# Kernel tuning notes

Measured on AMD Instinct MI355X. Metric: run time of the kernel, lower is better.

## Reference

```python
"""Two-layer hybrid bidirectional encoder trunk with parallel head groups.

Each layer applies one combined input projection to the residual stream x (B, L, D_MODEL).
Its column blocks feed four token mixers that run side by side on the same input:
  A) GQA softmax attention with per-head RMS-normed q/k and 2-D axial rotary positions,
     swept in 128-query blocks;
  B) HGRN2 gated linear recurrence with state expansion and a per-layer forget lower bound
     (forward and backward scans, summed);
  C) Mamba-2 SSD with grouped B/C heads and a centred depthwise conv (forward and backward, summed);
  D) GLA linear attention with a low-rank data-dependent gate (forward and backward, summed).
Each branch output is multiplied by a SiLU gate path of its own width. The four branch outputs
are concatenated (D_INNER = 2 * D_MODEL) and sent through one output projection. Each layer ends
with DeepNorm post-LayerNorm: x <- LN(alpha * x + out).
Input x: (BATCH, SEQ, D_MODEL) float32.  Output: (BATCH, SEQ, D_MODEL).
"""
import math
import jax, jax.numpy as jnp
from jax import lax

D_MODEL = 1024
BATCH = 4
SEQ = 4096
DEPTH = 2

D_INNER = 2 * D_MODEL
GROUP_WIDTH = D_INNER // 4
GRID_W = 64

ATTN_HEADS = 8
ATTN_KV_HEADS = 2
ATTN_HEAD_DIM = GROUP_WIDTH // ATTN_HEADS
Q_BLOCK = 128
ROPE_THETA = 10000.0

HGRN_HEADS = 4
HGRN_WIDTH = GROUP_WIDTH
HGRN_HEAD_V = HGRN_WIDTH // HGRN_HEADS
HGRN_EXPAND = 128
HGRN_KEY_WIDTH = HGRN_HEADS * HGRN_EXPAND

SSD_HEADS = 8
SSD_HEAD_DIM = GROUP_WIDTH // SSD_HEADS
SSD_WIDTH = SSD_HEADS * SSD_HEAD_DIM
SSD_GROUPS = 2
SSD_STATE = 128
SSD_CONV_WIDTH = 5
SSD_CONV_CH = SSD_WIDTH + 2 * SSD_GROUPS * SSD_STATE
SSD_CHUNK = 128

GLA_HEADS = 4
GLA_WIDTH = GROUP_WIDTH
GLA_KEY_WIDTH = GLA_WIDTH // 2
GLA_HEAD_K = GLA_KEY_WIDTH // GLA_HEADS
GLA_HEAD_V = GLA_WIDTH // GLA_HEADS
GLA_GATE_RANK = 16
GLA_GATE_NORMALIZER = 16.0

LIN_CHUNK = 64

DEEPNORM_ALPHA = (2 * DEPTH) ** 0.25
DEEPNORM_BETA = (8 * DEPTH) ** -0.25

IN_SPLITS = (
    ATTN_HEADS * ATTN_HEAD_DIM, ATTN_KV_HEADS * ATTN_HEAD_DIM, ATTN_KV_HEADS * ATTN_HEAD_DIM, GROUP_WIDTH,
    HGRN_KEY_WIDTH, HGRN_KEY_WIDTH, HGRN_KEY_WIDTH, HGRN_WIDTH, HGRN_WIDTH,
    SSD_CONV_CH, SSD_HEADS, SSD_HEADS, SSD_WIDTH,
    GLA_KEY_WIDTH, GLA_KEY_WIDTH, GLA_WIDTH, GLA_GATE_RANK, GLA_GATE_RANK, GLA_WIDTH,
)
N_IN = sum(IN_SPLITS)


def rms_norm(x, gain, eps=1e-6):
    xf = x.astype(jnp.float32)
    y = xf * lax.rsqrt(jnp.mean(xf * xf, axis=-1, keepdims=True) + eps)
    return (y * gain.astype(jnp.float32)).astype(x.dtype)


def layer_norm(x, gain, bias, eps=1e-5):
    xf = x.astype(jnp.float32)
    mu = jnp.mean(xf, axis=-1, keepdims=True)
    xc = xf - mu
    var = jnp.mean(xc * xc, axis=-1, keepdims=True)
    return (xc * lax.rsqrt(var + eps) * gain.astype(jnp.float32) + bias.astype(jnp.float32)).astype(x.dtype)


def split_columns(h, sizes):
    cuts = []
    acc = 0
    for w in sizes[:-1]:
        acc += w
        cuts.append(acc)
    return jnp.split(h, cuts, axis=-1)


def flip_seq(t):
    return jnp.flip(t, axis=1)


def axial_rope_tables(n_tokens):
    rows = n_tokens // GRID_W
    row_pos = jnp.repeat(jnp.arange(rows, dtype=jnp.float32), GRID_W)
    col_pos = jnp.tile(jnp.arange(GRID_W, dtype=jnp.float32), rows)
    axis_dim = ATTN_HEAD_DIM // 2
    inv_freq = jnp.power(ROPE_THETA, -jnp.arange(0, axis_dim, 2, dtype=jnp.float32) / axis_dim)
    ang_r = row_pos[:, None] * inv_freq
    ang_c = col_pos[:, None] * inv_freq
    return (jnp.cos(ang_r), jnp.sin(ang_r), jnp.cos(ang_c), jnp.sin(ang_c))


def _rotate(x, cos, sin):
    x1, x2 = jnp.split(x, 2, axis=-1)
    cos = cos[None, :, None, :].astype(x.dtype)
    sin = sin[None, :, None, :].astype(x.dtype)
    return jnp.concatenate([x1 * cos - x2 * sin, x2 * cos + x1 * sin], axis=-1)


def apply_axial_rope(x, rope):
    cos_r, sin_r, cos_c, sin_c = rope
    x_row, x_col = jnp.split(x, 2, axis=-1)
    return jnp.concatenate([_rotate(x_row, cos_r, sin_r), _rotate(x_col, cos_c, sin_c)], axis=-1)


def attention_branch(q_raw, k_raw, v_raw, z, q_gain, k_gain, rope):
    Bsz, L, _ = q_raw.shape
    group = ATTN_HEADS // ATTN_KV_HEADS
    q = rms_norm(q_raw.reshape(Bsz, L, ATTN_HEADS, ATTN_HEAD_DIM), q_gain)
    k = rms_norm(k_raw.reshape(Bsz, L, ATTN_KV_HEADS, ATTN_HEAD_DIM), k_gain)
    v = v_raw.reshape(Bsz, L, ATTN_KV_HEADS, ATTN_HEAD_DIM)
    q = apply_axial_rope(q, rope)
    k = apply_axial_rope(k, rope)
    q = q.reshape(Bsz, L // Q_BLOCK, Q_BLOCK, ATTN_KV_HEADS, group, ATTN_HEAD_DIM).transpose(1, 0, 2, 3, 4, 5)
    scale = ATTN_HEAD_DIM ** -0.5

    def attend(q_blk):
        s = jnp.einsum('bqkgd,bskd->bkgqs', q_blk, k).astype(jnp.float32) * scale
        p = jax.nn.softmax(s, axis=-1).astype(v.dtype)
        return jnp.einsum('bkgqs,bskd->bqkgd', p, v)

    o = lax.map(attend, q)
    o = o.transpose(1, 0, 2, 3, 4, 5).reshape(Bsz, L, ATTN_HEADS * ATTN_HEAD_DIM)
    return o * jax.nn.silu(z)


def chunked_gated_scan(q, k, v, log_g):
    '''S_t = diag(exp(log_g_t)) S_{t-1} + k_t v_t^T ;  o_t = S_t^T q_t.
    q, k, log_g: (B, L, H, K); v: (B, L, H, V) -> o: (B, L, H, V).'''
    Bsz, L, H, K = q.shape
    V = v.shape[-1]
    n_chunks = L // LIN_CHUNK
    f32 = jnp.float32

    def to_chunks(t):
        return t.astype(f32).reshape(Bsz, n_chunks, LIN_CHUNK, H, t.shape[-1]).transpose(1, 0, 3, 2, 4)

    qc, kc, vc, gc = to_chunks(q), to_chunks(k), to_chunks(v), to_chunks(log_g)
    lower = jnp.tril(jnp.ones((LIN_CHUNK, LIN_CHUNK), bool))[:, :, None]

    def step(state, blk):
        qi, ki, vi, gi = blk
        b = jnp.cumsum(gi, axis=2)
        rel = jnp.where(lower, b[:, :, :, None, :] - b[:, :, None, :, :], -jnp.inf)
        scores = jnp.einsum('bhtk,bhsk,bhtsk->bhts', qi, ki, jnp.exp(rel))
        out = (jnp.einsum('bhts,bhsv->bhtv', scores, vi)
               + jnp.einsum('bhtk,bhkv->bhtv', qi * jnp.exp(b), state))
        b_end = b[:, :, -1:, :]
        state = (jnp.exp(b_end[:, :, 0, :])[..., None] * state
                 + jnp.einsum('bhsk,bhsv->bhkv', ki * jnp.exp(b_end - b), vi))
        return state, out

    state0 = jnp.zeros((Bsz, H, K, V), f32)
    _, out = lax.scan(step, state0, (qc, kc, vc, gc))
    return out.transpose(1, 0, 3, 2, 4).reshape(Bsz, L, H, V).astype(v.dtype)


def bidirectional_gated_scan(q, k_fwd, log_g_fwd, k_bwd, log_g_bwd, v):
    o_f = chunked_gated_scan(q, k_fwd, v, log_g_fwd)
    o_b = flip_seq(chunked_gated_scan(flip_seq(q), flip_seq(k_bwd), flip_seq(v), flip_seq(log_g_bwd)))
    return o_f + o_b


def hgrn2_branch(q_raw, f_fwd_raw, f_bwd_raw, i_raw, z, lower_bound, norm_gain):
    Bsz, L, _ = q_raw.shape
    key_shape = (Bsz, L, HGRN_HEADS, HGRN_EXPAND)
    q = jax.nn.silu(q_raw).reshape(key_shape) * (HGRN_EXPAND ** -0.5)
    v = i_raw.reshape(Bsz, L, HGRN_HEADS, HGRN_HEAD_V)
    lb = jnp.maximum(lower_bound.astype(jnp.float32), 0.0).reshape(HGRN_HEADS, HGRN_EXPAND)
    log_lb = jnp.log(lb)
    log_1m_lb = jnp.log1p(-lb)

    def forget(f_raw):
        f = f_raw.astype(jnp.float32).reshape(key_shape)
        log_f = jnp.logaddexp(log_lb, log_1m_lb + jax.nn.log_sigmoid(f))
        one_minus_f = jnp.exp(log_1m_lb + jax.nn.log_sigmoid(-f))
        return one_minus_f, log_f

    k_f, g_f = forget(f_fwd_raw)
    k_b, g_b = forget(f_bwd_raw)
    o = bidirectional_gated_scan(q, k_f, g_f, k_b, g_b, v).reshape(Bsz, L, HGRN_WIDTH)
    return rms_norm(o, norm_gain) * jax.nn.silu(z)


def segsum(a):
    T = a.shape[-1]
    ae = jnp.broadcast_to(a[..., None], a.shape + (T,))
    cs = jnp.cumsum(jnp.where(jnp.tril(jnp.ones((T, T), bool), -1), ae, 0.0), axis=-2)
    return jnp.where(jnp.tril(jnp.ones((T, T), bool)), cs, -jnp.inf)


def ssd_scan(x, dt, a_coef, b_in, c_in):
    '''h_t = exp(dt_t A) h_{t-1} + dt_t B_t x_t^T ; y_t = h_t^T C_t  (chunked SSD form).
    x: (B,L,H,P), dt: (B,L,H) f32, a_coef: (H,) negative, b_in/c_in: (B,L,G,N) -> (B,L,H,P) f32.'''
    Bsz, L, H, P = x.shape
    G, N = b_in.shape[-2], b_in.shape[-1]
    R = H // G
    C = SSD_CHUNK
    nc = L // C
    f32 = jnp.float32
    xdt = (x.astype(f32) * dt[..., None]).reshape(Bsz, nc, C, G, R, P)
    a = (dt * a_coef).reshape(Bsz, nc, C, H).transpose(0, 1, 3, 2)
    a_cs = jnp.cumsum(a, axis=-1)
    bc = b_in.astype(f32).reshape(Bsz, nc, C, G, N)
    cc = c_in.astype(f32).reshape(Bsz, nc, C, G, N)
    decay_in = jnp.exp(segsum(a)).reshape(Bsz, nc, G, R, C, C)
    cb = jnp.einsum('bclgn,bcsgn->bcgls', cc, bc)
    y_diag = jnp.einsum('bcgls,bcgrls,bcsgrp->bclgrp', cb, decay_in, xdt)
    decay_to_end = jnp.exp(a_cs[..., -1:] - a_cs).reshape(Bsz, nc, G, R, C)
    states = jnp.einsum('bclgn,bcgrl,bclgrp->bcgrpn', bc, decay_to_end, xdt)
    states = jnp.concatenate([jnp.zeros_like(states[:, :1]), states], axis=1)
    chunk_a = jnp.pad(a_cs[..., -1].transpose(0, 2, 1), ((0, 0), (0, 0), (1, 0)))
    decay_chunk = jnp.exp(segsum(chunk_a)).reshape(Bsz, G, R, nc + 1, nc + 1)
    states = jnp.einsum('bgrzc,bcgrpn->bzgrpn', decay_chunk, states)[:, :-1]
    y_off = jnp.einsum('bclgn,bcgrpn,bcgrl->bclgrp', cc, states, jnp.exp(a_cs).reshape(Bsz, nc, G, R, C))
    return (y_diag + y_off).reshape(Bsz, L, H, P)


def centred_depthwise_conv(u, w, b):
    width, ch = w.shape
    y = lax.conv_general_dilated(u, w[:, None, :].astype(u.dtype), window_strides=(1,),
                                 padding=[((width - 1) // 2, width // 2)],
                                 dimension_numbers=('NWC', 'WIO', 'NWC'),
                                 feature_group_count=ch)
    return y + b.astype(u.dtype)


def ssd_branch(xbc, dt_fwd_raw, dt_bwd_raw, z, conv_w, conv_b, dt_bias, a_log, d_skip, norm_gain):
    Bsz, L, _ = xbc.shape
    f32 = jnp.float32
    u = jax.nn.silu(centred_depthwise_conv(xbc, conv_w, conv_b))
    xs, b_in, c_in = jnp.split(u, [SSD_WIDTH, SSD_WIDTH + SSD_GROUPS * SSD_STATE], axis=-1)
    xs = xs.reshape(Bsz, L, SSD_HEADS, SSD_HEAD_DIM)
    b_in = b_in.reshape(Bsz, L, SSD_GROUPS, SSD_STATE)
    c_in = c_in.reshape(Bsz, L, SSD_GROUPS, SSD_STATE)
    dt_f = jax.nn.softplus(dt_fwd_raw.astype(f32) + dt_bias[0].astype(f32))
    dt_b = jax.nn.softplus(dt_bwd_raw.astype(f32) + dt_bias[1].astype(f32))
    a_f = -jnp.exp(a_log[0].astype(f32))
    a_b = -jnp.exp(a_log[1].astype(f32))
    y_f = ssd_scan(xs, dt_f, a_f, b_in, c_in)
    y_b = flip_seq(ssd_scan(flip_seq(xs), flip_seq(dt_b), a_b, flip_seq(b_in), flip_seq(c_in)))
    y = y_f + y_b + d_skip.astype(f32)[:, None] * xs.astype(f32)
    y = y.reshape(Bsz, L, SSD_WIDTH).astype(z.dtype)
    return rms_norm(y * jax.nn.silu(z), norm_gain)


def gla_branch(q_raw, k_raw, v_raw, gk_fwd_low, gk_bwd_low, z, gk_w2, gk_b, norm_gain):
    Bsz, L, _ = q_raw.shape
    key_shape = (Bsz, L, GLA_HEADS, GLA_HEAD_K)
    q = q_raw.reshape(key_shape) * (GLA_HEAD_K ** -0.5)
    k = k_raw.reshape(key_shape)
    v = v_raw.reshape(Bsz, L, GLA_HEADS, GLA_HEAD_V)

    def log_gate(low, w2, b2):
        gk = jnp.einsum('bsr,rk->bsk', low, w2) + b2
        return (jax.nn.log_sigmoid(gk.astype(jnp.float32)) / GLA_GATE_NORMALIZER).reshape(key_shape)

    g_f = log_gate(gk_fwd_low, gk_w2[0], gk_b[0])
    g_b = log_gate(gk_bwd_low, gk_w2[1], gk_b[1])
    o = bidirectional_gated_scan(q, k, g_f, k, g_b, v)
    o = rms_norm(o, norm_gain).reshape(Bsz, L, GLA_WIDTH)
    return o * jax.nn.silu(z)


def setup_inputs(seed: int = 0) -> dict:
    key = jax.random.key(seed)
    ks = jax.random.split(key, 20)
    f32 = jnp.float32

    def nrm(k, shape, scale):
        return jax.random.normal(k, shape, f32) * scale

    x = nrm(ks[0], (BATCH, SEQ, D_MODEL), 1.0)
    w_in = nrm(ks[1], (DEPTH, D_MODEL, N_IN), D_MODEL ** -0.5)
    attn_q_norm = 1.0 + nrm(ks[2], (DEPTH, ATTN_HEAD_DIM), 0.02)
    attn_k_norm = 1.0 + nrm(ks[3], (DEPTH, ATTN_HEAD_DIM), 0.02)
    hgrn_lb_logits = nrm(ks[4], (DEPTH, HGRN_KEY_WIDTH), 0.1)
    hgrn_norm = 1.0 + nrm(ks[5], (DEPTH, HGRN_WIDTH), 0.02)
    ssd_conv_w = nrm(ks[6], (DEPTH, SSD_CONV_WIDTH, SSD_CONV_CH), SSD_CONV_WIDTH ** -0.5)
    ssd_conv_b = nrm(ks[7], (DEPTH, SSD_CONV_CH), 0.02)
    dt0 = jnp.exp(jax.random.uniform(ks[8], (DEPTH, 2, SSD_HEADS), f32,
                                     minval=math.log(1e-3), maxval=math.log(1e-1)))
    ssd_dt_bias = dt0 + jnp.log(-jnp.expm1(-dt0))
    ssd_a_log = jnp.log(jax.random.uniform(ks[9], (DEPTH, 2, SSD_HEADS), f32, minval=1.0, maxval=16.0))
    ssd_d = 1.0 + nrm(ks[10], (DEPTH, SSD_HEADS), 0.02)
    ssd_norm = 1.0 + nrm(ks[11], (DEPTH, SSD_WIDTH), 0.02)
    gla_gk_w2 = nrm(ks[12], (DEPTH, 2, GLA_GATE_RANK, GLA_KEY_WIDTH), GLA_GATE_RANK ** -0.5)
    gla_gk_b = nrm(ks[13], (DEPTH, 2, GLA_KEY_WIDTH), 0.02)
    gla_norm = 1.0 + nrm(ks[14], (DEPTH, GLA_HEAD_V), 0.02)
    w_out = nrm(ks[15], (DEPTH, D_INNER, D_MODEL), (D_INNER ** -0.5) * DEEPNORM_BETA)
    ln_g = 1.0 + nrm(ks[16], (DEPTH, D_MODEL), 0.02)
    ln_b = nrm(ks[17], (DEPTH, D_MODEL), 0.02)
    return {'x': x, 'w_in': w_in, 'attn_q_norm': attn_q_norm, 'attn_k_norm': attn_k_norm,
            'hgrn_lb_logits': hgrn_lb_logits, 'hgrn_norm': hgrn_norm,
            'ssd_conv_w': ssd_conv_w, 'ssd_conv_b': ssd_conv_b, 'ssd_dt_bias': ssd_dt_bias,
            'ssd_a_log': ssd_a_log, 'ssd_d': ssd_d, 'ssd_norm': ssd_norm,
            'gla_gk_w2': gla_gk_w2, 'gla_gk_b': gla_gk_b, 'gla_norm': gla_norm,
            'w_out': w_out, 'ln_g': ln_g, 'ln_b': ln_b}


def reference(x, w_in, attn_q_norm, attn_k_norm, hgrn_lb_logits, hgrn_norm,
              ssd_conv_w, ssd_conv_b, ssd_dt_bias, ssd_a_log, ssd_d, ssd_norm,
              gla_gk_w2, gla_gk_b, gla_norm, w_out, ln_g, ln_b):
    L = x.shape[1]
    rope = axial_rope_tables(L)
    lower_bounds = jnp.cumsum(jax.nn.softmax(hgrn_lb_logits.astype(jnp.float32), axis=0), axis=0)
    lower_bounds = lower_bounds - lower_bounds[0]
    for i in range(DEPTH):
        h = jnp.einsum('bsd,dn->bsn', x, w_in[i])
        (a_q, a_k, a_v, a_z,
         h_q, h_ff, h_fb, h_i, h_z,
         s_xbc, s_dtf, s_dtb, s_z,
         g_q, g_k, g_v, g_lf, g_lb, g_z) = split_columns(h, IN_SPLITS)
        y_a = attention_branch(a_q, a_k, a_v, a_z, attn_q_norm[i], attn_k_norm[i], rope)
        y_h = hgrn2_branch(h_q, h_ff, h_fb, h_i, h_z, lower_bounds[i], hgrn_norm[i])
        y_s = ssd_branch(s_xbc, s_dtf, s_dtb, s_z, ssd_conv_w[i], ssd_conv_b[i],
                         ssd_dt_bias[i], ssd_a_log[i], ssd_d[i], ssd_norm[i])
        y_g = gla_branch(g_q, g_k, g_v, g_lf, g_lb, g_z, gla_gk_w2[i], gla_gk_b[i], gla_norm[i])
        mixed = jnp.concatenate([y_a.astype(x.dtype), y_h.astype(x.dtype),
                                 y_s.astype(x.dtype), y_g.astype(x.dtype)], axis=-1)
        out = jnp.einsum('bsn,nd->bsd', mixed, w_out[i])
        x = layer_norm(DEEPNORM_ALPHA * x + out, ln_g[i], ln_b[i])
    return x
```

## Files before the change

### kernel.hip

```cpp
#include <hip/hip_runtime.h>
#include <hip/hip_cooperative_groups.h>
#include <stdint.h>
#include <stdio.h>
namespace cg = cooperative_groups;

#ifndef ONE_LAUNCH
#define ONE_LAUNCH 1
#endif

#ifndef PH_MASK
#define PH_MASK 0xFFF
#endif
#ifndef PROBE_ST
#define PROBE_ST -1
#endif
#ifndef PROBE_REP
#define PROBE_REP 0
#endif
#ifndef PROBE_PHMAX
#define PROBE_PHMAX 0
#endif
#ifndef PROBE_PHMIN
#define PROBE_PHMIN 0
#endif
#ifndef PROBE_TYPE
#define PROBE_TYPE -1
#endif
#ifndef PROBE_LO
#define PROBE_LO 0
#endif
#ifndef PROBE_HI
#define PROBE_HI 100000
#endif
#define DEV __device__ __forceinline__
typedef unsigned short bf16_t;
typedef short bf16x8 __attribute__((ext_vector_type(8)));
typedef float f32x16 __attribute__((ext_vector_type(16)));
typedef unsigned u32x4 __attribute__((ext_vector_type(4)));
typedef float f32x4 __attribute__((ext_vector_type(4)));

constexpr int NT = 512;
constexpr int T_ALL = 16384, TH = 8192, SEQ = 4096, DM = 1024, NPAD = 7168, DI = 2048, NIN = 6960;
constexpr int A_Q = 0, A_K = 512, A_V = 640, A_Z = 768, H_Q = 1280, H_FF = 1792, H_FB = 2304, H_I = 2816, H_Z = 3328,
              S_X = 3840, S_Z = 4864, G_Q = 5376, G_K = 5632, G_V = 5888, G_Z = 6400, SM0 = 6912;
constexpr size_t OFF_CTRL = 0, OFF_TAB = 65536, OFF_XB = 131072;
constexpr size_t OFF_WIN = OFF_XB + (size_t)T_ALL * DM * 2;
constexpr size_t OFF_WOUT = OFF_WIN + (size_t)NPAD * DM * 2;
constexpr size_t OFF_H = OFF_WOUT + (size_t)DM * DI * 2;
constexpr size_t OFF_SMALL = OFF_H + (size_t)TH * NPAD * 2;
constexpr size_t OFF_OBUF = OFF_SMALL + (size_t)TH * 48 * 4;
constexpr size_t OFF_VT = OFF_OBUF + (size_t)6 * TH * 512 * 2;
constexpr size_t OFF_DB = OFF_VT + (size_t)2 * 2 * 64 * SEQ * 2;
constexpr int NSEG = 8, SLEN = 64 / NSEG;
constexpr size_t OFF_MIXED = OFF_DB + (size_t)64 * NSEG * 128 * 4;
constexpr size_t OFF_SB0 = OFF_MIXED, OFF_SB1 = OFF_SB0 + (size_t)16 * NSEG * 16384 * 2, OFF_SB2 = OFF_SB1 + (size_t)16 * NSEG * 8192 * 2;
constexpr size_t OFF_U = OFF_SB2 + (size_t)32 * NSEG * 8192 * 2;
constexpr size_t OFF_G = OFF_U + (size_t)TH * 1024 * 2;
constexpr size_t WS_END = (OFF_G + (size_t)TH * 512 * 2 > OFF_MIXED + (size_t)TH * DI * 2) ? (OFF_G + (size_t)TH * 512 * 2) : (OFF_MIXED + (size_t)TH * DI * 2);
static_assert(OFF_MIXED + (size_t)TH * DI * 2 <= WS_END, "MIXED must fit");
static_assert(WS_END <= 268435456, "workspace");
constexpr size_t CTRL_BYTES = 65536;
constexpr int CTR_WORD0 = 4096;
constexpr int LDS_BYTES = 148480;
constexpr float LOG2E = 1.4426950408889634f;
constexpr float QSCALE = 0.125f * LOG2E;
constexpr float DN_ALPHA = 1.4142135623730951f;
constexpr int NPHASE = 23;
constexpr int ATT_SPLIT = 256;

struct Params {
  const float* x; const float* w_in; const float* q_gain; const float* k_gain; const float* lb_logits; const float* hgrn_norm;
  const float* conv_w; const float* conv_b; const float* dt_bias; const float* a_log; const float* ssd_d; const float* ssd_norm;
  const float* gk_w2; const float* gk_b; const float* gla_norm; const float* w_out; const float* ln_g; const float* ln_b;
  float* out; unsigned char* ws;
  int phase_begin, phase_end;
};
#define GAS __attribute__((address_space(1)))
struct ParamsG {
  GAS const float* x; GAS const float* w_in; GAS const float* q_gain; GAS const float* k_gain; GAS const float* lb_logits; GAS const float* hgrn_norm;
  GAS const float* conv_w; GAS const float* conv_b; GAS const float* dt_bias; GAS const float* a_log; GAS const float* ssd_d; GAS const float* ssd_norm;
  GAS const float* gk_w2; GAS const float* gk_b; GAS const float* gla_norm; GAS const float* w_out; GAS const float* ln_g; GAS const float* ln_b;
  GAS float* out; GAS unsigned char* ws;
};

DEV void lds_barrier() { asm volatile("s_waitcnt lgkmcnt(0)" ::: "memory"); __builtin_amdgcn_s_barrier(); asm volatile("" ::: "memory"); }
DEV int launder(int v) { asm volatile("" : "+v"(v)); return v; }
DEV float bf2f(bf16_t v) { return __uint_as_float(((unsigned)v) << 16); }
DEV bf16_t f2bf(float f) { unsigned u = __float_as_uint(f); u += 0x7fffu + ((u >> 16) & 1u); return (bf16_t)(u >> 16); }
typedef __bf16 bf16x2_t __attribute__((ext_vector_type(2)));
typedef float f32x2_t __attribute__((ext_vector_type(2)));
DEV unsigned pk2(float lo, float hi) { const f32x2_t f = {lo, hi}; const bf16x2_t b = __builtin_convertvector(f, bf16x2_t); return __builtin_bit_cast(unsigned, b); }
DEV float fsigmoid(float x) { return 1.f / (1.f + __expf(-x)); }
DEV float fsilu(float x) { return x / (1.f + __expf(-x)); }
DEV unsigned cvtpk(float lo, float hi) { return pk2(lo, hi); }
DEV float ex2(float x) { return __builtin_amdgcn_exp2f(x); }
DEV float lg2(float x) { return __builtin_amdgcn_logf(x); }
DEV float frcp(float x) { return __builtin_amdgcn_rcpf(x); }
DEV float lo16(unsigned u) { return __uint_as_float(u << 16); }
DEV float hi16(unsigned u) { return __uint_as_float(u & 0xffff0000u); }
DEV int rowoff(int reg, int h) { return (reg & 3) + 8 * (reg >> 2) + 4 * h; }
DEV f32x16 zero16() { f32x16 z;
#pragma unroll
  for (int i = 0; i < 16; ++i) z[i] = 0.f; return z; }

template <int KD>
DEV void mma32(f32x16& acc, const bf16_t* a, int lda, const bf16_t* b, int ldb, int lane) {
  const int r = lane & 31, h = lane >> 5;
  const bf16_t* ap = a + r * lda + 8 * h;
  const bf16_t* bp = b + r * ldb + 8 * h;
#pragma unroll 1
  for (int k0 = 0; k0 < KD; k0 += 64) {
    bf16x8 av[4], bv[4];
#pragma unroll
    for (int j = 0; j < 4; ++j) { av[j] = *(const bf16x8*)(ap + k0 + 16 * j); bv[j] = *(const bf16x8*)(bp + k0 + 16 * j); }
    __builtin_amdgcn_sched_barrier(0);
#pragma unroll
    for (int j = 0; j < 4; ++j) acc = __builtin_amdgcn_mfma_f32_32x32x16_bf16(av[j], bv[j], acc, 0, 0, 0);
  }
}

DEV int orig_col(int n) {
  if (n < 4864) return n;
  if (n < 6400) return n + 16;
  if (n < 6912) return n + 48;
  if (n < 6928) return n - 2048;
  if (n < 6960) return n - 512;
  return -1;
}

DEV void convert_weights(const ParamsG& p, int l, int which, unsigned char* smem) {
  float* s = (float*)smem;
  const int tid = launder(threadIdx.x);
  const float* win = (const float*)(p.w_in + (size_t)l * DM * NIN);
  const float* wout = (const float*)(p.w_out + (size_t)l * DI * DM);
  bf16_t* wint = (bf16_t*)(p.ws + OFF_WIN);
  bf16_t* woutt = (bf16_t*)(p.ws + OFF_WOUT);
  const int n_in_tiles = (NPAD / 64) * (DM / 64);
  const int n_out_tiles = (DM / 64) * (DI / 64);
  const int it_lo = (which & 1) ? 0 : n_in_tiles, it_hi = (which & 2) ? (n_in_tiles + n_out_tiles) : n_in_tiles;
  for (int it = it_lo + blockIdx.x; it < it_hi; it += gridDim.x) {
    lds_barrier();
    if (it < n_in_tiles) {
      const int n0 = (it / 16) * 64, k0 = (it % 16) * 64;
#pragma unroll
      for (int e = 0; e < 8; ++e) {
        const int idx = e * NT + tid, kk = idx >> 6, nn = idx & 63;
        const int oc = orig_col(n0 + nn);
        s[kk * 65 + nn] = (oc >= 0) ? win[(size_t)(k0 + kk) * NIN + oc] : 0.f;
      }
      lds_barrier();
      const int n = tid >> 3, kc = (tid & 7) * 8;
      uint4 o;
      o.x = pk2(s[(kc + 0) * 65 + n], s[(kc + 1) * 65 + n]); o.y = pk2(s[(kc + 2) * 65 + n], s[(kc + 3) * 65 + n]);
      o.z = pk2(s[(kc + 4) * 65 + n], s[(kc + 5) * 65 + n]); o.w = pk2(s[(kc + 6) * 65 + n], s[(kc + 7) * 65 + n]);
      *(uint4*)(wint + (size_t)(n0 + n) * DM + k0 + kc) = o;
    } else {
      const int j = it - n_in_tiles;
      const int n0 = (j / 32) * 64, k0 = (j % 32) * 64;
#pragma unroll
      for (int e = 0; e < 8; ++e) {
        const int idx = e * NT + tid, kk = idx >> 6, nn = idx & 63;
        s[kk * 65 + nn] = wout[(size_t)(k0 + kk) * DM + n0 + nn];
      }
      lds_barrier();
      const int n = tid >> 3, kc = (tid & 7) * 8;
      uint4 o;
      o.x = pk2(s[(kc + 0) * 65 + n], s[(kc + 1) * 65 + n]); o.y = pk2(s[(kc + 2) * 65 + n], s[(kc + 3) * 65 + n]);
      o.z = pk2(s[(kc + 4) * 65 + n], s[(kc + 5) * 65 + n]); o.w = pk2(s[(kc + 6) * 65 + n], s[(kc + 7) * 65 + n]);
      *(uint4*)(woutt + (size_t)(n0 + n) * DI + k0 + kc) = o;
    }
  }
  lds_barrier();
}

DEV void fsincos(float x, float& s, float& c) {
  const float k = rintf(x * 0.63661977236758134308f);
  float r = fmaf(-k, 1.5707855225e+00f, x);
  r = fmaf(-k, 1.0804273188e-05f, r);
  r = fmaf(-k, 6.0770999344e-11f, r);
  const float r2 = r * r;
  float ps = fmaf(r2, 2.7557319224e-06f, -1.9841269841e-04f);
  ps = fmaf(ps, r2, 8.3333333333e-03f); ps = fmaf(ps, r2, -1.6666666667e-01f);
  const float sinr = fmaf(ps * r2, r, r);
  float pc = fmaf(r2, -2.7557319224e-07f, 2.4801587302e-05f);
  pc = fmaf(pc, r2, -1.3888888889e-03f); pc = fmaf(pc, r2, 4.1666666667e-02f); pc = fmaf(pc, r2, -0.5f);
  const float cosr = fmaf(pc, r2, 1.0f);
  const int q = ((int)k) & 3;
  if (q == 0) { s = sinr; c = cosr; }
  else if (q == 1) { s = cosr; c = -sinr; }
  else if (q == 2) { s = -sinr; c = -cosr; }
  else { s = -cosr; c = sinr; }
}

DEV void phase_pro(const ParamsG& p, unsigned char* smem) {
  const int tid = launder(threadIdx.x);
  const size_t gtid = (size_t)blockIdx.x * NT + tid, gsz = (size_t)gridDim.x * NT;
  const float4* x4 = (const float4*)p.x;
  uint4* xb4 = (uint4*)(p.ws + OFF_XB);
  for (size_t i = gtid; i < (size_t)T_ALL * DM / 8; i += gsz) {
    const float4 a = x4[2 * i], b = x4[2 * i + 1];
    uint4 o; o.x = pk2(a.x, a.y); o.y = pk2(a.z, a.w); o.z = pk2(b.x, b.y); o.w = pk2(b.z, b.w);
    xb4[i] = o;
  }
  if (blockIdx.x == 0) {
    float2* tab = (float2*)(p.ws + OFF_TAB);
    for (int i = tid; i < 64 * 16; i += NT) {
      const int pos = i >> 4, fi = i & 15;
      const float invf = exp2f(-(float)fi * (13.287712379549449f / 16.0f));
      const float ang = (float)pos * invf;
      float sn, cs; fsincos(ang, sn, cs);
      tab[i] = make_float2(cs, sn);
    }
  }
}

namespace pg8 {
#define PG8_LAS __attribute__((address_space(3)))
typedef unsigned short bf16_t;
typedef short bf16x8 __attribute__((ext_vector_type(8)));
typedef float f32x4 __attribute__((ext_vector_type(4)));
typedef unsigned u32x4 __attribute__((ext_vector_type(4)));
constexpr int BM = 256, BK = 64, HALF = 128, HTB = HALF * BK * 2  , STAGE_BYTES = 8 * HTB, NXCD = 8, WGM = 8;

__host__ __device__ __forceinline__ int lds_byte(int r, int c) { const int st = (r >> 4) * 2 + (c >> 5), rr = r & 15, cc = c & 31, ob = rr * 64 + cc * 2; return st * 1024 + (ob ^ (((ob >> 9) & 1) << 5)); }
__host__ __device__ __forceinline__ void stage_rc(int b, int& R, int& C) { const int st = b / 1024, sb = b % 1024, swz = sb ^ (((sb >> 9) & 1) << 5); R = (st >> 1) * 16 + swz / 64; C = (st & 1) * 32 + (swz % 64) / 2; }
__host__ __device__ __forceinline__ int perm32(int rho) { const int n = rho >> 4, i = rho & 15; return 8 * (i >> 2) + 4 * n + (i & 3); }

struct Unit { int pm, pn; };
struct Gemm { const bf16_t* A; const bf16_t* Bt; int M, N, K; };

__device__ __forceinline__ unsigned cvt_pk_bf16(float lo, float hi) { unsigned r; asm volatile("v_cvt_pk_bf16_f32 %0, %1, %2" : "=v"(r) : "v"(lo), "v"(hi)); return r; }

struct XcdOrder {
    int rpx, nN, x, c, ncu, skew;
    __device__ void init(int M, int N, int skew_ = 0) { rpx = (M / BM) / NXCD; nN = N / BM; x = blockIdx.x & 7; c = blockIdx.x >> 3; ncu = gridDim.x >> 3; skew = skew_; }
    __device__ bool next(int i, Unit& u) const {
        const int total = rpx * nN, full = (total / ncu) * ncu;
        int j = c + i * ncu;
        if (skew < 0 && j >= full) return false;
        if (skew > 0 && j >= full) { const int cc = c - skew; j = (cc >= 0 && i == total / ncu) ? full + cc : total; }
        if (j >= total) return false; u.pm = rpx * x + (j % rpx); u.pn = j / rpx; return true; }
    __device__ bool tail(int q, Unit& u, int& hh) const {
        const int total = rpx * nN, full = (total / ncu) * ncu, left = total - full;
        if (q >= 2 * left) return false;
        const int j = full + (q % left); hh = q / left; u.pm = rpx * x + (j % rpx); u.pn = j / rpx; return true; }
    __device__ __forceinline__ void a_ready(const Unit&) const {}
    __device__ __forceinline__ void done(const Unit&) const {}
};
struct EpiIn {
    static constexpr bool PERM = true, AFTER_DRAIN = false;
    bf16_t* O; int ldc; float* small; int small_pn;
    __device__ __forceinline__ void one(const f32x4 (&a)[2][4][2], int pn, int row0, int wc, int fq) const {
        const int col0 = pn * BM + wc * 32 + 8 * fq;
        if (pn == small_pn) {
            const int c = wc * 32 + 8 * fq;
            if (c < 48) {
#pragma unroll
                for (int m = 0; m < 4; ++m) { float* rp = small + (size_t)(row0 + m * 16) * 48 + c; *(f32x4*)rp = a[0][m][0]; *(f32x4*)(rp + 4) = a[0][m][1]; }
            }
            return;
        }
        const int act = (pn == 5 || pn == 6) ? 1 : ((pn == 21) ? 2 : 0);
#pragma unroll
        for (int m = 0; m < 4; ++m) { bf16_t* rowp = O + (size_t)(row0 + m * 16) * ldc + col0;
#pragma unroll
            for (int bj = 0; bj < 2; ++bj) { f32x4 v0 = a[bj][m][0], v1 = a[bj][m][1];
                if (act == 1) {
#pragma unroll
                    for (int e = 0; e < 4; ++e) {
                        v0[e] = v0[e] * __builtin_amdgcn_rcpf(1.f + __builtin_amdgcn_exp2f(fminf(-v0[e] * 1.4426950408889634f, 80.f))) * 0.08838834764831845f;
                        v1[e] = v1[e] * __builtin_amdgcn_rcpf(1.f + __builtin_amdgcn_exp2f(fminf(-v1[e] * 1.4426950408889634f, 80.f))) * 0.08838834764831845f; }
                } else if (act == 2) { v0 = v0 * 0.125f; v1 = v1 * 0.125f; }
                u32x4 w; w.x = cvt_pk_bf16(v0[0], v0[1]); w.y = cvt_pk_bf16(v0[2], v0[3]); w.z = cvt_pk_bf16(v1[0], v1[1]); w.w = cvt_pk_bf16(v1[2], v1[3]);
                *(u32x4*)(rowp + bj * HALF) = w; } }
    }
    __device__ __forceinline__ void operator()(const f32x4 (&acc)[2][2][4][2], const Unit& u, int wr, int wc, int fr, int fq) const {
        const int row0 = u.pm * BM + wr * 64 + fr;
#pragma unroll
        for (int ai = 0; ai < 2; ++ai) one(acc[ai], u.pn, row0 + ai * HALF, wc, fq);
    }
};
struct EpiOut {
    static constexpr bool PERM = true, AFTER_DRAIN = false;
    const float* X; float* Y; int ldc; float alpha;
    __device__ __forceinline__ void one(const f32x4 (&a)[2][4][2], int pn, int row0, int wc, int fq) const {
        const int col0 = pn * BM + wc * 32 + 8 * fq;
#pragma unroll
        for (int m = 0; m < 4; ++m) { const size_t off = (size_t)(row0 + m * 16) * ldc + col0;
#pragma unroll
            for (int bj = 0; bj < 2; ++bj) { const f32x4 x0 = *(const f32x4*)(X + off + bj * HALF), x1 = *(const f32x4*)(X + off + bj * HALF + 4);
                *(f32x4*)(Y + off + bj * HALF) = x0 * alpha + a[bj][m][0]; *(f32x4*)(Y + off + bj * HALF + 4) = x1 * alpha + a[bj][m][1]; } }
    }
    __device__ __forceinline__ void operator()(const f32x4 (&acc)[2][2][4][2], const Unit& u, int wr, int wc, int fr, int fq) const {
        const int row0 = u.pm * BM + wr * 64 + fr;
#pragma unroll
        for (int ai = 0; ai < 2; ++ai) one(acc[ai], u.pn, row0 + ai * HALF, wc, fq);
    }
};

template <class Epi, class Sched, bool ALIGN_EPI = false, bool SP2 = false>
__device__ __forceinline__ void gemm_phase(PG8_LAS unsigned char* lds, const Gemm g, const Sched& S, const Epi& E) {
    const int tid = launder((int)threadIdx.x), wid = __builtin_amdgcn_readfirstlane(tid >> 6), lane = tid & 63, wr = wid >> 2, wc = wid & 3, fr = lane & 15, fq = lane >> 4;
    const int K = g.K, nt = K / BK;
    unsigned voffA[2], voffB[2];
#pragma unroll
    for (int i = 0; i < 2; ++i) { int R, C; stage_rc(tid * 16 + i * 8192, R, C); const int Rb = Epi::PERM ? ((R & ~31) + perm32(R & 31)) : R;
        voffA[i] = (unsigned)(R * K + C) * 2u; voffB[i] = (unsigned)(Rb * K + C) * 2u; }
    const size_t kstep = (size_t)(BK * 2);
    const size_t hstep = (size_t)HALF * K * 2;
    const size_t tstep = 2 * hstep;
    const unsigned ldsw = (unsigned)wid * 1024u;
    const int aoff = lds_byte(wr * 64 + fr, fq * 8), boff = lds_byte(wc * 32 + fr, fq * 8);
#define PG8_SA(b, h) (((b) * 2 + (h)) * HTB)
#define PG8_SB(b, h) ((4 + (b) * 2 + (h)) * HTB)
#define PG8_STAGE(bufoff, gbase, voff) do { _Pragma("unroll") for (int _i = 0; _i < 2; ++_i) \
        __builtin_amdgcn_global_load_lds((const unsigned*)((const char*)(gbase) + (voff)[_i]), (PG8_LAS unsigned*)(lds + (bufoff) + ldsw + _i * 8192), 16, 0, 0); } while (0)
#define PG8_LDA(dst, b, h) do { _Pragma("unroll") for (int m = 0; m < 4; ++m) _Pragma("unroll") for (int k = 0; k < 2; ++k) dst[m][k] = *(const PG8_LAS bf16x8*)(lds + PG8_SA(b, h) + aoff + m * 2048 + k * 1024); } while (0)
#define PG8_LDB(dst, b, h) do { _Pragma("unroll") for (int n = 0; n < 2; ++n) _Pragma("unroll") for (int k = 0; k < 2; ++k) dst[n][k] = *(const PG8_LAS bf16x8*)(lds + PG8_SB(b, h) + boff + n * 2048 + k * 1024); } while (0)
#define PG8_MMA(ai, bj, At, Bt) do { __builtin_amdgcn_s_setprio(1); _Pragma("unroll") for (int m = 0; m < 4; ++m) _Pragma("unroll") for (int n = 0; n < 2; ++n) _Pragma("unroll") for (int k = 0; k < 2; ++k) \
        acc[ai][bj][m][n] = __builtin_amdgcn_mfma_f32_16x16x32_bf16(Bt[n][k], At[m][k], acc[ai][bj][m][n], 0, 0, 0); __builtin_amdgcn_s_setprio(0); } while (0)
#define PG8_WAIT_V(n) asm volatile("s_waitcnt vmcnt(" #n ")" ::: "memory")
#define PG8_WAIT_L(n) asm volatile("s_waitcnt lgkmcnt(" #n ")" ::: "memory")
#define PG8_BAR __builtin_amdgcn_s_barrier()
#define PG8_SCHED __builtin_amdgcn_sched_barrier(0)
    Unit cur, nxt; int ui = 0;
    if (!S.next(0, cur)) return;
    f32x4 acc[2][2][4][2];
#pragma unroll
    for (int a = 0; a < 2; ++a)
#pragma unroll
        for (int b = 0; b < 2; ++b)
#pragma unroll
            for (int m = 0; m < 4; ++m)
#pragma unroll
                for (int n = 0; n < 2; ++n) acc[a][b][m][n] = (f32x4){0.f, 0.f, 0.f, 0.f};
    bf16x8 At[4][2], B0[2][2], B1[2][2];
    const char* cA = (const char*)g.A + (size_t)cur.pm * tstep; const char* cB = (const char*)g.Bt + (size_t)cur.pn * tstep;
    S.a_ready(cur);
    if constexpr (SP2) {
        PG8_STAGE(PG8_SB(0, 0), cB, voffB); PG8_STAGE(PG8_SB(0, 1), cB + hstep, voffB); PG8_STAGE(PG8_SA(0, 0), cA, voffA); PG8_STAGE(PG8_SA(0, 1), cA + hstep, voffA);
        if (wr == 1) PG8_BAR;
        PG8_WAIT_V(2); PG8_BAR;
        PG8_STAGE(PG8_SB(1, 0), cB + kstep, voffB); PG8_STAGE(PG8_SA(1, 0), cA + kstep, voffA); PG8_STAGE(PG8_SB(1, 1), cB + hstep + kstep, voffB);
        PG8_WAIT_V(6); PG8_BAR;
    } else {
        PG8_STAGE(PG8_SB(0, 0), cB, voffB); PG8_STAGE(PG8_SA(0, 0), cA, voffA); PG8_STAGE(PG8_SB(0, 1), cB + hstep, voffB); PG8_STAGE(PG8_SA(0, 1), cA + hstep, voffA);
        if (wr == 1) PG8_BAR;
        PG8_WAIT_V(4); PG8_BAR;
        PG8_STAGE(PG8_SB(1, 0), cB + kstep, voffB); PG8_STAGE(PG8_SA(1, 0), cA + kstep, voffA); PG8_STAGE(PG8_SB(1, 1), cB + hstep + kstep, voffB);
        PG8_WAIT_V(6); PG8_BAR;
    }
    for (;;) {
        const bool has_next = S.next(ui + 1, nxt);
        const char* nA = has_next ? (const char*)g.A + (size_t)nxt.pm * tstep : cA; const char* nB = has_next ? (const char*)g.Bt + (size_t)nxt.pn * tstep : cB;
        for (int t = 0; t < nt; t += 2) {
            const bool last = (t == nt - 2);
            const char* a1 = cA + (size_t)(t + 1) * kstep;
            const char* a2 = last ? nA : cA + (size_t)(t + 2) * kstep; const char* b2 = last ? nB : cB + (size_t)(t + 2) * kstep;
            const char* a3 = a2 + kstep; const char* b3 = b2 + kstep;
            if (last && has_next) S.a_ready(nxt);
            if constexpr (SP2) {
            PG8_LDB(B0, 0, 0); PG8_LDB(B1, 0, 1); PG8_SCHED; PG8_LDA(At, 0, 0); PG8_STAGE(PG8_SA(1, 1), a1 + hstep, voffA);
            PG8_WAIT_V(8); PG8_WAIT_L(0); PG8_BAR; PG8_MMA(0, 0, At, B0); PG8_MMA(0, 1, At, B1); PG8_BAR; PG8_SCHED;
            PG8_LDA(At, 0, 1); PG8_STAGE(PG8_SB(0, 0), b2, voffB); PG8_STAGE(PG8_SB(0, 1), b2 + hstep, voffB); PG8_STAGE(PG8_SA(0, 0), a2, voffA);
            PG8_WAIT_V(8); PG8_WAIT_L(0); PG8_BAR; PG8_MMA(1, 0, At, B0); PG8_MMA(1, 1, At, B1); PG8_BAR; PG8_SCHED;
            PG8_LDB(B0, 1, 0); PG8_LDB(B1, 1, 1); PG8_SCHED; PG8_LDA(At, 1, 0); PG8_STAGE(PG8_SA(0, 1), a2 + hstep, voffA);
            PG8_WAIT_V(8); PG8_WAIT_L(0); PG8_BAR; PG8_MMA(0, 0, At, B0); PG8_MMA(0, 1, At, B1); PG8_BAR; PG8_SCHED;
            PG8_LDA(At, 1, 1); PG8_STAGE(PG8_SB(1, 0), b3, voffB); PG8_STAGE(PG8_SB(1, 1), b3 + hstep, voffB); PG8_STAGE(PG8_SA(1, 0), a3, voffA);
            PG8_WAIT_V(8); PG8_WAIT_L(0); PG8_BAR; PG8_MMA(1, 0, At, B0); PG8_MMA(1, 1, At, B1); PG8_BAR; PG8_SCHED;
            } else {
            PG8_LDB(B0, 0, 0); PG8_SCHED; PG8_LDA(At, 0, 0); PG8_STAGE(PG8_SA(1, 1), a1 + hstep, voffA);
            PG8_WAIT_L(8); PG8_BAR; PG8_WAIT_L(0); PG8_MMA(0, 0, At, B0); PG8_BAR; PG8_SCHED;
            PG8_LDB(B1, 0, 1); PG8_STAGE(PG8_SB(0, 0), b2, voffB);
            PG8_BAR; PG8_WAIT_L(0); PG8_MMA(0, 1, At, B1); PG8_BAR;
            PG8_LDA(At, 0, 1); PG8_STAGE(PG8_SA(0, 0), a2, voffA);
            PG8_BAR; PG8_WAIT_L(0); PG8_MMA(1, 0, At, B0); PG8_BAR; PG8_SCHED;
            PG8_STAGE(PG8_SB(0, 1), b2 + hstep, voffB);
            PG8_WAIT_V(6); PG8_BAR; PG8_MMA(1, 1, At, B1); PG8_BAR;
            PG8_LDB(B0, 1, 0); PG8_SCHED; PG8_LDA(At, 1, 0); PG8_STAGE(PG8_SA(0, 1), a2 + hstep, voffA);
            PG8_WAIT_L(8); PG8_BAR; PG8_WAIT_L(0); PG8_MMA(0, 0, At, B0); PG8_BAR; PG8_SCHED;
            PG8_LDB(B1, 1, 1); PG8_STAGE(PG8_SB(1, 0), b3, voffB);
            PG8_BAR; PG8_WAIT_L(0); PG8_MMA(0, 1, At, B1); PG8_BAR;
            PG8_LDA(At, 1, 1); PG8_STAGE(PG8_SA(1, 0), a3, voffA);
            PG8_BAR; PG8_WAIT_L(0); PG8_MMA(1, 0, At, B0); PG8_BAR; PG8_SCHED;
            PG8_STAGE(PG8_SB(1, 1), b3 + hstep, voffB);
            PG8_WAIT_V(6); PG8_BAR; PG8_MMA(1, 1, At, B1); PG8_BAR;
            }
        }
        if constexpr (ALIGN_EPI) { if (wr == 0) PG8_BAR; }
        if constexpr (!Epi::AFTER_DRAIN) { E(acc, cur, wr, wc, fr, fq); S.done(cur); }
        if (!has_next) break;
#pragma unroll
        for (int a = 0; a < 2; ++a)
#pragma unroll
            for (int b = 0; b < 2; ++b)
#pragma unroll
                for (int m = 0; m < 4; ++m)
#pragma unroll
                    for (int n = 0; n < 2; ++n) acc[a][b][m][n] = (f32x4){0.f, 0.f, 0.f, 0.f};
        cur = nxt; cA = nA; cB = nB; ++ui;
        if constexpr (ALIGN_EPI) { if (wr == 1) PG8_BAR; }
    }
    PG8_WAIT_V(0);
    if constexpr (!ALIGN_EPI) { if (wr == 0) PG8_BAR; }
    PG8_BAR;
    if constexpr (Epi::AFTER_DRAIN) { E.fused(acc, cur, wr, wc, fr, fq, lds, wid, lane); S.done(cur); }
#undef PG8_SA
#undef PG8_SB
#undef PG8_STAGE
#undef PG8_LDA
#undef PG8_LDB
#undef PG8_MMA
#undef PG8_WAIT_V
#undef PG8_WAIT_L
#undef PG8_BAR
#undef PG8_SCHED
}

template <class Epi>
__device__ __forceinline__ void gemm_half(PG8_LAS unsigned char* lds, const Gemm g, int pm, int pn, int hh, const Epi& E) {
    const int tid = launder((int)threadIdx.x), wid = __builtin_amdgcn_readfirstlane(tid >> 6), lane = tid & 63, wr = wid >> 2, wc = wid & 3, fr = lane & 15, fq = lane >> 4;
    const int K = g.K, nt = K / BK;
    unsigned voffA[2], voffB[2];
#pragma unroll
    for (int i = 0; i < 2; ++i) { int R, C; stage_rc(tid * 16 + i * 8192, R, C); const int Rb = Epi::PERM ? ((R & ~31) + perm32(R & 31)) : R;
        voffA[i] = (unsigned)(R * K + C) * 2u; voffB[i] = (unsigned)(Rb * K + C) * 2u; }
    const size_t kstep = (size_t)(BK * 2);
    const size_t hstep = (size_t)HALF * K * 2;
    const unsigned ldsw = (unsigned)wid * 1024u;
    const int aoff = lds_byte(wr * 64 + fr, fq * 8), boff = lds_byte(wc * 32 + fr, fq * 8);
    constexpr int SETB = 3 * HTB;
#define HU_STAGE(bufoff, gbase, voff) do { _Pragma("unroll") for (int _i = 0; _i < 2; ++_i) \
        __builtin_amdgcn_global_load_lds((const unsigned*)((const char*)(gbase) + (voff)[_i]), (PG8_LAS unsigned*)(lds + (bufoff) + ldsw + _i * 8192), 16, 0, 0); } while (0)
#define HU_STAGE3(so, kt) do { HU_STAGE((so), cB + (size_t)(kt) * kstep, voffB); HU_STAGE((so) + HTB, cB + hstep + (size_t)(kt) * kstep, voffB); HU_STAGE((so) + 2 * HTB, cA + (size_t)(kt) * kstep, voffA); } while (0)
#define HU_LDA(dst, so) do { _Pragma("unroll") for (int m = 0; m < 4; ++m) _Pragma("unroll") for (int k = 0; k < 2; ++k) dst[m][k] = *(const PG8_LAS bf16x8*)(lds + (so) + 2 * HTB + aoff + m * 2048 + k * 1024); } while (0)
#define HU_LDB(dst, so, h) do { _Pragma("unroll") for (int n = 0; n < 2; ++n) _Pragma("unroll") for (int k = 0; k < 2; ++k) dst[n][k] = *(const PG8_LAS bf16x8*)(lds + (so) + (h) * HTB + boff + n * 2048 + k * 1024); } while (0)
#define HU_MMA(bj, At, Bt) do { __builtin_amdgcn_s_setprio(1); _Pragma("unroll") for (int m = 0; m < 4; ++m) _Pragma("unroll") for (int n = 0; n < 2; ++n) _Pragma("unroll") for (int k = 0; k < 2; ++k) \
        acc[bj][m][n] = __builtin_amdgcn_mfma_f32_16x16x32_bf16(Bt[n][k], At[m][k], acc[bj][m][n], 0, 0, 0); __builtin_amdgcn_s_setprio(0); } while (0)
#define HU_WAIT_V(n) asm volatile("s_waitcnt vmcnt(" #n ")" ::: "memory")
#define HU_WAIT_L(n) asm volatile("s_waitcnt lgkmcnt(" #n ")" ::: "memory")
#define HU_BAR __builtin_amdgcn_s_barrier()
#define HU_SCHED __builtin_amdgcn_sched_barrier(0)
    f32x4 acc[2][4][2];
#pragma unroll
    for (int b = 0; b < 2; ++b)
#pragma unroll
        for (int m = 0; m < 4; ++m)
#pragma unroll
            for (int n = 0; n < 2; ++n) acc[b][m][n] = (f32x4){0.f, 0.f, 0.f, 0.f};
    bf16x8 At[4][2], B0[2][2], B1[2][2];
    const char* cA = (const char*)g.A + ((size_t)pm * 2 + hh) * hstep; const char* cB = (const char*)g.Bt + (size_t)pn * 2 * hstep;
    HU_STAGE3(0, 0);
    if (wr == 1) HU_BAR;
    HU_WAIT_V(0); HU_BAR;
    HU_STAGE3(SETB, 1);
    HU_BAR;
    int so = 0, so2 = 2 * SETB;
    for (int t = 0; t < nt; ++t) {
        HU_LDB(B0, so, 0); HU_LDB(B1, so, 1); HU_SCHED; HU_LDA(At, so);
        if (t + 2 < nt) { HU_STAGE3(so2, t + 2); HU_WAIT_V(6); } else { HU_WAIT_V(0); }
        HU_WAIT_L(0); HU_BAR; HU_MMA(0, At, B0); HU_MMA(1, At, B1); HU_BAR; HU_SCHED;
        so = (so == 2 * SETB) ? 0 : so + SETB; so2 = (so2 == 2 * SETB) ? 0 : so2 + SETB;
    }
    if (wr == 0) HU_BAR;
    E.one(acc, pn, pm * BM + hh * HALF + wr * 64 + fr, wc, fq);
    HU_BAR;
#undef HU_STAGE
#undef HU_STAGE3
#undef HU_LDA
#undef HU_LDB
#undef HU_MMA
#undef HU_WAIT_V
#undef HU_WAIT_L
#undef HU_BAR
#undef HU_SCHED
}
}

DEV void phase_inproj(const ParamsG& p, int l, int hf, int skew, unsigned char* smem) {
  pg8::Gemm g{(const bf16_t*)(p.ws + OFF_XB) + (size_t)hf * TH * DM, (const bf16_t*)(p.ws + OFF_WIN), TH, NPAD, DM};
  pg8::XcdOrder S; S.init(TH, NPAD, -1);
  pg8::EpiIn E{(bf16_t*)(p.ws + OFF_H), NPAD, (float*)(p.ws + OFF_SMALL), SM0 / 256};
  pg8::gemm_phase<pg8::EpiIn, pg8::XcdOrder, true, true>((PG8_LAS unsigned char*)smem, g, S, E);
  for (int q = S.c; ; q += S.ncu) { pg8::Unit u; int hh; if (!S.tail(q, u, hh)) break; pg8::gemm_half<pg8::EpiIn>((PG8_LAS unsigned char*)smem, g, u.pm, u.pn, hh, E); }
}

DEV void phase_outproj(const ParamsG& p, int l, int hf, unsigned char* smem) {
  pg8::Gemm g{(const bf16_t*)(p.ws + OFF_MIXED), (const bf16_t*)(p.ws + OFF_WOUT), TH, DM, DI};
  pg8::XcdOrder S; S.init(TH, DM, -1);
  const float* xin = (const float*)(((l == 0) ? p.x : (GAS const float*)p.out) + (size_t)hf * TH * DM);
  pg8::EpiOut E{xin, (float*)(p.out + (size_t)hf * TH * DM), DM, DN_ALPHA};
  const int total = S.rpx * S.nN;
  for (int q = S.c; q < 2 * total; q += S.ncu) {
    const int j = q % total, hh = q / total;
    pg8::gemm_half<pg8::EpiOut>((PG8_LAS unsigned char*)smem, g, S.rpx * S.x + (j % S.rpx), j / S.rpx, hh, E);
  }
}

DEV void phase_ln(const ParamsG& p, int l, int hf) {
  const int tid = launder(threadIdx.x), lane = tid & 63, w = tid >> 6;
  const float* g = (const float*)(p.ln_g + l * DM); const float* b = (const float*)(p.ln_b + l * DM);
  bf16_t* xb = (bf16_t*)(p.ws + OFF_XB);
  for (int r0 = (blockIdx.x * 8 + w) * 4; r0 < TH; r0 += gridDim.x * 32) {
    f32x4 v[4][4];
#pragma unroll
    for (int i = 0; i < 4; ++i)
#pragma unroll
      for (int j = 0; j < 4; ++j) v[i][j] = __builtin_nontemporal_load((const f32x4*)(p.out + (size_t)(hf * TH + r0 + i) * DM) + j * 64 + lane);
    f32x4 gg[4], bb[4];
#pragma unroll
    for (int j = 0; j < 4; ++j) { gg[j] = ((const f32x4*)g)[j * 64 + lane]; bb[j] = ((const f32x4*)b)[j * 64 + lane]; }
#pragma unroll
    for (int i = 0; i < 4; ++i) {
      const int row = hf * TH + r0 + i;
      float sm = 0.f;
#pragma unroll
      for (int j = 0; j < 4; ++j) sm += (v[i][j][0] + v[i][j][1]) + (v[i][j][2] + v[i][j][3]);
#pragma unroll
      for (int o = 32; o >= 1; o >>= 1) sm += __shfl_xor(sm, o);
      const float mu = sm * (1.f / DM);
      float q = 0.f;
#pragma unroll
      for (int j = 0; j < 4; ++j) { const f32x4 d = v[i][j] - mu; q += (d[0] * d[0] + d[1] * d[1]) + (d[2] * d[2] + d[3] * d[3]); }
#pragma unroll
      for (int o = 32; o >= 1; o >>= 1) q += __shfl_xor(q, o);
      const float rstd = rsqrtf(q * (1.f / DM) + 1e-5f);
#pragma unroll
      for (int j = 0; j < 4; ++j) {
        const f32x4 o = (v[i][j] - mu) * rstd * gg[j] + bb[j];
        ((f32x4*)(p.out + (size_t)row * DM))[j * 64 + lane] = o;
        if (l == 0) *(uint2*)(xb + (size_t)row * DM + (j * 64 + lane) * 4) = make_uint2(pk2(o[0], o[1]), pk2(o[2], o[3]));
      }
    }
  }
}

DEV void attn_item(const ParamsG& p, int l, int item, unsigned char* smem) {
  const int tid = launder(threadIdx.x), lane = tid & 63, w = tid >> 6, r = lane & 31, h = lane >> 5;
  const int qt = item & 15, head = (item >> 4) & 7, bl = item >> 7;
  const int kvh = head >> 2;
  bf16_t* Hh = (bf16_t*)(p.ws + OFF_H);
  const bf16_t* VT = (const bf16_t*)(p.ws + OFF_VT);
  const size_t rowbase = (size_t)bl * SEQ;
  float mq = fabsf(p.q_gain[l * 64 + lane]), mk = fabsf(p.k_gain[l * 64 + lane]);
#pragma unroll
  for (int o = 32; o >= 1; o >>= 1) { mq = fmaxf(mq, __shfl_xor(mq, o)); mk = fmaxf(mk, __shfl_xor(mk, o)); }
  const float M2 = 8.f * mq * mk * LOG2E * 1.01f;
  const int qrow = qt * 256 + w * 32 + r;
  const bf16_t* qp = Hh + (rowbase + qrow) * NPAD + A_Q + head * 64 + 8 * h;
  bf16x8 qf[4];
#pragma unroll
  for (int ks = 0; ks < 4; ++ks) qf[ks] = *(const bf16x8*)(qp + ks * 16);
  f32x16 o0 = zero16(), o1 = zero16();
  f32x2_t lsum2 = {0.f, 0.f};
  const int srow = tid >> 3, sch = (tid & 7) * 8;
  const bf16_t* kp = Hh + (rowbase + srow) * NPAD + A_K + kvh * 64 + sch;
  const bf16_t* vp = VT + ((size_t)((bl * 2 + kvh) * 64 + srow)) * SEQ + sch;
  union PB { bf16x8 v; unsigned u[4]; };
  auto qk = [&](int st, f32x16& s0, f32x16& s1) __attribute__((always_inline)) {
    const bf16_t* sK = (const bf16_t*)(smem + st * 18432);
#pragma unroll
    for (int i = 0; i < 16; ++i) { s0[i] = -M2; s1[i] = -M2; }
    bf16x8 a0[4], a1[4];
#pragma unroll
    for (int ks = 0; ks < 4; ++ks) { a0[ks] = *(const bf16x8*)(sK + r * 72 + ks * 16 + 8 * h); a1[ks] = *(const bf16x8*)(sK + (32 + r) * 72 + ks * 16 + 8 * h); }
    __builtin_amdgcn_sched_barrier(0);
#pragma unroll
    for (int ks = 0; ks < 4; ++ks) {
      s0 = __builtin_amdgcn_mfma_f32_32x32x16_bf16(a0[ks], qf[ks], s0, 0, 0, 0);
      s1 = __builtin_amdgcn_mfma_f32_32x32x16_bf16(a1[ks], qf[ks], s1, 0, 0, 0);
    }
  };
  auto soft = [&](f32x16& s0, f32x16& s1, PB (&pb)[2][2]) __attribute__((always_inline)) {
#pragma unroll
    for (int i = 0; i < 16; ++i) { s0[i] = __builtin_amdgcn_exp2f(s0[i]); s1[i] = __builtin_amdgcn_exp2f(s1[i]); lsum2 += (f32x2_t){s0[i], s1[i]}; }
#pragma unroll
    for (int s = 0; s < 2; ++s)
#pragma unroll
      for (int j = 0; j < 4; ++j) {
        pb[0][s].u[j] = pk2(s0[8 * s + 2 * j], s0[8 * s + 2 * j + 1]);
        pb[1][s].u[j] = pk2(s1[8 * s + 2 * j], s1[8 * s + 2 * j + 1]);
      }
  };
  auto pv = [&](int st, const PB (&pb)[2][2]) __attribute__((always_inline)) {
    const bf16_t* sV = (const bf16_t*)(smem + st * 18432 + 9216);
    union VF { bf16x8 v; uint2 u[2]; };
    VF a0[2][2], a1[2][2];
#pragma unroll
    for (int kt2 = 0; kt2 < 2; ++kt2)
#pragma unroll
      for (int s = 0; s < 2; ++s) {
        const int kb = kt2 * 32 + 16 * s + 4 * h;
        a0[kt2][s].u[0] = *(const uint2*)(sV + r * 72 + kb); a0[kt2][s].u[1] = *(const uint2*)(sV + r * 72 + kb + 8);
        a1[kt2][s].u[0] = *(const uint2*)(sV + (32 + r) * 72 + kb); a1[kt2][s].u[1] = *(const uint2*)(sV + (32 + r) * 72 + kb + 8);
      }
    __builtin_amdgcn_sched_barrier(0);
#pragma unroll
    for (int kt2 = 0; kt2 < 2; ++kt2)
#pragma unroll
      for (int s = 0; s < 2; ++s) {
        o0 = __builtin_amdgcn_mfma_f32_32x32x16_bf16(a0[kt2][s].v, pb[kt2][s].v, o0, 0, 0, 0);
        o1 = __builtin_amdgcn_mfma_f32_32x32x16_bf16(a1[kt2][s].v, pb[kt2][s].v, o1, 0, 0, 0);
      }
  };
  auto compute2 = [&](int sta, int stb) __attribute__((always_inline)) {
    f32x16 sa0, sa1, sb0, sb1; PB pa[2][2], pbb[2][2];
    qk(sta, sa0, sa1); qk(stb, sb0, sb1);
    soft(sa0, sa1, pa); pv(sta, pa);
    soft(sb0, sb1, pbb); pv(stb, pbb);
  };
  constexpr int NKT = SEQ / 64;
  auto sstore = [&](int st, const u32x4& kk, const u32x4& vv) __attribute__((always_inline)) {
    *(u32x4*)(smem + st * 18432 + srow * 144 + sch * 2) = kk;
    *(u32x4*)(smem + st * 18432 + 9216 + srow * 144 + sch * 2) = vv;
  };
  u32x4 k0 = *(const u32x4*)kp, v0 = *(const u32x4*)vp;
  u32x4 k1 = *(const u32x4*)(kp + (size_t)64 * NPAD), v1 = *(const u32x4*)(vp + 64);
  sstore(0, k0, v0); sstore(1, k1, v1);
  k0 = *(const u32x4*)(kp + (size_t)2 * 64 * NPAD); v0 = *(const u32x4*)(vp + 2 * 64);
  k1 = *(const u32x4*)(kp + (size_t)3 * 64 * NPAD); v1 = *(const u32x4*)(vp + 3 * 64);
  lds_barrier();
  for (int kt = 0; kt < NKT; kt += 4) {
    sstore(2, k0, v0); sstore(3, k1, v1);
    if (kt + 4 < NKT) {
      k0 = *(const u32x4*)(kp + (size_t)(kt + 4) * 64 * NPAD); v0 = *(const u32x4*)(vp + (kt + 4) * 64);
      k1 = *(const u32x4*)(kp + (size_t)(kt + 5) * 64 * NPAD); v1 = *(const u32x4*)(vp + (kt + 5) * 64);
    }
    compute2(0, 1);
    lds_barrier();
    if (kt + 4 < NKT) {
      sstore(0, k0, v0); sstore(1, k1, v1);
      if (kt + 6 < NKT) {
        k0 = *(const u32x4*)(kp + (size_t)(kt + 6) * 64 * NPAD); v0 = *(const u32x4*)(vp + (kt + 6) * 64);
        k1 = *(const u32x4*)(kp + (size_t)(kt + 7) * 64 * NPAD); v1 = *(const u32x4*)(vp + (kt + 7) * 64);
      }
    }
    compute2(2, 3);
    lds_barrier();
  }
  float lsum = lsum2[0] + lsum2[1];
  lsum += __shfl_xor(lsum, 32);
  const float inv = 1.f / lsum;
  const bf16_t* zp = Hh + (rowbase + qrow) * NPAD + A_Z + head * 64;
  bf16_t* op = Hh + (rowbase + qrow) * NPAD + A_Q + head * 64;
#pragma unroll
  for (int dt = 0; dt < 2; ++dt)
#pragma unroll
    for (int g = 0; g < 4; ++g) {
      const int d0 = dt * 32 + 8 * g + 4 * h;
      const uint2 zz = *(const uint2*)(zp + d0);
      const float z0 = bf2f((bf16_t)(zz.x & 0xffff)), z1 = bf2f((bf16_t)(zz.x >> 16)), z2 = bf2f((bf16_t)(zz.y & 0xffff)), z3 = bf2f((bf16_t)(zz.y >> 16));
      const f32x16& oo = dt ? o1 : o0;
      uint2 ov;
      ov.x = pk2(oo[4 * g + 0] * inv * fsilu(z0), oo[4 * g + 1] * inv * fsilu(z1));
      ov.y = pk2(oo[4 * g + 2] * inv * fsilu(z2), oo[4 * g + 3] * inv * fsilu(z3));
      *(uint2*)(op + d0) = ov;
    }
  lds_barrier();
}

constexpr int L_QT = 0, L_KT = 17408, L_QC = 34816, L_KHT = 52224, L_VT = 70656, L_ST = 89088,
              L_D = 123904, L_TOT = 124416, L_ACS = 128512, L_DT = 129024;

template <int K, int V> struct ScanGeom {
  static constexpr int KP = K + 8;
  static constexpr int NS = (K / 32) * (V / 32) / 8;
};

template <int K, int V>
DEV void scan_write_state(unsigned char* smem, const f32x16* S, int w, int lane) {
  constexpr int KP = K + 8, NS = ScanGeom<K, V>::NS, NVT = V / 32;
  bf16_t* sST = (bf16_t*)(smem + L_ST);
  const int c = lane & 31, h = lane >> 5;
#pragma unroll
  for (int i = 0; i < NS; ++i) {
    const int tile = w * NS + i, kt = tile / NVT, nt = tile % NVT;
#pragma unroll
    for (int g = 0; g < 4; ++g) {
      uint2 o; o.x = pk2(S[i][4 * g + 0], S[i][4 * g + 1]); o.y = pk2(S[i][4 * g + 2], S[i][4 * g + 3]);
      *(uint2*)(sST + (nt * 32 + c) * KP + kt * 32 + 8 * g + 4 * h) = o;
    }
  }
}

template <int K, int V, bool SSDM>
DEV void scan_core(unsigned char* smem, f32x16* S, bf16_t* orow0, int dir, int w, int lane, bool do_out, const float* sAcs) {
  constexpr int KP = K + 8, NS = ScanGeom<K, V>::NS, NVT = V / 32, NOT = 2 * NVT;
  const bf16_t* sQt = (const bf16_t*)(smem + L_QT); const bf16_t* sKt = (const bf16_t*)(smem + L_KT);
  const bf16_t* sQc = (const bf16_t*)(smem + L_QC); const bf16_t* sKhT = (const bf16_t*)(smem + L_KHT);
  const bf16_t* sVT = (const bf16_t*)(smem + L_VT);
  const bf16_t* sST = (const bf16_t*)(smem + L_ST); const float* sD = (const float*)(smem + L_D);
  const int c = lane & 31, h = lane >> 5;
  if (do_out && w < NOT) {
    const int tt = w / NVT, nt = w % NVT;
    f32x16 acc = zero16();
    union VB { bf16x8 v; uint2 u[2]; };
    VB vbf[2][2];
#pragma unroll
    for (int st = 0; st < 2; ++st)
#pragma unroll
      for (int s2 = 0; s2 < 2; ++s2) {
        const int kb = st * 32 + 16 * s2 + 4 * h;
        vbf[st][s2].u[0] = *(const uint2*)(sVT + (nt * 32 + c) * 72 + kb); vbf[st][s2].u[1] = *(const uint2*)(sVT + (nt * 32 + c) * 72 + kb + 8);
      }
#pragma unroll
    for (int st = 0; st < 2; ++st) {
      if (st <= tt) {
        f32x16 pt = zero16();
        mma32<K>(pt, sKt + st * 32 * KP, KP, sQt + tt * 32 * KP, KP, lane);
        const int tau = tt * 32 + c;
        const float at = SSDM ? sAcs[tau] : 0.f;
        f32x4 asg[4];
#pragma unroll
        for (int g = 0; g < 4; ++g) asg[g] = SSDM ? *(const f32x4*)(sAcs + st * 32 + 8 * g + 4 * h) : (f32x4){0.f, 0.f, 0.f, 0.f};
#pragma unroll
        for (int reg = 0; reg < 16; ++reg) {
          const int sig = st * 32 + rowoff(reg, h);
          float v = pt[reg];
          if (SSDM) v *= ex2(at - asg[reg >> 2][reg & 3]);
          pt[reg] = (sig <= tau) ? v : 0.f;
        }
#pragma unroll
        for (int s2 = 0; s2 < 2; ++s2) {
          union { bf16x8 v; unsigned u[4]; } pa;
#pragma unroll
          for (int j = 0; j < 4; ++j) pa.u[j] = pk2(pt[8 * s2 + 2 * j], pt[8 * s2 + 2 * j + 1]);
          acc = __builtin_amdgcn_mfma_f32_32x32x16_bf16(pa.v, vbf[st][s2].v, acc, 0, 0, 0);
        }
      }
    }
    mma32<K>(acc, sQc + tt * 32 * KP, KP, sST + nt * 32 * KP, KP, lane);
    {
      const int l1 = lane & 1, l2 = (lane >> 1) & 1;
#pragma unroll
      for (int g = 0; g < 4; ++g) {
        const float a0 = acc[4 * g], a1 = acc[4 * g + 1], a2 = acc[4 * g + 2], a3 = acc[4 * g + 3];
        const float n0 = __builtin_bit_cast(float, __builtin_amdgcn_update_dpp(0, __builtin_bit_cast(int, a0), 0xB1, 0xF, 0xF, false));
        const float n1 = __builtin_bit_cast(float, __builtin_amdgcn_update_dpp(0, __builtin_bit_cast(int, a1), 0xB1, 0xF, 0xF, false));
        const float n2 = __builtin_bit_cast(float, __builtin_amdgcn_update_dpp(0, __builtin_bit_cast(int, a2), 0xB1, 0xF, 0xF, false));
        const float n3 = __builtin_bit_cast(float, __builtin_amdgcn_update_dpp(0, __builtin_bit_cast(int, a3), 0xB1, 0xF, 0xF, false));
        const unsigned A = l1 ? pk2(n1, a1) : pk2(a0, n0);
        const unsigned B = l1 ? pk2(n3, a3) : pk2(a2, n2);
        const unsigned send = l2 ? A : B, keep = l2 ? B : A;
        const unsigned recv = (unsigned)__builtin_amdgcn_update_dpp(0, (int)send, 0x4E, 0xF, 0xF, false);
        const int tau = tt * 32 + 8 * g + 4 * h + 2 * l2 + l1;
        const int tok = dir ? (63 - tau) : tau;
        *(uint2*)(orow0 + (size_t)tok * 512 + nt * 32 + 4 * (c >> 2)) = l2 ? make_uint2(recv, keep) : make_uint2(keep, recv);
      }
    }
  }
  {
    const int kt = (w * NS) / NVT;
    f32x4 dv[4];
#pragma unroll
    for (int g = 0; g < 4; ++g) dv[g] = *(const f32x4*)(sD + kt * 32 + 8 * g + 4 * h);
#pragma unroll
    for (int i = 0; i < NS; ++i) {
      const int nt = (w * NS + i) % NVT;
      const bf16_t* ap = sKhT + kt * 32 * 72 + c * 72 + 8 * h;
      const bf16_t* bp = sVT + nt * 32 * 72 + c * 72 + 8 * h;
      bf16x8 av[4], bv[4];
#pragma unroll
      for (int j = 0; j < 4; ++j) { av[j] = *(const bf16x8*)(ap + 16 * j); bv[j] = *(const bf16x8*)(bp + 16 * j); }
      __builtin_amdgcn_sched_barrier(0);
#pragma unroll
      for (int reg = 0; reg < 16; ++reg) S[i][reg] *= dv[reg >> 2][reg & 3];
#pragma unroll
      for (int j = 0; j < 4; ++j) S[i] = __builtin_amdgcn_mfma_f32_32x32x16_bf16(av[j], bv[j], S[i], 0, 0, 0);
    }
  }
}

template <int K, int V>
DEV void state_store(bf16_t* buf, const f32x16* S, int w, int lane) {
  constexpr int NS = ScanGeom<K, V>::NS, NVT = V / 32;
  const int c = lane & 31, h = lane >> 5;
#pragma unroll
  for (int i = 0; i < NS; ++i) {
    const int tile = w * NS + i, kt = tile / NVT, nt = tile % NVT;
#pragma unroll
    for (int reg = 0; reg < 16; ++reg) buf[(kt * 32 + rowoff(reg, h)) * V + nt * 32 + c] = f2bf(S[i][reg]);
  }
}
template <int K, int V>
DEV void state_load(const float* buf, f32x16* S, int w, int lane) {
  constexpr int NS = ScanGeom<K, V>::NS, NVT = V / 32;
  const int c = lane & 31, h = lane >> 5;
#pragma unroll
  for (int i = 0; i < NS; ++i) {
    const int tile = w * NS + i, kt = tile / NVT, nt = tile % NVT;
#pragma unroll
    for (int reg = 0; reg < 16; ++reg) S[i][reg] = buf[(kt * 32 + rowoff(reg, h)) * V + nt * 32 + c];
  }
}

template <int K, int V>
DEV void state_combine(const bf16_t* ubase, int ustride, const float* dbase, int seg, f32x16* S, int w, int lane) {
  constexpr int NS = ScanGeom<K, V>::NS, NVT = V / 32;
  const int c = lane & 31, h = lane >> 5;
  for (int j = 0; j < seg; ++j) {
    const bf16_t* buf = ubase + (size_t)j * ustride;
    const float* dj = dbase + j * 128;
    float u[NS][16]; f32x4 dv[NS][4];
#pragma unroll
    for (int i = 0; i < NS; ++i) {
      const int tile = w * NS + i, kt = tile / NVT, nt = tile % NVT;
#pragma unroll
      for (int g = 0; g < 4; ++g) dv[i][g] = *(const f32x4*)(dj + kt * 32 + 8 * g + 4 * h);
#pragma unroll
      for (int reg = 0; reg < 16; ++reg) u[i][reg] = bf2f(buf[(kt * 32 + rowoff(reg, h)) * V + nt * 32 + c]);
    }
#pragma unroll
    for (int i = 0; i < NS; ++i)
#pragma unroll
      for (int reg = 0; reg < 16; ++reg) S[i][reg] = (j > 0 ? dv[i][reg >> 2][reg & 3] * S[i][reg] : 0.f) + u[i][reg];
  }
}

#define PACK8_LO(v) (u32x4){((v)[0] & 0xffffu) | ((v)[1] << 16), ((v)[2] & 0xffffu) | ((v)[3] << 16), ((v)[4] & 0xffffu) | ((v)[5] << 16), ((v)[6] & 0xffffu) | ((v)[7] << 16)}
#define PACK8_HI(v) (u32x4){((v)[0] >> 16) | ((v)[1] & 0xffff0000u), ((v)[2] >> 16) | ((v)[3] & 0xffff0000u), ((v)[4] >> 16) | ((v)[5] & 0xffff0000u), ((v)[6] >> 16) | ((v)[7] & 0xffff0000u)}
#define CVT8(f) (u32x4){pk2((f)[0], (f)[1]), pk2((f)[2], (f)[3]), pk2((f)[4], (f)[5]), pk2((f)[6], (f)[7])}


DEV void hgrn_item(const ParamsG& p, int l, int it, int seg, int mode, unsigned char* smem) {
  const int bl = it >> 3, head = (it >> 1) & 3, dir = it & 1;
  const bool do_out = (mode == 3);
  constexpr int K = 128, V = 128, KPW = 68;
  const int tid = launder(threadIdx.x), lane = tid & 63, w = tid >> 6;
  const int cp = tid & 63, tg = tid >> 6, ch0 = 2 * cp;
  const bf16_t* Hh = (const bf16_t*)(p.ws + OFF_H);
  bf16_t* OB = (bf16_t*)(p.ws + OFF_OBUF) + (size_t)(0 * 2 + dir) * TH * 512;
  const size_t rowbase = (size_t)bl * SEQ;
  float lb0 = 0.f, lb1 = 0.f;
  if (l > 0) {
    lb0 = fsigmoid(p.lb_logits[512 + head * 128 + ch0] - p.lb_logits[head * 128 + ch0]);
    lb1 = fsigmoid(p.lb_logits[512 + head * 128 + ch0 + 1] - p.lb_logits[head * 128 + ch0 + 1]);
  }
  const float om0 = 1.f - lb0, om1 = 1.f - lb1;
  const int fbase = dir ? H_FB : H_FF;
  unsigned* sQt = (unsigned*)(smem + L_QT); unsigned* sKt = (unsigned*)(smem + L_KT); unsigned* sQc = (unsigned*)(smem + L_QC);
  bf16_t* sKhT = (bf16_t*)(smem + L_KHT); bf16_t* sVT = (bf16_t*)(smem + L_VT);
  float* sD = (float*)(smem + L_D); float* sTot = (float*)(smem + L_TOT);
  f32x16 S[2]; S[0] = zero16(); S[1] = zero16();
  bf16_t* sbuf = (bf16_t*)(p.ws + OFF_SB0) + ((size_t)it * NSEG + seg) * 16384;
  if (do_out) state_combine<K, V>((const bf16_t*)(p.ws + OFF_SB0) + (size_t)it * NSEG * 16384, 16384, (const float*)(p.ws + OFF_DB) + (size_t)it * NSEG * 128, seg, S, w, lane);
  float dlog0 = 0.f, dlog1 = 0.f;
  unsigned pf[8], qq[8], vv[8];
  float g0[8], g1[8], kx0[8], kx1[8];
  auto gloadA = [&](int cidx) __attribute__((always_inline)) {
    const int chunk = dir ? (63 - cidx) : cidx;
#pragma unroll
    for (int i = 0; i < 8; ++i) {
      const int tau = 8 * tg + i;
      const int tok = chunk * 64 + (dir ? (63 - tau) : tau);
      pf[i] = ((const unsigned*)(Hh + (rowbase + tok) * NPAD + head * 128 + fbase))[cp];
    }
  };
  auto gloadB = [&](int cidx) __attribute__((always_inline)) {
    const int chunk = dir ? (63 - cidx) : cidx;
#pragma unroll
    for (int i = 0; i < 8; ++i) {
      const int tau = 8 * tg + i;
      const int tok = chunk * 64 + (dir ? (63 - tau) : tau);
      const unsigned* rp = (const unsigned*)(Hh + (rowbase + tok) * NPAD + head * 128) + cp;
      vv[i] = rp[H_I / 2];
      qq[i] = do_out ? rp[H_Q / 2] : 0u;
    }
  };
  auto stage1 = [&]() __attribute__((always_inline)) {
    float r0 = 0.f, r1 = 0.f;
#pragma unroll
    for (int i = 0; i < 8; ++i) {
      const float e0 = ex2(fminf(-lo16(pf[i]) * LOG2E, 80.f)), e1 = ex2(fminf(-hi16(pf[i]) * LOG2E, 80.f));
      const float s0 = frcp(1.f + e0), s1 = frcp(1.f + e1);
      r0 += lg2(lb0 + om0 * s0); r1 += lg2(lb1 + om1 * s1);
      g0[i] = r0; g1[i] = r1;
      kx0[i] = om0 * e0 * s0; kx1[i] = om1 * e1 * s1;
    }
    *(float2*)(sTot + tg * 128 + ch0) = make_float2(r0, r1);
  };
  gloadA(seg * SLEN); gloadB(seg * SLEN);
  stage1();
  if (SLEN > 1) gloadA(seg * SLEN + 1);
  for (int ci = 0; ci < SLEN; ++ci) {
    const int cidx = seg * SLEN + ci;
    const int chunk = dir ? (63 - cidx) : cidx;
    lds_barrier();
    float off0 = 0.f, off1 = 0.f, ref0 = 0.f, ref1 = 0.f, be0 = 0.f, be1 = 0.f;
    float2 tl[8];
#pragma unroll
    for (int j = 0; j < 8; ++j) tl[j] = *(const float2*)(sTot + j * 128 + ch0);
    __builtin_amdgcn_sched_barrier(0);
#pragma unroll
    for (int j = 0; j < 8; ++j) {
      const float2 t = tl[j];
      if (j < tg) { off0 += t.x; off1 += t.y; }
      if (j < 4) { ref0 += t.x; ref1 += t.y; }
      be0 += t.x; be1 += t.y;
    }
    dlog0 += be0; dlog1 += be1;
    const float eref0 = ex2(ref0), eref1 = ex2(ref1), ebr0 = ex2(be0 - ref0), ebr1 = ex2(be1 - ref1);
    const float d0 = off0 - ref0, d1 = off1 - ref1;
    float kh0[8], kh1[8];
#pragma unroll
    for (int i = 0; i < 8; ++i) {
      const int tau = 8 * tg + i;
      const float E0 = ex2(g0[i] + d0), E1 = ex2(g1[i] + d1);
      const float kt0 = kx0[i] * frcp(E0), kt1 = kx1[i] * frcp(E1);
      if (do_out) {
        const float qt0 = lo16(qq[i]) * E0, qt1 = hi16(qq[i]) * E1;
        sQt[tau * KPW + cp] = pk2(qt0, qt1);
        sKt[tau * KPW + cp] = pk2(kt0, kt1);
        sQc[tau * KPW + cp] = pk2(qt0 * eref0, qt1 * eref1);
      }
      kh0[i] = kt0 * ebr0; kh1[i] = kt1 * ebr1;
    }
    *(u32x4*)(sKhT + ch0 * 72 + 8 * tg) = CVT8(kh0);
    *(u32x4*)(sKhT + (ch0 + 1) * 72 + 8 * tg) = CVT8(kh1);
    *(u32x4*)(sVT + ch0 * 72 + 8 * tg) = PACK8_LO(vv);
    *(u32x4*)(sVT + (ch0 + 1) * 72 + 8 * tg) = PACK8_HI(vv);
    if (tg == 0) *(float2*)(sD + ch0) = make_float2(ex2(be0), ex2(be1));
    if (do_out) scan_write_state<K, V>(smem, S, w, lane);
    if (ci + 1 < SLEN) gloadB(cidx + 1);
    lds_barrier();
    scan_core<K, V, false>(smem, S, OB + (rowbase + (size_t)chunk * 64) * 512 + head * 128, dir, w, lane, do_out, nullptr);
    if (ci + 1 < SLEN) { stage1(); if (ci + 2 < SLEN) gloadA(cidx + 2); }
  }
  if (!do_out) {
    state_store<K, V>(sbuf, S, w, lane);
    if (tg == 0) *(float2*)((float*)(p.ws + OFF_DB) + ((size_t)it * NSEG + seg) * 128 + ch0) = make_float2(ex2(dlog0), ex2(dlog1));
  }
  lds_barrier();
}

DEV void gla_item(const ParamsG& p, int l, int it, int seg, int mode, unsigned char* smem) {
  const int j16 = it - 16, bl = j16 >> 3, head = (j16 >> 1) & 3, dir = j16 & 1;
  const bool do_out = (mode == 3);
  constexpr int K = 64, V = 128, KPW = 36;
  const int tid = launder(threadIdx.x), lane = tid & 63, w = tid >> 6;
  const int cp = tid & 31, tg = tid >> 5, ch0 = 2 * cp;
  const int vp2 = tid & 63, vg = tid >> 6;
  const bf16_t* Hh = (const bf16_t*)(p.ws + OFF_H);
  const bf16_t* Gb = (const bf16_t*)(p.ws + OFF_G);
  bf16_t* OB = (bf16_t*)(p.ws + OFF_OBUF) + (size_t)(2 * 2 + dir) * TH * 512;
  const size_t rowbase = (size_t)bl * SEQ;
  unsigned* sQt = (unsigned*)(smem + L_QT); unsigned* sKt = (unsigned*)(smem + L_KT); unsigned* sQc = (unsigned*)(smem + L_QC);
  bf16_t* sKhT = (bf16_t*)(smem + L_KHT); bf16_t* sVT = (bf16_t*)(smem + L_VT);
  float* sD = (float*)(smem + L_D); float* sTot = (float*)(smem + L_TOT);
  f32x16 S[1]; S[0] = zero16();
  bf16_t* sbuf = (bf16_t*)(p.ws + OFF_SB1) + ((size_t)j16 * NSEG + seg) * 8192;
  if (do_out) state_combine<K, V>((const bf16_t*)(p.ws + OFF_SB1) + (size_t)j16 * NSEG * 8192, 8192, (const float*)(p.ws + OFF_DB) + (size_t)it * NSEG * 128, seg, S, w, lane);
  float dlog0 = 0.f, dlog1 = 0.f;
  unsigned pg[4];
  float g0[4], g1[4]; unsigned kk[4], qq[4], vv[8];
  auto gloadA = [&](int cidx) __attribute__((always_inline)) {
    const int chunk = dir ? (63 - cidx) : cidx;
#pragma unroll
    for (int i = 0; i < 4; ++i) {
      const int tau = 4 * tg + i;
      const int tok = chunk * 64 + (dir ? (63 - tau) : tau);
      pg[i] = ((const unsigned*)(Gb + (rowbase + tok) * 512 + dir * 256 + head * 64))[cp];
    }
  };
  auto gloadB = [&](int cidx) __attribute__((always_inline)) {
    const int chunk = dir ? (63 - cidx) : cidx;
#pragma unroll
    for (int i = 0; i < 4; ++i) {
      const int tau = 4 * tg + i;
      const int tok = chunk * 64 + (dir ? (63 - tau) : tau);
      const unsigned* rp = (const unsigned*)(Hh + (rowbase + tok) * NPAD + head * 64) + cp;
      kk[i] = rp[G_K / 2]; qq[i] = do_out ? rp[G_Q / 2] : 0u;
    }
#pragma unroll
    for (int i = 0; i < 8; ++i) {
      const int tau = 8 * vg + i;
      const int tok = chunk * 64 + (dir ? (63 - tau) : tau);
      vv[i] = ((const unsigned*)(Hh + (rowbase + tok) * NPAD + G_V + head * 128))[vp2];
    }
  };
  auto stage1 = [&]() __attribute__((always_inline)) {
    float r0 = 0.f, r1 = 0.f;
#pragma unroll
    for (int i = 0; i < 4; ++i) { r0 += lo16(pg[i]); r1 += hi16(pg[i]); g0[i] = r0; g1[i] = r1; }
    *(float2*)(sTot + tg * 64 + ch0) = make_float2(r0, r1);
  };
  gloadA(seg * SLEN); gloadB(seg * SLEN);
  stage1();
  if (SLEN > 1) gloadA(seg * SLEN + 1);
  for (int ci = 0; ci < SLEN; ++ci) {
    const int cidx = seg * SLEN + ci;
    const int chunk = dir ? (63 - cidx) : cidx;
    lds_barrier();
    float off0 = 0.f, off1 = 0.f, ref0 = 0.f, ref1 = 0.f, be0 = 0.f, be1 = 0.f;
    float2 tl[16];
#pragma unroll
    for (int j = 0; j < 16; ++j) tl[j] = *(const float2*)(sTot + j * 64 + ch0);
    __builtin_amdgcn_sched_barrier(0);
#pragma unroll
    for (int j = 0; j < 16; ++j) {
      const float2 t = tl[j];
      if (j < tg) { off0 += t.x; off1 += t.y; }
      if (j < 8) { ref0 += t.x; ref1 += t.y; }
      be0 += t.x; be1 += t.y;
    }
    dlog0 += be0; dlog1 += be1;
    const float eref0 = ex2(ref0), eref1 = ex2(ref1), ebr0 = ex2(be0 - ref0), ebr1 = ex2(be1 - ref1);
    const float d0 = off0 - ref0, d1 = off1 - ref1;
    float kh0[4], kh1[4];
#pragma unroll
    for (int i = 0; i < 4; ++i) {
      const int tau = 4 * tg + i;
      const float E0 = ex2(g0[i] + d0), E1 = ex2(g1[i] + d1);
      const float kt0 = lo16(kk[i]) * frcp(E0), kt1 = hi16(kk[i]) * frcp(E1);
      if (do_out) {
        const float qt0 = lo16(qq[i]) * E0, qt1 = hi16(qq[i]) * E1;
        sQt[tau * KPW + cp] = pk2(qt0, qt1);
        sKt[tau * KPW + cp] = pk2(kt0, kt1);
        sQc[tau * KPW + cp] = pk2(qt0 * eref0, qt1 * eref1);
      }
      kh0[i] = kt0 * ebr0; kh1[i] = kt1 * ebr1;
    }
    *(uint2*)(sKhT + ch0 * 72 + 4 * tg) = make_uint2(pk2(kh0[0], kh0[1]), pk2(kh0[2], kh0[3]));
    *(uint2*)(sKhT + (ch0 + 1) * 72 + 4 * tg) = make_uint2(pk2(kh1[0], kh1[1]), pk2(kh1[2], kh1[3]));
    *(u32x4*)(sVT + (2 * vp2) * 72 + 8 * vg) = PACK8_LO(vv);
    *(u32x4*)(sVT + (2 * vp2 + 1) * 72 + 8 * vg) = PACK8_HI(vv);
    if (tg == 0) *(float2*)(sD + ch0) = make_float2(ex2(be0), ex2(be1));
    if (do_out) scan_write_state<K, V>(smem, S, w, lane);
    if (ci + 1 < SLEN) gloadB(cidx + 1);
    lds_barrier();
    scan_core<K, V, false>(smem, S, OB + (rowbase + (size_t)chunk * 64) * 512 + head * 128, dir, w, lane, do_out, nullptr);
    if (ci + 1 < SLEN) { stage1(); if (ci + 2 < SLEN) gloadA(cidx + 2); }
  }
  if (!do_out) {
    state_store<K, V>(sbuf, S, w, lane);
    if (tg == 0) *(float2*)((float*)(p.ws + OFF_DB) + ((size_t)it * NSEG + seg) * 128 + ch0) = make_float2(ex2(dlog0), ex2(dlog1));
  }
  lds_barrier();
}

DEV void ssd_item(const ParamsG& p, int l, int it, int seg, int mode, unsigned char* smem) {
  const int j32 = it - 32, bl = j32 >> 4, head = (j32 >> 1) & 7, dir = j32 & 1;
  const bool do_out = (mode == 3);
  constexpr int K = 128, V = 64, KPW = 68;
  const int tid = launder(threadIdx.x), lane = tid & 63, w = tid >> 6;
  const int cp = tid & 63, tg = tid >> 6, n0 = 2 * cp;
  const int xp = tid & 31, xg = tid >> 5;
  const int grp = head >> 2;
  const bf16_t* U = (const bf16_t*)(p.ws + OFF_U);
  const float* SMALL = (const float*)(p.ws + OFF_SMALL);
  bf16_t* OB = (bf16_t*)(p.ws + OFF_OBUF) + (size_t)(1 * 2 + dir) * TH * 512;
  const size_t rowbase = (size_t)bl * SEQ;
  unsigned* sQt = (unsigned*)(smem + L_QT); unsigned* sKt = (unsigned*)(smem + L_KT); unsigned* sQc = (unsigned*)(smem + L_QC);
  bf16_t* sKhT = (bf16_t*)(smem + L_KHT); bf16_t* sVT = (bf16_t*)(smem + L_VT);
  float* sD = (float*)(smem + L_D);
  const float dtb = p.dt_bias[(l * 2 + dir) * 8 + head];
  const float Acoef = -__expf(p.a_log[(l * 2 + dir) * 8 + head]) * LOG2E;
  f32x16 S[1]; S[0] = zero16();
  bf16_t* sbuf = (bf16_t*)(p.ws + OFF_SB2) + ((size_t)j32 * NSEG + seg) * 8192;
  if (do_out) state_combine<K, V>((const bf16_t*)(p.ws + OFF_SB2) + (size_t)j32 * NSEG * 8192, 8192, (const float*)(p.ws + OFF_DB) + (size_t)it * NSEG * 128, seg, S, w, lane);
  float dlog = 0.f;
  unsigned bb[8], cc[8], xx[4];
  float rdt = 0.f;
  auto gloadA = [&](int cidx) __attribute__((always_inline)) {
    const int chunk = dir ? (63 - cidx) : cidx;
    if (w == 0) {
      const int tok = chunk * 64 + (dir ? (63 - lane) : lane);
      rdt = SMALL[(rowbase + tok) * 48 + dir * 8 + head];
    }
  };
  auto gloadB = [&](int cidx) __attribute__((always_inline)) {
    const int chunk = dir ? (63 - cidx) : cidx;
#pragma unroll
    for (int i = 0; i < 8; ++i) {
      const int tau = 8 * tg + i;
      const int tok = chunk * 64 + (dir ? (63 - tau) : tau);
      const unsigned* rp = (const unsigned*)(U + (rowbase + tok) * 1024 + grp * 128) + cp;
      bb[i] = rp[512 / 2]; cc[i] = do_out ? rp[768 / 2] : 0u;
    }
#pragma unroll
    for (int i = 0; i < 4; ++i) {
      const int tau = 4 * xg + i;
      const int tok = chunk * 64 + (dir ? (63 - tau) : tau);
      xx[i] = ((const unsigned*)(U + (rowbase + tok) * 1024 + head * 64))[xp];
    }
  };
  auto stage1 = [&](int par) __attribute__((always_inline)) {
    if (w == 0) {
      const float xv = rdt + dtb;
      const float dt = (xv > 20.f) ? xv : log1pf(__expf(xv));
      float a = dt * Acoef;
#pragma unroll
      for (int o = 1; o < 64; o <<= 1) { const float t = __shfl_up(a, o); if (lane >= o) a += t; }
      ((float*)(smem + L_ACS))[par * 64 + lane] = a; ((float*)(smem + L_DT))[par * 64 + lane] = dt;
    }
  };
  gloadA(seg * SLEN); gloadB(seg * SLEN);
  stage1(0);
  if (SLEN > 1) gloadA(seg * SLEN + 1);
  for (int ci = 0; ci < SLEN; ++ci) {
    const int cidx = seg * SLEN + ci;
    const int chunk = dir ? (63 - cidx) : cidx;
    const float* sAcs = (const float*)(smem + L_ACS) + (ci & 1) * 64;
    const float* sDt = (const float*)(smem + L_DT) + (ci & 1) * 64;
    lds_barrier();
    const float aend = sAcs[63];
    dlog += aend;
    {
      float kh0[8], kh1[8];
      const f32x4 acv0 = *(const f32x4*)(sAcs + 8 * tg), acv1 = *(const f32x4*)(sAcs + 8 * tg + 4);
      const f32x4 dtv4 = *(const f32x4*)(sDt + 4 * xg);
#pragma unroll
      for (int i = 0; i < 8; ++i) {
        const int tau = 8 * tg + i;
        const float ac = (i < 4) ? acv0[i & 3] : acv1[i & 3];
        const float eb = ex2(aend - ac);
        kh0[i] = lo16(bb[i]) * eb; kh1[i] = hi16(bb[i]) * eb;
        if (do_out) {
          const float ea = ex2(ac);
          sKt[tau * KPW + cp] = bb[i];
          sQt[tau * KPW + cp] = cc[i];
          sQc[tau * KPW + cp] = pk2(lo16(cc[i]) * ea, hi16(cc[i]) * ea);
        }
      }
      *(u32x4*)(sKhT + n0 * 72 + 8 * tg) = CVT8(kh0);
      *(u32x4*)(sKhT + (n0 + 1) * 72 + 8 * tg) = CVT8(kh1);
      float x0[4], x1[4];
#pragma unroll
      for (int i = 0; i < 4; ++i) { const float dtv = dtv4[i]; x0[i] = lo16(xx[i]) * dtv; x1[i] = hi16(xx[i]) * dtv; }
      *(uint2*)(sVT + (2 * xp) * 72 + 4 * xg) = make_uint2(pk2(x0[0], x0[1]), pk2(x0[2], x0[3]));
      *(uint2*)(sVT + (2 * xp + 1) * 72 + 4 * xg) = make_uint2(pk2(x1[0], x1[1]), pk2(x1[2], x1[3]));
      if (tg == 0) *(float2*)(sD + n0) = make_float2(ex2(aend), ex2(aend));
    }
    if (do_out) scan_write_state<K, V>(smem, S, w, lane);
    if (ci + 1 < SLEN) gloadB(cidx + 1);
    lds_barrier();
    scan_core<K, V, true>(smem, S, OB + (rowbase + (size_t)chunk * 64) * 512 + head * 64, dir, w, lane, do_out, sAcs);
    if (ci + 1 < SLEN) { stage1((ci + 1) & 1); if (ci + 2 < SLEN) gloadA(cidx + 2); }
  }
  if (!do_out) {
    state_store<K, V>(sbuf, S, w, lane);
    if (tg == 0) *(float2*)((float*)(p.ws + OFF_DB) + ((size_t)it * NSEG + seg) * 128 + n0) = make_float2(ex2(dlog), ex2(dlog));
  }
  lds_barrier();
}

DEV void ssd_pass1_item(const ParamsG& p, int l, int it, int seg, unsigned char* smem) {
  const int j32 = it - 32, bl = j32 >> 4, head = (j32 >> 1) & 7, dir = j32 & 1;
  constexpr int K = 128, V = 64;
  const int tid = launder(threadIdx.x), lane = tid & 63, w = tid >> 6;
  const int cp = tid & 63, tg = tid >> 6, n0 = 2 * cp;
  const int xp = tid & 31, xg = tid >> 5;
  const int grp = head >> 2;
  const bf16_t* U = (const bf16_t*)(p.ws + OFF_U);
  const float* SMALL = (const float*)(p.ws + OFF_SMALL);
  const size_t rowbase = (size_t)bl * SEQ;
  float* sW = (float*)(smem + L_TOT); float* sWT = (float*)(smem + L_D);
  unsigned bb[SLEN][8], xx[SLEN][4];
#pragma unroll
  for (int ci = 0; ci < SLEN; ++ci) {
    const int cidx = seg * SLEN + ci, chunk = dir ? (63 - cidx) : cidx;
#pragma unroll
    for (int i = 0; i < 8; ++i) {
      const int tau = 8 * tg + i, tok = chunk * 64 + (dir ? (63 - tau) : tau);
      bb[ci][i] = ((const unsigned*)(U + (rowbase + tok) * 1024 + grp * 128 + 512))[cp];
    }
#pragma unroll
    for (int i = 0; i < 4; ++i) {
      const int tau = 4 * xg + i, tok = chunk * 64 + (dir ? (63 - tau) : tau);
      xx[ci][i] = ((const unsigned*)(U + (rowbase + tok) * 1024 + head * 64))[xp];
    }
  }
  float dlog;
  {
    const float dtb = p.dt_bias[(l * 2 + dir) * 8 + head];
    const float Acoef = -__expf(p.a_log[(l * 2 + dir) * 8 + head]) * LOG2E;
    const int n = seg * (SLEN * 64) + tid, pos = dir ? (SEQ - 1 - n) : n;
    const float xv = SMALL[(rowbase + pos) * 48 + dir * 8 + head] + dtb;
    const float dt = (xv > 20.f) ? xv : log1pf(__expf(xv));
    float a = dt * Acoef;
#pragma unroll
    for (int o = 1; o < 64; o <<= 1) { const float t = __shfl_up(a, o); if (lane >= o) a += t; }
    if (lane == 63) sWT[w] = a;
    lds_barrier();
    float off = 0.f, tot = 0.f;
#pragma unroll
    for (int j = 0; j < 8; ++j) { const float t = sWT[j]; if (j < w) off += t; tot += t; }
    sW[tid] = dt * ex2(tot - (a + off));
    dlog = tot;
    lds_barrier();
  }
  f32x16 S[1]; S[0] = zero16();
#pragma unroll
  for (int ci = 0; ci < SLEN; ++ci) {
    bf16_t* sBT = (bf16_t*)(smem + (ci & 1) * 27648); bf16_t* sXT = sBT + 128 * 72;
    *(u32x4*)(sBT + n0 * 72 + 8 * tg) = PACK8_LO(bb[ci]);
    *(u32x4*)(sBT + (n0 + 1) * 72 + 8 * tg) = PACK8_HI(bb[ci]);
    float x0[4], x1[4];
#pragma unroll
    for (int i = 0; i < 4; ++i) { const float wv = sW[ci * 64 + 4 * xg + i]; x0[i] = lo16(xx[ci][i]) * wv; x1[i] = hi16(xx[ci][i]) * wv; }
    *(uint2*)(sXT + (2 * xp) * 72 + 4 * xg) = make_uint2(pk2(x0[0], x0[1]), pk2(x0[2], x0[3]));
    *(uint2*)(sXT + (2 * xp + 1) * 72 + 4 * xg) = make_uint2(pk2(x1[0], x1[1]), pk2(x1[2], x1[3]));
    lds_barrier();
    mma32<64>(S[0], sBT + (w >> 1) * 32 * 72, 72, sXT + (w & 1) * 32 * 72, 72, lane);
  }
  state_store<K, V>((bf16_t*)(p.ws + OFF_SB2) + ((size_t)j32 * NSEG + seg) * 8192, S, w, lane);
  if (tg == 0) *(float2*)((float*)(p.ws + OFF_DB) + ((size_t)it * NSEG + seg) * 128 + n0) = make_float2(ex2(dlog), ex2(dlog));
  lds_barrier();
}

DEV void phase_prep(const ParamsG& p, int l, int hf, int rep, unsigned char* smem) {
  const int tid = launder(threadIdx.x), lane = tid & 63;
  bf16_t* Hh = (bf16_t*)(p.ws + OFF_H);
  bf16_t* U = (bf16_t*)(p.ws + OFF_U);
  bf16_t* Gb = (bf16_t*)(p.ws + OFF_G);
  bf16_t* VT = (bf16_t*)(p.ws + OFF_VT);
  const float* SMALLp = (const float*)(p.ws + OFF_SMALL);
  float2* stab = (float2*)smem;
  float* slow = (float*)(smem + 8192);
  bf16_t* sT = (bf16_t*)(smem + 12288);
  {
    const float2* tabg = (const float2*)(p.ws + OFF_TAB);
    for (int i = tid; i < 1024; i += NT) stab[i] = tabg[i];
  }
  const int cg8 = (tid & 127) * 8, rsub = tid >> 7;
  const float* cw = (const float*)(p.conv_w + (size_t)l * 5 * 1024); const float* cb = (const float*)(p.conv_b + (size_t)l * 1024);
  float wv[5][8], bv[8];
#pragma unroll
  for (int j = 0; j < 5; ++j)
#pragma unroll
    for (int e = 0; e < 8; ++e) wv[j][e] = cw[j * 1024 + cg8 + e];
#pragma unroll
  for (int e = 0; e < 8; ++e) bv[e] = cb[cg8 + e];
  const int gd = tid >> 8, gc = tid & 255;
  const int i16 = lane & 15;
  const float* gq = (const float*)(p.q_gain + l * 64 + 4 * i16); const float* gk = (const float*)(p.k_gain + l * 64 + 4 * i16);
  const float gqv[4] = {gq[0], gq[1], gq[2], gq[3]}, gkv[4] = {gk[0], gk[1], gk[2], gk[3]};
  for (int grp = blockIdx.x; grp < TH / 32; grp += gridDim.x) {
    const int r0 = grp * 32;
    lds_barrier();
    const u32x4 vt = *(const u32x4*)(Hh + (size_t)(r0 + (tid >> 4)) * NPAD + A_V + (tid & 15) * 8);
    const float2 lowv = *(const float2*)(SMALLp + (size_t)(r0 + (tid >> 4)) * 48 + 16 + (tid & 15) * 2);
    *(u32x4*)(sT + (tid >> 4) * 136 + (tid & 15) * 8) = vt;
    *(float2*)(slow + (tid >> 4) * 32 + (tid & 15) * 2) = lowv;
#pragma unroll 1
    for (int ps = 0; ps < 2; ++ps) {
      const int ra = r0 + 16 * ps + 4 * rsub, ta = ra & (SEQ - 1);
      u32x4 xc[8];
#pragma unroll
      for (int m = 0; m < 8; ++m) {
        const int sq = ta + m - 2;
        xc[m] = (u32x4){0u, 0u, 0u, 0u};
        if (sq >= 0 && sq < SEQ) xc[m] = *(const u32x4*)(Hh + (size_t)(ra + m - 2) * NPAD + S_X + cg8);
      }
#pragma unroll
      for (int o4 = 0; o4 < 4; ++o4) {
        float u[8];
#pragma unroll
        for (int e = 0; e < 8; ++e) u[e] = bv[e];
#pragma unroll
        for (int j = 0; j < 5; ++j)
#pragma unroll
          for (int e = 0; e < 4; ++e) { u[2 * e] += wv[j][2 * e] * lo16(xc[o4 + j][e]); u[2 * e + 1] += wv[j][2 * e + 1] * hi16(xc[o4 + j][e]); }
        u32x4 o;
#pragma unroll
        for (int e = 0; e < 4; ++e) {
          const float a = u[2 * e] * frcp(1.f + ex2(fminf(-u[2 * e] * LOG2E, 80.f)));
          const float b = u[2 * e + 1] * frcp(1.f + ex2(fminf(-u[2 * e + 1] * LOG2E, 80.f)));
          o[e] = pk2(a, b);
        }
        *(u32x4*)(U + (size_t)(ra + o4) * 1024 + cg8) = o;
      }
    }
    lds_barrier();
    if (rep == 0) {
#pragma unroll 1
      for (int ub = 0; ub < 10; ub += 5) {
        uint2 xq[5];
#pragma unroll
        for (int u = 0; u < 5; ++u) {
          const int pi = (ub + u) * 32 + (tid >> 4), row = r0 + pi / 10, hd = pi % 10;
          xq[u] = *(const uint2*)(Hh + (size_t)row * NPAD + ((hd < 8) ? (A_Q + hd * 64) : (A_K + (hd - 8) * 64)) + 4 * i16);
        }
#pragma unroll
        for (int u = 0; u < 5; ++u) {
          const int pi = (ub + u) * 32 + (tid >> 4), row = r0 + pi / 10, hd = pi % 10;
          const bool isq = hd < 8;
          const float x[4] = {lo16(xq[u].x), hi16(xq[u].x), lo16(xq[u].y), hi16(xq[u].y)};
          float ss = x[0] * x[0] + x[1] * x[1] + x[2] * x[2] + x[3] * x[3];
          ss += __shfl_xor(ss, 1); ss += __shfl_xor(ss, 2); ss += __shfl_xor(ss, 4); ss += __shfl_xor(ss, 8);
          const float rstd = rsqrtf(ss * (1.f / 64.f) + 1e-6f);
          const int t = row & (SEQ - 1);
          const int pos = (i16 < 8) ? (t >> 6) : (t & 63);
          const float osc = isq ? QSCALE : 1.f;
          float o[4];
#pragma unroll
          for (int e = 0; e < 4; ++e) {
            const float v = x[e] * rstd * (isq ? gqv[e] : gkv[e]);
            const float pv = __shfl_xor(v, 4);
            const float2 cs = stab[pos * 16 + 4 * (i16 & 3) + e];
            o[e] = ((i16 & 4) ? (v * cs.x + pv * cs.y) : (v * cs.x - pv * cs.y)) * osc;
          }
          *(uint2*)(Hh + (size_t)row * NPAD + (isq ? (A_Q + hd * 64) : (A_K + (hd - 8) * 64)) + 4 * i16) = make_uint2(pk2(o[0], o[1]), pk2(o[2], o[3]));
        }
      }
    }
    float w2c[16];
#pragma unroll
    for (int r = 0; r < 16; ++r) w2c[r] = p.gk_w2[((size_t)(l * 2 + gd) * 16 + r) * 256 + gc];
    const float gbias = p.gk_b[(l * 2 + gd) * 256 + gc];
#pragma unroll 4
    for (int rr = 0; rr < 32; ++rr) {
      const float4* lp4 = (const float4*)(slow + rr * 32 + gd * 16);
      float gkk = gbias;
#pragma unroll
      for (int r4 = 0; r4 < 4; ++r4) { const float4 lw = lp4[r4]; gkk += lw.x * w2c[4 * r4] + lw.y * w2c[4 * r4 + 1] + lw.z * w2c[4 * r4 + 2] + lw.w * w2c[4 * r4 + 3]; }
      const float l2 = (fminf(gkk, 0.f) * LOG2E - lg2(1.f + ex2(-fabsf(gkk) * LOG2E))) * (1.f / 16.f);
      Gb[(size_t)(r0 + rr) * 512 + tid] = f2bf(l2);
    }
    {
      const int c = tid >> 2, tq = (tid & 3) * 8;
      unsigned v[8];
#pragma unroll
      for (int i = 0; i < 8; ++i) v[i] = sT[(tq + i) * 136 + c];
      const int bl = r0 >> 12, t0 = (r0 & (SEQ - 1)) + tq;
      *(u32x4*)(VT + ((size_t)((bl * 2 + (c >> 6)) * 64 + (c & 63))) * SEQ + t0) = (u32x4){v[0] | (v[1] << 16), v[2] | (v[3] << 16), v[4] | (v[5] << 16), v[6] | (v[7] << 16)};
    }
  }
  lds_barrier();
}

DEV void phase_mix(const ParamsG& p, int l, int hf, int slot, int mode, int att_lo, int att_hi, int vid_lo, int vid_hi, unsigned char* smem) {
  unsigned* ctr = (unsigned*)(p.ws + OFF_CTRL) + CTR_WORD0 + slot * 16;
  volatile int* sItem = (volatile int*)(smem + LDS_BYTES - 16);
  const int n_scan = 64 * NSEG;
  int hi = n_scan + (att_hi - att_lo); if (vid_hi < hi) hi = vid_hi;
  bool first = true;
  for (;;) {
    lds_barrier();
    if (threadIdx.x == 0) *sItem = vid_lo + (first ? (int)blockIdx.x : (int)(gridDim.x + atomicAdd(ctr, 1u)));
    first = false;
    lds_barrier();
    const int vid = *sItem;
    if (vid >= hi) break;
    if (vid < n_scan) {
      int seg = vid >> 6, it = vid & 63;
      {
        if (vid < 16 * NSEG) { it = vid & 15; seg = vid >> 4; }
        else if (mode == 1) {
          if (vid < 32 * NSEG) { const int v2 = vid - 16 * NSEG; it = 16 + (v2 & 15); seg = v2 >> 4; }
          else { const int v2 = vid - 32 * NSEG; it = 32 + (v2 & 31); seg = v2 >> 5; }
        }
        else if (vid < 48 * NSEG) { const int v2 = vid - 16 * NSEG; it = 32 + (v2 & 31); seg = v2 >> 5; }
        else { const int v2 = vid - 48 * NSEG; it = 16 + (v2 & 15); seg = v2 >> 4; }
      }
      if (mode == 1 && seg == NSEG - 1) continue;
#if PROBE_REP > 0
      if (slot >= 40 && PROBE_TYPE >= 0 && ((it < 16) ? 0 : (it < 32) ? 1 : 2) != PROBE_TYPE) continue;
#endif
      if (it < 16) { if (PH_MASK & 0x100) hgrn_item(p, l, it, seg, mode, smem); }
      else if (it < 32) { if (PH_MASK & 0x200) gla_item(p, l, it, seg, mode, smem); }
      else { if (PH_MASK & 0x400) { if (mode == 1) ssd_pass1_item(p, l, it, seg, smem); else ssd_item(p, l, it, seg, mode, smem); } }
    } else { if (PH_MASK & 0x800) attn_item(p, l, att_lo + (vid - n_scan), smem); }
  }
}

DEV void phase_scan2(const ParamsG& p) {
  const size_t gtid = (size_t)blockIdx.x * NT + threadIdx.x, gsz = (size_t)gridDim.x * NT;
  const float* DB = (const float*)(p.ws + OFF_DB);
  for (size_t e = gtid; e < 655360; e += gsz) {
    float* buf; const float* dp; int stride;
    if (e < 262144) { const int it = (int)(e >> 14), idx = (int)(e & 16383); buf = (float*)(p.ws + OFF_SB0) + (size_t)it * NSEG * 16384 + idx; stride = 16384; dp = DB + (size_t)it * NSEG * 128 + (idx >> 7); }
    else if (e < 393216) { const int e2 = (int)(e - 262144), j = e2 >> 13, idx = e2 & 8191; buf = (float*)(p.ws + OFF_SB1) + (size_t)j * NSEG * 8192 + idx; stride = 8192; dp = DB + (size_t)(16 + j) * NSEG * 128 + (idx >> 7); }
    else { const int e3 = (int)(e - 393216), j = e3 >> 13, idx = e3 & 8191; buf = (float*)(p.ws + OFF_SB2) + (size_t)j * NSEG * 8192 + idx; stride = 8192; dp = DB + (size_t)(32 + j) * NSEG * 128 + (idx >> 6); }
    float u[NSEG - 1], d[NSEG - 1];
#pragma unroll
    for (int sg = 0; sg < NSEG - 1; ++sg) { u[sg] = buf[(size_t)sg * stride]; d[sg] = dp[sg * 128]; }
    float st = 0.f;
#pragma unroll
    for (int sg = 0; sg < NSEG; ++sg) { buf[(size_t)sg * stride] = st; if (sg < NSEG - 1) st = d[sg] * st + u[sg]; }
  }
}

DEV float bfe(const u32x4& v, int j) { return (j & 1) ? hi16(v[j >> 1]) : lo16(v[j >> 1]); }
DEV void phase_fin(const ParamsG& p, int l, int hf) {
  const int tid = launder(threadIdx.x), lane = tid & 63, w = tid >> 6;
  const bf16_t* Hh = (const bf16_t*)(p.ws + OFF_H);
  const bf16_t* OB = (const bf16_t*)(p.ws + OFF_OBUF);
  bf16_t* MX = (bf16_t*)(p.ws + OFF_MIXED);
  const int c0 = lane * 8;
  const float* cw = (const float*)(p.conv_w + (size_t)l * 5 * 1024); const float* cb = (const float*)(p.conv_b + (size_t)l * 1024);
  for (int r0 = (blockIdx.x * 8 + w) * 4; r0 < TH; r0 += gridDim.x * 32) {
    {
      u32x4 at[4], a[4], b[4], z[4];
#pragma unroll
      for (int i = 0; i < 4; ++i) {
        const bf16_t* hrow = Hh + (size_t)(r0 + i) * NPAD;
        at[i] = __builtin_nontemporal_load((const u32x4*)(hrow + A_Q + c0));
        a[i] = __builtin_nontemporal_load((const u32x4*)(OB + ((size_t)0 * TH + r0 + i) * 512 + c0)); b[i] = __builtin_nontemporal_load((const u32x4*)(OB + ((size_t)1 * TH + r0 + i) * 512 + c0));
        z[i] = __builtin_nontemporal_load((const u32x4*)(hrow + H_Z + c0));
      }
      float gn[8];
#pragma unroll
      for (int j = 0; j < 8; ++j) gn[j] = p.hgrn_norm[l * 512 + c0 + j];
#pragma unroll
      for (int i = 0; i < 4; ++i) {
        *(u32x4*)(MX + (size_t)(r0 + i) * DI + c0) = at[i];
        float o[8]; float ss = 0.f;
#pragma unroll
        for (int j = 0; j < 8; ++j) { o[j] = bfe(a[i], j) + bfe(b[i], j); ss += o[j] * o[j]; }
#pragma unroll
        for (int of = 32; of >= 1; of >>= 1) ss += __shfl_xor(ss, of);
        const float rstd = rsqrtf(ss * (1.f / 512.f) + 1e-6f);
        float y[8];
#pragma unroll
        for (int j = 0; j < 8; ++j) { const float zz = bfe(z[i], j); y[j] = o[j] * rstd * gn[j] * (zz * frcp(1.f + ex2(fminf(-zz * LOG2E, 80.f)))); }
        *(u32x4*)(MX + (size_t)(r0 + i) * DI + 512 + c0) = (u32x4){pk2(y[0], y[1]), pk2(y[2], y[3]), pk2(y[4], y[5]), pk2(y[6], y[7])};
      }
    }
    {
      u32x4 a[4], b[4], z[4];
#pragma unroll
      for (int i = 0; i < 4; ++i) {
        a[i] = __builtin_nontemporal_load((const u32x4*)(OB + ((size_t)4 * TH + r0 + i) * 512 + c0)); b[i] = __builtin_nontemporal_load((const u32x4*)(OB + ((size_t)5 * TH + r0 + i) * 512 + c0));
        z[i] = __builtin_nontemporal_load((const u32x4*)(Hh + (size_t)(r0 + i) * NPAD + G_Z + c0));
      }
      float gn[8];
#pragma unroll
      for (int j = 0; j < 8; ++j) gn[j] = p.gla_norm[l * 128 + ((c0 + j) & 127)];
#pragma unroll
      for (int i = 0; i < 4; ++i) {
        float o[8]; float ss = 0.f;
#pragma unroll
        for (int j = 0; j < 8; ++j) { o[j] = bfe(a[i], j) + bfe(b[i], j); ss += o[j] * o[j]; }
#pragma unroll
        for (int of = 8; of >= 1; of >>= 1) ss += __shfl_xor(ss, of);
        const float rstd = rsqrtf(ss * (1.f / 128.f) + 1e-6f);
        float y[8];
#pragma unroll
        for (int j = 0; j < 8; ++j) { const float zz = bfe(z[i], j); y[j] = o[j] * rstd * gn[j] * (zz * frcp(1.f + ex2(fminf(-zz * LOG2E, 80.f)))); }
        *(u32x4*)(MX + (size_t)(r0 + i) * DI + 1536 + c0) = (u32x4){pk2(y[0], y[1]), pk2(y[2], y[3]), pk2(y[4], y[5]), pk2(y[6], y[7])};
      }
    }
    {
      u32x4 a[4], b[4], z[4], xr[8];
      const int t0 = r0 & (SEQ - 1);
#pragma unroll
      for (int i = 0; i < 4; ++i) {
        a[i] = __builtin_nontemporal_load((const u32x4*)(OB + ((size_t)2 * TH + r0 + i) * 512 + c0)); b[i] = __builtin_nontemporal_load((const u32x4*)(OB + ((size_t)3 * TH + r0 + i) * 512 + c0));
        z[i] = __builtin_nontemporal_load((const u32x4*)(Hh + (size_t)(r0 + i) * NPAD + S_Z + c0));
      }
#pragma unroll
      for (int m = 0; m < 8; ++m) {
        const int sq = t0 + m - 2;
        xr[m] = (u32x4){0u, 0u, 0u, 0u};
        if (sq >= 0 && sq < SEQ) xr[m] = __builtin_nontemporal_load((const u32x4*)(Hh + (size_t)(r0 + m - 2) * NPAD + S_X + c0));
      }
      float gn[8], cbv[8];
#pragma unroll
      for (int j = 0; j < 8; ++j) { gn[j] = p.ssd_norm[l * 512 + c0 + j]; cbv[j] = cb[c0 + j]; }
      const float dsk = p.ssd_d[l * 8 + (c0 >> 6)];
#pragma unroll
      for (int i = 0; i < 4; ++i) {
        float u[8];
#pragma unroll
        for (int j = 0; j < 8; ++j) u[j] = cbv[j];
#pragma unroll
        for (int jj = 0; jj < 5; ++jj)
#pragma unroll
          for (int j = 0; j < 8; ++j) u[j] += cw[jj * 1024 + c0 + j] * bfe(xr[i + jj], j);
        float y[8]; float ss = 0.f;
#pragma unroll
        for (int j = 0; j < 8; ++j) {
          const float zz = bfe(z[i], j);
          const float xs = u[j] * frcp(1.f + ex2(fminf(-u[j] * LOG2E, 80.f)));
          y[j] = (bfe(a[i], j) + bfe(b[i], j) + dsk * xs) * (zz * frcp(1.f + ex2(fminf(-zz * LOG2E, 80.f))));
          ss += y[j] * y[j];
        }
#pragma unroll
        for (int of = 32; of >= 1; of >>= 1) ss += __shfl_xor(ss, of);
        const float rstd = rsqrtf(ss * (1.f / 512.f) + 1e-6f);
#pragma unroll
        for (int j = 0; j < 8; ++j) y[j] = y[j] * rstd * gn[j];
        *(u32x4*)(MX + (size_t)(r0 + i) * DI + 1024 + c0) = (u32x4){pk2(y[0], y[1]), pk2(y[2], y[3]), pk2(y[4], y[5]), pk2(y[6], y[7])};
      }
    }
  }
}

#define XB_TMO      128
#define XB_XCNT(j)  (256  + 64 * (j))
#define XB_XSUB(j)  (1280 + 64 * (j))
#define XB_XGEN(j)  (2304 + 64 * (j))
#define XB_TOP      3328
#define XB_TOPGEN   3392
#define XB_SPIN_CAP (1u << 22)
#define LAS __attribute__((address_space(3)))
DEV unsigned xb_ld(unsigned* p) { return __hip_atomic_load(p, __ATOMIC_RELAXED, __HIP_MEMORY_SCOPE_AGENT); }
DEV unsigned xb_add(unsigned* p, unsigned v) { return __hip_atomic_fetch_add(p, v, __ATOMIC_RELAXED, __HIP_MEMORY_SCOPE_AGENT); }
DEV unsigned xb_xcc_id() { return (unsigned)__builtin_amdgcn_s_getreg((3 << 11) | 20) & 0xFu; }
#define XB_SPIN(cond, bar) do { unsigned _sp = 0; while (cond) { __builtin_amdgcn_s_sleep(1); \
    if ((++_sp & 255u) == 0u) { if (xb_ld(&(bar)[XB_TMO])) break; if (_sp > XB_SPIN_CAP) { atomicAdd(&(bar)[XB_TMO], 1u); break; } } } } while (0)
struct XcdBarrier { unsigned* bar; unsigned x; volatile LAS unsigned* st; };
DEV XcdBarrier xcd_barrier_post(unsigned* bar, volatile LAS unsigned* st) {
  XcdBarrier b; b.bar = bar; b.x = xb_xcc_id(); b.st = st;
  if (threadIdx.x == 0) (void)xb_add(&bar[XB_XCNT(b.x)], 1u);
  return b;
}
DEV void xcd_barrier_complete(unsigned* bar, unsigned x, unsigned& nloc, unsigned& nx) {
  const unsigned G = gridDim.x * gridDim.y * gridDim.z;
  unsigned sum, cnt, mine, sp = 0u;
  for (;;) {
    sum = 0u; cnt = 0u; mine = 0u;
#pragma unroll
    for (unsigned j = 0; j < 16; ++j) { const unsigned c = xb_ld(&bar[XB_XCNT(j)]); sum += c; cnt += (c > 0u) ? 1u : 0u; mine = (j == x) ? c : mine; }
    if (sum == G) break;
    __builtin_amdgcn_s_sleep(1);
    if ((++sp & 255u) == 0u) { if (xb_ld(&bar[XB_TMO])) break; if (sp > XB_SPIN_CAP) { atomicAdd(&bar[XB_TMO], 1u); break; } }
  }
  nloc = mine > 0u ? mine : 1u; nx = cnt > 0u ? cnt : 1u;
}
DEV void xcd_barrier(const XcdBarrier& b) {
  asm volatile("s_waitcnt vmcnt(0)" ::: "memory");
  __syncthreads();
  if (threadIdx.x == 0) {
    unsigned* bar = b.bar;
    __builtin_amdgcn_s_waitcnt(0);
    unsigned nloc = b.st[0], nx = b.st[1];
    if (nloc == 0u) { xcd_barrier_complete(bar, b.x, nloc, nx); b.st[0] = nloc; b.st[1] = nx; }
    const unsigned old = xb_add(&bar[XB_XSUB(b.x)], 1u);
    const unsigned gen = old / nloc;
    if (old + 1u == (gen + 1u) * nloc) {
      __builtin_amdgcn_fence(__ATOMIC_RELEASE, "agent");
      asm volatile("s_waitcnt vmcnt(0)" ::: "memory");
      const unsigned og = xb_add(&bar[XB_TOP], 1u);
      const unsigned tg = og / nx;
      if (og + 1u == (tg + 1u) * nx) xb_add(&bar[XB_TOPGEN], 1u);
      else XB_SPIN(xb_ld(&bar[XB_TOPGEN]) == tg, bar);
      __builtin_amdgcn_fence(__ATOMIC_ACQUIRE, "agent");
      xb_add(&bar[XB_XGEN(b.x)], 1u);
      asm volatile("s_waitcnt vmcnt(0)" ::: "memory");
    } else {
      XB_SPIN(xb_ld(&bar[XB_XGEN(b.x)]) == gen, bar);
      __builtin_amdgcn_fence(__ATOMIC_ACQUIRE, "agent");
      asm volatile("s_waitcnt vmcnt(0)" ::: "memory");
    }
  }
  __syncthreads();
}

DEV void run_phase(const ParamsG& p, int ph, int rep, unsigned char* smem) {
  if (ph == 0) { if (PH_MASK & 1) { phase_pro(p, smem); convert_weights(p, 0, 3, smem); } return; }
  if (ph == 21) { if (PH_MASK & 16) phase_outproj(p, 1, 1, smem); return; }
  if (ph == 22) { if (PH_MASK & 32) phase_ln(p, 1, 1); return; }
  const int q = ph - 1, blk = q / 5, st = q % 5, l = blk >> 1, hf = blk & 1;
  if (st == 0) {
    if (blk > 0 && (PH_MASK & 16)) phase_outproj(p, (blk - 1) >> 1, (blk - 1) & 1, smem);
    if (PH_MASK & 2) phase_inproj(p, l, hf, blk > 0 ? 16 : 0, smem);
  } else if (st == 1) {
    if (blk > 0 && rep == 0 && (PH_MASK & 32)) phase_ln(p, (blk - 1) >> 1, (blk - 1) & 1);
    if (PH_MASK & 4) phase_prep(p, l, hf, rep, smem);
    if ((PH_MASK & 1) && rep == 0 && blk == 1) convert_weights(p, 1, 1, smem);
    if ((PH_MASK & 1) && rep == 0 && blk == 2) convert_weights(p, 1, 2, smem);
  }
  else if (st == 2) { if (PH_MASK & 0xF00) phase_mix(p, l, hf, ph + 40 * rep, 1, 0, ATT_SPLIT, rep ? PROBE_LO : 0, rep ? PROBE_HI : 100000, smem); }
  else if (st == 3) { if (PH_MASK & 0xF00) phase_mix(p, l, hf, ph + 40 * rep, 3, ATT_SPLIT, 256, rep ? PROBE_LO : 0, rep ? PROBE_HI : 100000, smem); }
  else { if (PH_MASK & 8) phase_fin(p, l, hf); }
}
__global__ void __launch_bounds__(NT) mega(Params p) {
  extern __shared__ __attribute__((aligned(16))) unsigned char smem[];
#if ONE_LAUNCH
  volatile LAS unsigned* xst = (volatile LAS unsigned*)(smem + LDS_BYTES - 32);
  if (threadIdx.x == 0) { xst[0] = 0u; xst[1] = 0u; }
  __syncthreads();
  XcdBarrier xb = xcd_barrier_post((unsigned*)(p.ws + OFF_CTRL), xst);
#endif
  ParamsG* lp = (ParamsG*)(smem + 147456);
  if (threadIdx.x == 0) {
    lp->x = (GAS const float*)p.x; lp->w_in = (GAS const float*)p.w_in; lp->q_gain = (GAS const float*)p.q_gain; lp->k_gain = (GAS const float*)p.k_gain;
    lp->lb_logits = (GAS const float*)p.lb_logits; lp->hgrn_norm = (GAS const float*)p.hgrn_norm; lp->conv_w = (GAS const float*)p.conv_w; lp->conv_b = (GAS const float*)p.conv_b;
    lp->dt_bias = (GAS const float*)p.dt_bias; lp->a_log = (GAS const float*)p.a_log; lp->ssd_d = (GAS const float*)p.ssd_d; lp->ssd_norm = (GAS const float*)p.ssd_norm;
    lp->gk_w2 = (GAS const float*)p.gk_w2; lp->gk_b = (GAS const float*)p.gk_b; lp->gla_norm = (GAS const float*)p.gla_norm; lp->w_out = (GAS const float*)p.w_out;
    lp->ln_g = (GAS const float*)p.ln_g; lp->ln_b = (GAS const float*)p.ln_b; lp->out = (GAS float*)p.out; lp->ws = (GAS unsigned char*)p.ws;
  }
  __syncthreads();
  const int ph_begin = p.phase_begin, ph_end = p.phase_end;
  for (int ph = ph_begin; ph < ph_end; ++ph) {
    int nrep = 0;
#if PROBE_REP > 0
    {
      const int q = ph - 1, st = q % 5;
      const bool idem = (ph >= 1 && ph <= 20) && (st == PROBE_ST) && (st >= 1 || ph <= PROBE_PHMAX) && (ph >= PROBE_PHMIN);
      if (idem) nrep = PROBE_REP;
    }
#endif
    for (int r = 0; r <= nrep; ++r) {
      run_phase(*lp, ph, r, smem);
#if ONE_LAUNCH
      if (r < nrep || ph + 1 < ph_end) xcd_barrier(xb);
#endif
    }
  }
}

extern "C" void kernel_launch(void* const* d_in, const int* in_sizes, int n_in, void* d_out, int out_size, void* d_ws, size_t ws_size,
                              hipStream_t stream) {
  static int grid_blocks = 0;
  if (!grid_blocks) {
    int dev = 0, cus = 0, per_cu = 0;
    hipGetDevice(&dev);
    hipDeviceGetAttribute(&cus, hipDeviceAttributeMultiprocessorCount, dev);
    hipFuncSetAttribute((const void*)mega, hipFuncAttributeMaxDynamicSharedMemorySize, LDS_BYTES);
    hipOccupancyMaxActiveBlocksPerMultiprocessor(&per_cu, mega, NT, LDS_BYTES);
    if (per_cu < 1) per_cu = 1;
    grid_blocks = cus;
  }
  Params p{};
  p.x = (const float*)d_in[0]; p.w_in = (const float*)d_in[1]; p.q_gain = (const float*)d_in[2]; p.k_gain = (const float*)d_in[3];
  p.lb_logits = (const float*)d_in[4]; p.hgrn_norm = (const float*)d_in[5]; p.conv_w = (const float*)d_in[6]; p.conv_b = (const float*)d_in[7];
  p.dt_bias = (const float*)d_in[8]; p.a_log = (const float*)d_in[9]; p.ssd_d = (const float*)d_in[10]; p.ssd_norm = (const float*)d_in[11];
  p.gk_w2 = (const float*)d_in[12]; p.gk_b = (const float*)d_in[13]; p.gla_norm = (const float*)d_in[14]; p.w_out = (const float*)d_in[15];
  p.ln_g = (const float*)d_in[16]; p.ln_b = (const float*)d_in[17];
  p.out = (float*)d_out; p.ws = (unsigned char*)d_ws;
  hipMemsetAsync(d_ws, 0, CTRL_BYTES, stream);
#if ONE_LAUNCH
  p.phase_begin = 0; p.phase_end = NPHASE;
  void* args[] = {&p};
  (void)args;
  hipLaunchKernelGGL(mega, dim3(grid_blocks), dim3(NT), LDS_BYTES, stream, p);
#else
  for (int ph = 0; ph < NPHASE; ++ph) {
    p.phase_begin = ph; p.phase_end = ph + 1;
    hipLaunchKernelGGL(mega, dim3(grid_blocks), dim3(NT), LDS_BYTES, stream, p);
  }
#endif
}
```

Before: 1.756 ms.

## Fold LN into mix-phase filler work, bf16 residual buffer, fuse q-norm/rope into attention

Reworks the persistent megakernel in several places. The post-LayerNorm pass moves out of its own phase into filler items inside the mix phase, and the second-half x bf16 conversion is spread out the same way. The out-projection residual is now staged in bf16 rather than fp32. Q RMS-norm and rotary embedding are applied inside the attention item, and the attention output is written to a separate buffer that the out-projection reads as a second A source. Also moves the SSD conv/skip work out of the finish phase, adds dynamic work-stealing prefetch of the next item, and moves an acquire fence in the barrier. The aim is to cut phases, global traffic and barrier idle time, at the cost of lower residual precision and more complex scheduling.

```diff
diff --git a/kernel.hip b/kernel.hip
--- a/kernel.hip
+++ b/kernel.hip
@@ -36,6 +36,7 @@
 typedef unsigned short bf16_t;
 typedef short bf16x8 __attribute__((ext_vector_type(8)));
 typedef float f32x16 __attribute__((ext_vector_type(16)));
+typedef unsigned u32x2 __attribute__((ext_vector_type(2)));
 typedef unsigned u32x4 __attribute__((ext_vector_type(4)));
 typedef float f32x4 __attribute__((ext_vector_type(4)));
 
@@ -59,6 +60,8 @@
 constexpr size_t WS_END = (OFF_G + (size_t)TH * 512 * 2 > OFF_MIXED + (size_t)TH * DI * 2) ? (OFF_G + (size_t)TH * 512 * 2) : (OFF_MIXED + (size_t)TH * DI * 2);
 static_assert(OFF_MIXED + (size_t)TH * DI * 2 <= WS_END, "MIXED must fit");
 static_assert(WS_END <= 268435456, "workspace");
+constexpr size_t OFF_AO = WS_END;
+static_assert(OFF_AO + (size_t)TH * 512 * 2 <= 268435456, "workspace");
 constexpr size_t CTRL_BYTES = 65536;
 constexpr int CTR_WORD0 = 4096;
 constexpr int LDS_BYTES = 148480;
@@ -119,6 +122,33 @@
   }
 }
 
+template <int KD>
+DEV f32x16 mma32z(const bf16_t* a, int lda, const bf16_t* b, int ldb, int lane) {
+  const int r = lane & 31, h = lane >> 5;
+  const bf16_t* ap = a + r * lda + 8 * h;
+  const bf16_t* bp = b + r * ldb + 8 * h;
+  f32x16 acc;
+  {
+    bf16x8 av[4], bv[4];
+#pragma unroll
+    for (int j = 0; j < 4; ++j) { av[j] = *(const bf16x8*)(ap + 16 * j); bv[j] = *(const bf16x8*)(bp + 16 * j); }
+    __builtin_amdgcn_sched_barrier(0);
+    acc = __builtin_amdgcn_mfma_f32_32x32x16_bf16(av[0], bv[0], zero16(), 0, 0, 0);
+#pragma unroll
+    for (int j = 1; j < 4; ++j) acc = __builtin_amdgcn_mfma_f32_32x32x16_bf16(av[j], bv[j], acc, 0, 0, 0);
+  }
+#pragma unroll 1
+  for (int k0 = 64; k0 < KD; k0 += 64) {
+    bf16x8 av[4], bv[4];
+#pragma unroll
+    for (int j = 0; j < 4; ++j) { av[j] = *(const bf16x8*)(ap + k0 + 16 * j); bv[j] = *(const bf16x8*)(bp + k0 + 16 * j); }
+    __builtin_amdgcn_sched_barrier(0);
+#pragma unroll
+    for (int j = 0; j < 4; ++j) acc = __builtin_amdgcn_mfma_f32_32x32x16_bf16(av[j], bv[j], acc, 0, 0, 0);
+  }
+  return acc;
+}
+
 DEV int orig_col(int n) {
   if (n < 4864) return n;
   if (n < 6400) return n + 16;
@@ -197,7 +227,7 @@
   const size_t gtid = (size_t)blockIdx.x * NT + tid, gsz = (size_t)gridDim.x * NT;
   const float4* x4 = (const float4*)p.x;
   uint4* xb4 = (uint4*)(p.ws + OFF_XB);
-  for (size_t i = gtid; i < (size_t)T_ALL * DM / 8; i += gsz) {
+  for (size_t i = gtid; i < (size_t)TH * DM / 8; i += gsz) {
     const float4 a = x4[2 * i], b = x4[2 * i + 1];
     uint4 o; o.x = pk2(a.x, a.y); o.y = pk2(a.z, a.w); o.z = pk2(b.x, b.y); o.w = pk2(b.z, b.w);
     xb4[i] = o;
@@ -213,6 +243,20 @@
     }
   }
 }
+DEV void xconv_item(const ParamsG& p, int f) {
+  const int tid = launder(threadIdx.x);
+  const float4* x4 = (const float4*)p.x;
+  uint4* xb4 = (uint4*)(p.ws + OFF_XB);
+  const size_t base = ((size_t)TH + (size_t)f * 32) * DM / 8;
+  float4 a[8], b[8];
+#pragma unroll
+  for (int e = 0; e < 8; ++e) { const size_t i = base + e * NT + tid; a[e] = x4[2 * i]; b[e] = x4[2 * i + 1]; }
+#pragma unroll
+  for (int e = 0; e < 8; ++e) {
+    uint4 o; o.x = pk2(a[e].x, a[e].y); o.y = pk2(a[e].z, a[e].w); o.z = pk2(b[e].x, b[e].y); o.w = pk2(b[e].z, b[e].w);
+    xb4[base + e * NT + tid] = o;
+  }
+}
 
 namespace pg8 {
 #define PG8_LAS __attribute__((address_space(3)))
@@ -227,7 +271,7 @@
 __host__ __device__ __forceinline__ int perm32(int rho) { const int n = rho >> 4, i = rho & 15; return 8 * (i >> 2) + 4 * n + (i & 3); }
 
 struct Unit { int pm, pn; };
-struct Gemm { const bf16_t* A; const bf16_t* Bt; int M, N, K; };
+struct Gemm { const bf16_t* A; const bf16_t* Bt; int M, N, K; const bf16_t* A2 = nullptr; int lda2 = 0, nk2 = 0; };
 
 __device__ __forceinline__ unsigned cvt_pk_bf16(float lo, float hi) { unsigned r; asm volatile("v_cvt_pk_bf16_f32 %0, %1, %2" : "=v"(r) : "v"(lo), "v"(hi)); return r; }
 
@@ -282,14 +326,21 @@
 };
 struct EpiOut {
     static constexpr bool PERM = true, AFTER_DRAIN = false;
-    const float* X; float* Y; int ldc; float alpha;
+    const float* X; const bf16_t* Xb; bf16_t* Y; int ldc; float alpha;
     __device__ __forceinline__ void one(const f32x4 (&a)[2][4][2], int pn, int row0, int wc, int fq) const {
         const int col0 = pn * BM + wc * 32 + 8 * fq;
 #pragma unroll
         for (int m = 0; m < 4; ++m) { const size_t off = (size_t)(row0 + m * 16) * ldc + col0;
 #pragma unroll
-            for (int bj = 0; bj < 2; ++bj) { const f32x4 x0 = *(const f32x4*)(X + off + bj * HALF), x1 = *(const f32x4*)(X + off + bj * HALF + 4);
-                *(f32x4*)(Y + off + bj * HALF) = x0 * alpha + a[bj][m][0]; *(f32x4*)(Y + off + bj * HALF + 4) = x1 * alpha + a[bj][m][1]; } }
+            for (int bj = 0; bj < 2; ++bj) {
+                f32x4 x0, x1;
+                if (Xb) { const u32x4 r = *(const u32x4*)(Xb + off + bj * HALF);
+                    x0 = (f32x4){__uint_as_float(r.x << 16), __uint_as_float(r.x & 0xffff0000u), __uint_as_float(r.y << 16), __uint_as_float(r.y & 0xffff0000u)};
+                    x1 = (f32x4){__uint_as_float(r.z << 16), __uint_as_float(r.z & 0xffff0000u), __uint_as_float(r.w << 16), __uint_as_float(r.w & 0xffff0000u)}; }
+                else { x0 = *(const f32x4*)(X + off + bj * HALF); x1 = *(const f32x4*)(X + off + bj * HALF + 4); }
+                const f32x4 y0 = x0 * alpha + a[bj][m][0], y1 = x1 * alpha + a[bj][m][1];
+                u32x4 w; w.x = cvt_pk_bf16(y0[0], y0[1]); w.y = cvt_pk_bf16(y0[2], y0[3]); w.z = cvt_pk_bf16(y1[0], y1[1]); w.w = cvt_pk_bf16(y1[2], y1[3]);
+                *(u32x4*)(Y + off + bj * HALF) = w; } }
     }
     __device__ __forceinline__ void operator()(const f32x4 (&acc)[2][2][4][2], const Unit& u, int wr, int wc, int fr, int fq) const {
         const int row0 = u.pm * BM + wr * 64 + fr;
@@ -421,10 +472,10 @@
 __device__ __forceinline__ void gemm_half(PG8_LAS unsigned char* lds, const Gemm g, int pm, int pn, int hh, const Epi& E) {
     const int tid = launder((int)threadIdx.x), wid = __builtin_amdgcn_readfirstlane(tid >> 6), lane = tid & 63, wr = wid >> 2, wc = wid & 3, fr = lane & 15, fq = lane >> 4;
     const int K = g.K, nt = K / BK;
-    unsigned voffA[2], voffB[2];
+    unsigned voffA[2], voffB[2], voffA2[2];
 #pragma unroll
     for (int i = 0; i < 2; ++i) { int R, C; stage_rc(tid * 16 + i * 8192, R, C); const int Rb = Epi::PERM ? ((R & ~31) + perm32(R & 31)) : R;
-        voffA[i] = (unsigned)(R * K + C) * 2u; voffB[i] = (unsigned)(Rb * K + C) * 2u; }
+        voffA[i] = (unsigned)(R * K + C) * 2u; voffB[i] = (unsigned)(Rb * K + C) * 2u; voffA2[i] = (unsigned)(R * g.lda2 + C) * 2u; }
     const size_t kstep = (size_t)(BK * 2);
     const size_t hstep = (size_t)HALF * K * 2;
     const unsigned ldsw = (unsigned)wid * 1024u;
@@ -432,7 +483,8 @@
     constexpr int SETB = 3 * HTB;
 #define HU_STAGE(bufoff, gbase, voff) do { _Pragma("unroll") for (int _i = 0; _i < 2; ++_i) \
         __builtin_amdgcn_global_load_lds((const unsigned*)((const char*)(gbase) + (voff)[_i]), (PG8_LAS unsigned*)(lds + (bufoff) + ldsw + _i * 8192), 16, 0, 0); } while (0)
-#define HU_STAGE3(so, kt) do { HU_STAGE((so), cB + (size_t)(kt) * kstep, voffB); HU_STAGE((so) + HTB, cB + hstep + (size_t)(kt) * kstep, voffB); HU_STAGE((so) + 2 * HTB, cA + (size_t)(kt) * kstep, voffA); } while (0)
+#define HU_STAGE3(so, kt) do { HU_STAGE((so), cB + (size_t)(kt) * kstep, voffB); HU_STAGE((so) + HTB, cB + hstep + (size_t)(kt) * kstep, voffB); \
+        if ((kt) < g.nk2) HU_STAGE((so) + 2 * HTB, cA2 + (size_t)(kt) * kstep, voffA2); else HU_STAGE((so) + 2 * HTB, cA + (size_t)(kt) * kstep, voffA); } while (0)
 #define HU_LDA(dst, so) do { _Pragma("unroll") for (int m = 0; m < 4; ++m) _Pragma("unroll") for (int k = 0; k < 2; ++k) dst[m][k] = *(const PG8_LAS bf16x8*)(lds + (so) + 2 * HTB + aoff + m * 2048 + k * 1024); } while (0)
 #define HU_LDB(dst, so, h) do { _Pragma("unroll") for (int n = 0; n < 2; ++n) _Pragma("unroll") for (int k = 0; k < 2; ++k) dst[n][k] = *(const PG8_LAS bf16x8*)(lds + (so) + (h) * HTB + boff + n * 2048 + k * 1024); } while (0)
 #define HU_MMA(bj, At, Bt) do { __builtin_amdgcn_s_setprio(1); _Pragma("unroll") for (int m = 0; m < 4; ++m) _Pragma("unroll") for (int n = 0; n < 2; ++n) _Pragma("unroll") for (int k = 0; k < 2; ++k) \
@@ -450,6 +502,7 @@
             for (int n = 0; n < 2; ++n) acc[b][m][n] = (f32x4){0.f, 0.f, 0.f, 0.f};
     bf16x8 At[4][2], B0[2][2], B1[2][2];
     const char* cA = (const char*)g.A + ((size_t)pm * 2 + hh) * hstep; const char* cB = (const char*)g.Bt + (size_t)pn * 2 * hstep;
+    const char* cA2 = (const char*)g.A2 + ((size_t)pm * 2 + hh) * (size_t)HALF * g.lda2 * 2;
     HU_STAGE3(0, 0);
     if (wr == 1) HU_BAR;
     HU_WAIT_V(0); HU_BAR;
@@ -486,10 +539,11 @@
 }
 
 DEV void phase_outproj(const ParamsG& p, int l, int hf, unsigned char* smem) {
-  pg8::Gemm g{(const bf16_t*)(p.ws + OFF_MIXED), (const bf16_t*)(p.ws + OFF_WOUT), TH, DM, DI};
+  pg8::Gemm g{(const bf16_t*)(p.ws + OFF_MIXED), (const bf16_t*)(p.ws + OFF_WOUT), TH, DM, DI, (const bf16_t*)(p.ws + OFF_AO), 512, 8};
   pg8::XcdOrder S; S.init(TH, DM, -1);
-  const float* xin = (const float*)(((l == 0) ? p.x : (GAS const float*)p.out) + (size_t)hf * TH * DM);
-  pg8::EpiOut E{xin, (float*)(p.out + (size_t)hf * TH * DM), DM, DN_ALPHA};
+  const float* xin = (const float*)(p.x + (size_t)hf * TH * DM);
+  const bf16_t* xbin = (l == 0) ? (const bf16_t*)nullptr : (const bf16_t*)(p.ws + OFF_XB) + (size_t)hf * TH * DM;
+  pg8::EpiOut E{xin, xbin, (bf16_t*)(p.ws + OFF_OBUF), DM, DN_ALPHA};
   const int total = S.rpx * S.nN;
   for (int q = S.c; q < 2 * total; q += S.ncu) {
     const int j = q % total, hh = q / total;
@@ -497,16 +551,20 @@
   }
 }
 
-DEV void phase_ln(const ParamsG& p, int l, int hf) {
+DEV void ln_block(const ParamsG& p, int l, int hf, int rbase) {
   const int tid = launder(threadIdx.x), lane = tid & 63, w = tid >> 6;
   const float* g = (const float*)(p.ln_g + l * DM); const float* b = (const float*)(p.ln_b + l * DM);
   bf16_t* xb = (bf16_t*)(p.ws + OFF_XB);
-  for (int r0 = (blockIdx.x * 8 + w) * 4; r0 < TH; r0 += gridDim.x * 32) {
+  {
+    const int r0 = rbase + w * 4;
     f32x4 v[4][4];
 #pragma unroll
     for (int i = 0; i < 4; ++i)
 #pragma unroll
-      for (int j = 0; j < 4; ++j) v[i][j] = __builtin_nontemporal_load((const f32x4*)(p.out + (size_t)(hf * TH + r0 + i) * DM) + j * 64 + lane);
+      for (int j = 0; j < 4; ++j) {
+        const u32x2 r = __builtin_nontemporal_load((const u32x2*)((const bf16_t*)(p.ws + OFF_OBUF) + (size_t)(r0 + i) * DM) + j * 64 + lane);
+        v[i][j] = (f32x4){__uint_as_float(r.x << 16), __uint_as_float(r.x & 0xffff0000u), __uint_as_float(r.y << 16), __uint_as_float(r.y & 0xffff0000u)};
+      }
     f32x4 gg[4], bb[4];
 #pragma unroll
     for (int j = 0; j < 4; ++j) { gg[j] = ((const f32x4*)g)[j * 64 + lane]; bb[j] = ((const f32x4*)b)[j * 64 + lane]; }
@@ -528,14 +586,56 @@
 #pragma unroll
       for (int j = 0; j < 4; ++j) {
         const f32x4 o = (v[i][j] - mu) * rstd * gg[j] + bb[j];
-        ((f32x4*)(p.out + (size_t)row * DM))[j * 64 + lane] = o;
         if (l == 0) *(uint2*)(xb + (size_t)row * DM + (j * 64 + lane) * 4) = make_uint2(pk2(o[0], o[1]), pk2(o[2], o[3]));
-      }
-    }
-  }
-}
-
-DEV void attn_item(const ParamsG& p, int l, int item, unsigned char* smem) {
+        else __builtin_nontemporal_store(o, (f32x4*)(p.out + (size_t)row * DM) + j * 64 + lane);
+      }
+    }
+  }
+}
+DEV void ln_block64(const ParamsG& p, int l, int hf, int rbase) {
+  const int tid = launder(threadIdx.x), lane = tid & 63, w = tid >> 6;
+  const float* g = (const float*)(p.ln_g + l * DM); const float* b = (const float*)(p.ln_b + l * DM);
+  bf16_t* xb = (bf16_t*)(p.ws + OFF_XB);
+  const int r0 = rbase + w * 8;
+  u32x2 raw[8][4];
+#pragma unroll
+  for (int i = 0; i < 8; ++i)
+#pragma unroll
+    for (int j = 0; j < 4; ++j) raw[i][j] = __builtin_nontemporal_load((const u32x2*)((const bf16_t*)(p.ws + OFF_OBUF) + (size_t)(r0 + i) * DM) + j * 64 + lane);
+  f32x4 gg[4], bb[4];
+#pragma unroll
+  for (int j = 0; j < 4; ++j) { gg[j] = ((const f32x4*)g)[j * 64 + lane]; bb[j] = ((const f32x4*)b)[j * 64 + lane]; }
+#pragma unroll
+  for (int i = 0; i < 8; ++i) {
+    const int row = hf * TH + r0 + i;
+    f32x4 v[4];
+#pragma unroll
+    for (int j = 0; j < 4; ++j) { const u32x2 r = raw[i][j]; v[j] = (f32x4){__uint_as_float(r.x << 16), __uint_as_float(r.x & 0xffff0000u), __uint_as_float(r.y << 16), __uint_as_float(r.y & 0xffff0000u)}; }
+    float sm = 0.f;
+#pragma unroll
+    for (int j = 0; j < 4; ++j) sm += (v[j][0] + v[j][1]) + (v[j][2] + v[j][3]);
+#pragma unroll
+    for (int o = 32; o >= 1; o >>= 1) sm += __shfl_xor(sm, o);
+    const float mu = sm * (1.f / DM);
+    float q = 0.f;
+#pragma unroll
+    for (int j = 0; j < 4; ++j) { const f32x4 d = v[j] - mu; q += (d[0] * d[0] + d[1] * d[1]) + (d[2] * d[2] + d[3] * d[3]); }
+#pragma unroll
+    for (int o = 32; o >= 1; o >>= 1) q += __shfl_xor(q, o);
+    const float rstd = rsqrtf(q * (1.f / DM) + 1e-5f);
+#pragma unroll
+    for (int j = 0; j < 4; ++j) {
+      const f32x4 o = (v[j] - mu) * rstd * gg[j] + bb[j];
+      if (l == 0) *(uint2*)(xb + (size_t)row * DM + (j * 64 + lane) * 4) = make_uint2(pk2(o[0], o[1]), pk2(o[2], o[3]));
+      else __builtin_nontemporal_store(o, (f32x4*)(p.out + (size_t)row * DM) + j * 64 + lane);
+    }
+  }
+}
+DEV void phase_ln(const ParamsG& p, int l, int hf) {
+  for (int rb = blockIdx.x * 32; rb < TH; rb += gridDim.x * 32) ln_block(p, l, hf, rb);
+}
+
+DEV void attn_item(const ParamsG& p, int l, int item, unsigned* ctr, unsigned char* smem) {
   const int tid = launder(threadIdx.x), lane = tid & 63, w = tid >> 6, r = lane & 31, h = lane >> 5;
   const int qt = item & 15, head = (item >> 4) & 7, bl = item >> 7;
   const int kvh = head >> 2;
@@ -549,11 +649,50 @@
   const int qrow = qt * 256 + w * 32 + r;
   const bf16_t* qp = Hh + (rowbase + qrow) * NPAD + A_Q + head * 64 + 8 * h;
   bf16x8 qf[4];
-#pragma unroll
-  for (int ks = 0; ks < 4; ++ks) qf[ks] = *(const bf16x8*)(qp + ks * 16);
+  {
+    bf16x8 qr[4];
+#pragma unroll
+    for (int ks = 0; ks < 4; ++ks) qr[ks] = *(const bf16x8*)(qp + ks * 16);
+    const float2* tab = (const float2*)(p.ws + OFF_TAB);
+    const int t = qrow;
+    f32x4 c1[4], c2[4];
+#pragma unroll
+    for (int j = 0; j < 4; ++j) { c1[j] = *(const f32x4*)(tab + (t >> 6) * 16 + 8 * h + 2 * j); c2[j] = *(const f32x4*)(tab + (t & 63) * 16 + 8 * h + 2 * j); }
+    float gq8[4][8];
+#pragma unroll
+    for (int ks = 0; ks < 4; ++ks) {
+      const f32x4 ga = *(const f32x4*)(p.q_gain + l * 64 + ks * 16 + 8 * h), gb = *(const f32x4*)(p.q_gain + l * 64 + ks * 16 + 8 * h + 4);
+#pragma unroll
+      for (int j = 0; j < 4; ++j) { gq8[ks][j] = ga[j]; gq8[ks][4 + j] = gb[j]; }
+    }
+    float xv[4][8]; float ss = 0.f;
+#pragma unroll
+    for (int ks = 0; ks < 4; ++ks)
+#pragma unroll
+      for (int j = 0; j < 8; ++j) { xv[ks][j] = bf2f((bf16_t)qr[ks][j]); ss += xv[ks][j] * xv[ks][j]; }
+    ss += __shfl_xor(ss, 32);
+    const float rs = rsqrtf(ss * (1.f / 64.f) + 1e-6f);
+#pragma unroll
+    for (int ks = 0; ks < 4; ++ks)
+#pragma unroll
+      for (int j = 0; j < 8; ++j) xv[ks][j] *= rs * gq8[ks][j];
+#pragma unroll
+    for (int pr = 0; pr < 2; ++pr) {
+      float lo[8], hi[8];
+#pragma unroll
+      for (int j = 0; j < 8; ++j) {
+        const f32x4 cc = pr ? c2[j >> 1] : c1[j >> 1];
+        const float cs = (j & 1) ? cc[2] : cc[0], sn = (j & 1) ? cc[3] : cc[1];
+        const float a = xv[2 * pr][j], b = xv[2 * pr + 1][j];
+        lo[j] = (a * cs - b * sn) * QSCALE; hi[j] = (b * cs + a * sn) * QSCALE;
+      }
+      const u32x4 plo = (u32x4){pk2(lo[0], lo[1]), pk2(lo[2], lo[3]), pk2(lo[4], lo[5]), pk2(lo[6], lo[7])}, phi = (u32x4){pk2(hi[0], hi[1]), pk2(hi[2], hi[3]), pk2(hi[4], hi[5]), pk2(hi[6], hi[7])};
+      qf[2 * pr] = __builtin_bit_cast(bf16x8, plo); qf[2 * pr + 1] = __builtin_bit_cast(bf16x8, phi);
+    }
+  }
   f32x16 o0 = zero16(), o1 = zero16();
   f32x2_t lsum2 = {0.f, 0.f};
-  const int srow = tid >> 3, sch = (tid & 7) * 8;
+  const int srow = tid >> 3, sch = (tid & 7) * 8, vpos = 16 * ((tid & 7) >> 1) + 4 * (tid & 1);
   const bf16_t* kp = Hh + (rowbase + srow) * NPAD + A_K + kvh * 64 + sch;
   const bf16_t* vp = VT + ((size_t)((bl * 2 + kvh) * 64 + srow)) * SEQ + sch;
   union PB { bf16x8 v; unsigned u[4]; };
@@ -590,9 +729,9 @@
     for (int kt2 = 0; kt2 < 2; ++kt2)
 #pragma unroll
       for (int s = 0; s < 2; ++s) {
-        const int kb = kt2 * 32 + 16 * s + 4 * h;
-        a0[kt2][s].u[0] = *(const uint2*)(sV + r * 72 + kb); a0[kt2][s].u[1] = *(const uint2*)(sV + r * 72 + kb + 8);
-        a1[kt2][s].u[0] = *(const uint2*)(sV + (32 + r) * 72 + kb); a1[kt2][s].u[1] = *(const uint2*)(sV + (32 + r) * 72 + kb + 8);
+        const int kb = kt2 * 32 + 16 * s + 8 * h;
+        a0[kt2][s].v = *(const bf16x8*)(sV + r * 72 + kb);
+        a1[kt2][s].v = *(const bf16x8*)(sV + (32 + r) * 72 + kb);
       }
     __builtin_amdgcn_sched_barrier(0);
 #pragma unroll
@@ -612,8 +751,10 @@
   constexpr int NKT = SEQ / 64;
   auto sstore = [&](int st, const u32x4& kk, const u32x4& vv) __attribute__((always_inline)) {
     *(u32x4*)(smem + st * 18432 + srow * 144 + sch * 2) = kk;
-    *(u32x4*)(smem + st * 18432 + 9216 + srow * 144 + sch * 2) = vv;
+    *(uint2*)(smem + st * 18432 + 9216 + srow * 144 + vpos * 2) = make_uint2(vv.x, vv.y);
+    *(uint2*)(smem + st * 18432 + 9216 + srow * 144 + vpos * 2 + 16) = make_uint2(vv.z, vv.w);
   };
+  int nxt = 0;
   u32x4 k0 = *(const u32x4*)kp, v0 = *(const u32x4*)vp;
   u32x4 k1 = *(const u32x4*)(kp + (size_t)64 * NPAD), v1 = *(const u32x4*)(vp + 64);
   sstore(0, k0, v0); sstore(1, k1, v1);
@@ -622,6 +763,7 @@
   lds_barrier();
   for (int kt = 0; kt < NKT; kt += 4) {
     sstore(2, k0, v0); sstore(3, k1, v1);
+    if (kt + 4 >= NKT && tid == 0) nxt = (int)atomicAdd(ctr, 1u);
     if (kt + 4 < NKT) {
       k0 = *(const u32x4*)(kp + (size_t)(kt + 4) * 64 * NPAD); v0 = *(const u32x4*)(vp + (kt + 4) * 64);
       k1 = *(const u32x4*)(kp + (size_t)(kt + 5) * 64 * NPAD); v1 = *(const u32x4*)(vp + (kt + 5) * 64);
@@ -642,7 +784,7 @@
   lsum += __shfl_xor(lsum, 32);
   const float inv = 1.f / lsum;
   const bf16_t* zp = Hh + (rowbase + qrow) * NPAD + A_Z + head * 64;
-  bf16_t* op = Hh + (rowbase + qrow) * NPAD + A_Q + head * 64;
+  bf16_t* op = (bf16_t*)(p.ws + OFF_AO) + (rowbase + qrow) * 512 + head * 64;
 #pragma unroll
   for (int dt = 0; dt < 2; ++dt)
 #pragma unroll
@@ -656,11 +798,12 @@
       ov.y = pk2(oo[4 * g + 2] * inv * fsilu(z2), oo[4 * g + 3] * inv * fsilu(z3));
       *(uint2*)(op + d0) = ov;
     }
+  if (tid == 0) ((volatile int*)(smem + LDS_BYTES - 16))[1] = nxt;
   lds_barrier();
 }
 
 constexpr int L_QT = 0, L_KT = 17408, L_QC = 34816, L_KHT = 52224, L_VT = 70656, L_ST = 89088,
-              L_D = 123904, L_TOT = 124416, L_ACS = 128512, L_DT = 129024;
+              L_D = 123904, L_TOT = 124416, L_ACS = 128512, L_DT = 129024, L_ACS8 = 129536, L_DT8 = 131584;
 
 template <int K, int V> struct ScanGeom {
   static constexpr int KP = K + 8;
@@ -706,8 +849,7 @@
 #pragma unroll
     for (int st = 0; st < 2; ++st) {
       if (st <= tt) {
-        f32x16 pt = zero16();
-        mma32<K>(pt, sKt + st * 32 * KP, KP, sQt + tt * 32 * KP, KP, lane);
+        f32x16 pt = mma32z<K>(sKt + st * 32 * KP, KP, sQt + tt * 32 * KP, KP, lane);
         const int tau = tt * 32 + c;
         const float at = SSDM ? sAcs[tau] : 0.f;
         f32x4 asg[4];
@@ -771,6 +913,101 @@
   }
 }
 
+DEV void store_tile(const f32x16& acc, bf16_t* orow0, int tt, int nt, int dir, int lane) {
+  const int c = lane & 31, h = lane >> 5, l1 = lane & 1, l2 = (lane >> 1) & 1;
+#pragma unroll
+  for (int g = 0; g < 4; ++g) {
+    const float a0 = acc[4 * g], a1 = acc[4 * g + 1], a2 = acc[4 * g + 2], a3 = acc[4 * g + 3];
+    const float n0 = __builtin_bit_cast(float, __builtin_amdgcn_update_dpp(0, __builtin_bit_cast(int, a0), 0xB1, 0xF, 0xF, false));
+    const float n1 = __builtin_bit_cast(float, __builtin_amdgcn_update_dpp(0, __builtin_bit_cast(int, a1), 0xB1, 0xF, 0xF, false));
+    const float n2 = __builtin_bit_cast(float, __builtin_amdgcn_update_dpp(0, __builtin_bit_cast(int, a2), 0xB1, 0xF, 0xF, false));
+    const float n3 = __builtin_bit_cast(float, __builtin_amdgcn_update_dpp(0, __builtin_bit_cast(int, a3), 0xB1, 0xF, 0xF, false));
+    const unsigned A = l1 ? pk2(n1, a1) : pk2(a0, n0);
+    const unsigned B = l1 ? pk2(n3, a3) : pk2(a2, n2);
+    const unsigned send = l2 ? A : B, keep = l2 ? B : A;
+    const unsigned recv = (unsigned)__builtin_amdgcn_update_dpp(0, (int)send, 0x4E, 0xF, 0xF, false);
+    const int tau = tt * 32 + 8 * g + 4 * h + 2 * l2 + l1;
+    const int tok = dir ? (63 - tau) : tau;
+    *(uint2*)(orow0 + (size_t)tok * 512 + nt * 32 + 4 * (c >> 2)) = l2 ? make_uint2(recv, keep) : make_uint2(keep, recv);
+  }
+}
+constexpr int L_PART = L_ST + 17408;
+DEV void scan_core_split(unsigned char* smem, f32x16* S, f32x16& accA, int w, int lane, const float* sAcs, const float* sDt, float dsk) {
+  constexpr int K = 128, V = 64, KP = K + 8, NVT = 2;
+  const bf16_t* sQt = (const bf16_t*)(smem + L_QT); const bf16_t* sKt = (const bf16_t*)(smem + L_KT);
+  const bf16_t* sQc = (const bf16_t*)(smem + L_QC); const bf16_t* sKhT = (const bf16_t*)(smem + L_KHT);
+  const bf16_t* sVT = (const bf16_t*)(smem + L_VT);
+  const bf16_t* sST = (const bf16_t*)(smem + L_ST); const float* sD = (const float*)(smem + L_D);
+  const int c = lane & 31, h = lane >> 5;
+  {
+    const int part = w >> 2, tile = w & 3, tt = tile / NVT, nt = tile % NVT, st = part;
+    f32x16 acc = zero16();
+    if (st <= tt) {
+      union VB { bf16x8 v; uint2 u[2]; };
+      VB vbf[2];
+#pragma unroll
+      for (int s2 = 0; s2 < 2; ++s2) {
+        const int kb = st * 32 + 16 * s2 + 4 * h;
+        vbf[s2].u[0] = *(const uint2*)(sVT + (nt * 32 + c) * 72 + kb); vbf[s2].u[1] = *(const uint2*)(sVT + (nt * 32 + c) * 72 + kb + 8);
+      }
+      f32x16 pt = mma32z<K>(sKt + st * 32 * KP, KP, sQt + tt * 32 * KP, KP, lane);
+      const int tau = tt * 32 + c;
+      const float at = sAcs[tau];
+      f32x4 asg[4];
+#pragma unroll
+      for (int g = 0; g < 4; ++g) asg[g] = *(const f32x4*)(sAcs + st * 32 + 8 * g + 4 * h);
+      const float ddiag = (st == tt) ? dsk * frcp(sDt[tau]) : 0.f;
+#pragma unroll
+      for (int reg = 0; reg < 16; ++reg) {
+        const int sig = st * 32 + rowoff(reg, h);
+        const float v = pt[reg] * ex2(at - asg[reg >> 2][reg & 3]);
+        pt[reg] = (sig < tau) ? v : ((sig == tau) ? v + ddiag : 0.f);
+      }
+#pragma unroll
+      for (int s2 = 0; s2 < 2; ++s2) {
+        union { bf16x8 v; unsigned u[4]; } pa;
+#pragma unroll
+        for (int j = 0; j < 4; ++j) pa.u[j] = pk2(pt[8 * s2 + 2 * j], pt[8 * s2 + 2 * j + 1]);
+        acc = __builtin_amdgcn_mfma_f32_32x32x16_bf16(pa.v, vbf[s2].v, acc, 0, 0, 0);
+      }
+    }
+    mma32<64>(acc, sQc + tt * 32 * KP + 64 * part, KP, sST + nt * 32 * KP + 64 * part, KP, lane);
+    if (part) {
+      float* sp = (float*)(smem + L_PART) + tile * 1024 + lane;
+#pragma unroll
+      for (int reg = 0; reg < 16; ++reg) sp[reg * 64] = acc[reg];
+    } else accA = acc;
+  }
+  {
+    const int kt = w / NVT, nt = w % NVT;
+    f32x4 dv[4];
+#pragma unroll
+    for (int g = 0; g < 4; ++g) dv[g] = *(const f32x4*)(sD + kt * 32 + 8 * g + 4 * h);
+    const bf16_t* ap = sKhT + kt * 32 * 72 + c * 72 + 8 * h;
+    const bf16_t* bp = sVT + nt * 32 * 72 + c * 72 + 8 * h;
+    bf16x8 av[4], bv[4];
+#pragma unroll
+    for (int j = 0; j < 4; ++j) { av[j] = *(const bf16x8*)(ap + 16 * j); bv[j] = *(const bf16x8*)(bp + 16 * j); }
+    __builtin_amdgcn_sched_barrier(0);
+#pragma unroll
+    for (int reg = 0; reg < 16; ++reg) S[0][reg] *= dv[reg >> 2][reg & 3];
+#pragma unroll
+    for (int j = 0; j < 4; ++j) S[0] = __builtin_amdgcn_mfma_f32_32x32x16_bf16(av[j], bv[j], S[0], 0, 0, 0);
+  }
+}
+DEV void scan_finish_split(unsigned char* smem, const f32x16& accA, bf16_t* orow0, int dir, int w, int lane) {
+  if (w < 4) {
+    const float* sp = (const float*)(smem + L_PART) + w * 1024 + lane;
+    f32x16 acc;
+#pragma unroll
+    for (int reg = 0; reg < 16; ++reg) acc[reg] = sp[reg * 64];
+    __builtin_amdgcn_sched_barrier(0);
+#pragma unroll
+    for (int reg = 0; reg < 16; ++reg) acc[reg] += accA[reg];
+    store_tile(acc, orow0, w >> 1, w & 1, dir, lane);
+  }
+}
+
 template <int K, int V>
 DEV void state_store(bf16_t* buf, const f32x16* S, int w, int lane) {
   constexpr int NS = ScanGeom<K, V>::NS, NVT = V / 32;
@@ -778,8 +1015,10 @@
 #pragma unroll
   for (int i = 0; i < NS; ++i) {
     const int tile = w * NS + i, kt = tile / NVT, nt = tile % NVT;
-#pragma unroll
-    for (int reg = 0; reg < 16; ++reg) buf[(kt * 32 + rowoff(reg, h)) * V + nt * 32 + c] = f2bf(S[i][reg]);
+    (void)kt; (void)nt; (void)c; (void)h;
+    bf16_t* q = buf + ((size_t)tile * 64 + lane) * 16;
+    *(u32x4*)q = (u32x4){pk2(S[i][0], S[i][1]), pk2(S[i][2], S[i][3]), pk2(S[i][4], S[i][5]), pk2(S[i][6], S[i][7])};
+    *(u32x4*)(q + 8) = (u32x4){pk2(S[i][8], S[i][9]), pk2(S[i][10], S[i][11]), pk2(S[i][12], S[i][13]), pk2(S[i][14], S[i][15])};
   }
 }
 template <int K, int V>
@@ -804,11 +1043,13 @@
     float u[NS][16]; f32x4 dv[NS][4];
 #pragma unroll
     for (int i = 0; i < NS; ++i) {
-      const int tile = w * NS + i, kt = tile / NVT, nt = tile % NVT;
+      const int tile = w * NS + i, kt = tile / NVT;
 #pragma unroll
       for (int g = 0; g < 4; ++g) dv[i][g] = *(const f32x4*)(dj + kt * 32 + 8 * g + 4 * h);
-#pragma unroll
-      for (int reg = 0; reg < 16; ++reg) u[i][reg] = bf2f(buf[(kt * 32 + rowoff(reg, h)) * V + nt * 32 + c]);
+      const bf16_t* q = buf + ((size_t)tile * 64 + lane) * 16;
+      const u32x4 q0 = *(const u32x4*)q, q1 = *(const u32x4*)(q + 8);
+#pragma unroll
+      for (int k2 = 0; k2 < 4; ++k2) { u[i][2 * k2] = lo16(q0[k2]); u[i][2 * k2 + 1] = hi16(q0[k2]); u[i][8 + 2 * k2] = lo16(q1[k2]); u[i][8 + 2 * k2 + 1] = hi16(q1[k2]); }
     }
 #pragma unroll
     for (int i = 0; i < NS; ++i)
@@ -822,9 +1063,11 @@
 #define CVT8(f) (u32x4){pk2((f)[0], (f)[1]), pk2((f)[2], (f)[3]), pk2((f)[4], (f)[5]), pk2((f)[6], (f)[7])}
 
 
-DEV void hgrn_item(const ParamsG& p, int l, int it, int seg, int mode, unsigned char* smem) {
+template <bool DO_OUT>
+DEV void hgrn_item(const ParamsG& p, int l, int it, int seg, unsigned* ctr, unsigned char* smem) {
   const int bl = it >> 3, head = (it >> 1) & 3, dir = it & 1;
-  const bool do_out = (mode == 3);
+  constexpr bool do_out = DO_OUT;
+  int nxt = 0;
   constexpr int K = 128, V = 128, KPW = 68;
   const int tid = launder(threadIdx.x), lane = tid & 63, w = tid >> 6;
   const int cp = tid & 63, tg = tid >> 6, ch0 = 2 * cp;
@@ -844,7 +1087,7 @@
   f32x16 S[2]; S[0] = zero16(); S[1] = zero16();
   bf16_t* sbuf = (bf16_t*)(p.ws + OFF_SB0) + ((size_t)it * NSEG + seg) * 16384;
   if (do_out) state_combine<K, V>((const bf16_t*)(p.ws + OFF_SB0) + (size_t)it * NSEG * 16384, 16384, (const float*)(p.ws + OFF_DB) + (size_t)it * NSEG * 128, seg, S, w, lane);
-  float dlog0 = 0.f, dlog1 = 0.f;
+  float dlog0 = 1.f, dlog1 = 1.f;
   unsigned pf[8], qq[8], vv[8];
   float g0[8], g1[8], kx0[8], kx1[8];
   auto gloadA = [&](int cidx) __attribute__((always_inline)) {
@@ -868,14 +1111,20 @@
     }
   };
   auto stage1 = [&]() __attribute__((always_inline)) {
-    float r0 = 0.f, r1 = 0.f;
 #pragma unroll
     for (int i = 0; i < 8; ++i) {
       const float e0 = ex2(fminf(-lo16(pf[i]) * LOG2E, 80.f)), e1 = ex2(fminf(-hi16(pf[i]) * LOG2E, 80.f));
       const float s0 = frcp(1.f + e0), s1 = frcp(1.f + e1);
-      r0 += lg2(lb0 + om0 * s0); r1 += lg2(lb1 + om1 * s1);
-      g0[i] = r0; g1[i] = r1;
+      g0[i] = lb0 + om0 * s0; g1[i] = lb1 + om1 * s1;
       kx0[i] = om0 * e0 * s0; kx1[i] = om1 * e1 * s1;
+    }
+    float r0 = 1.f, r1 = 1.f;
+    if (do_out) {
+#pragma unroll
+      for (int i = 0; i < 8; ++i) { r0 *= g0[i]; r1 *= g1[i]; g0[i] = r0; g1[i] = r1; }
+    } else {
+#pragma unroll
+      for (int i = 7; i >= 0; --i) { const float t0 = g0[i], t1 = g1[i]; g0[i] = r0; g1[i] = r1; r0 *= t0; r1 *= t1; }
     }
     *(float2*)(sTot + tg * 128 + ch0) = make_float2(r0, r1);
   };
@@ -886,40 +1135,53 @@
     const int cidx = seg * SLEN + ci;
     const int chunk = dir ? (63 - cidx) : cidx;
     lds_barrier();
-    float off0 = 0.f, off1 = 0.f, ref0 = 0.f, ref1 = 0.f, be0 = 0.f, be1 = 0.f;
-    float2 tl[8];
-#pragma unroll
-    for (int j = 0; j < 8; ++j) tl[j] = *(const float2*)(sTot + j * 128 + ch0);
-    __builtin_amdgcn_sched_barrier(0);
-#pragma unroll
-    for (int j = 0; j < 8; ++j) {
-      const float2 t = tl[j];
-      if (j < tg) { off0 += t.x; off1 += t.y; }
-      if (j < 4) { ref0 += t.x; ref1 += t.y; }
-      be0 += t.x; be1 += t.y;
-    }
-    dlog0 += be0; dlog1 += be1;
-    const float eref0 = ex2(ref0), eref1 = ex2(ref1), ebr0 = ex2(be0 - ref0), ebr1 = ex2(be1 - ref1);
-    const float d0 = off0 - ref0, d1 = off1 - ref1;
+    if (ci == SLEN - 1 && tid == 0) nxt = (int)atomicAdd(ctr, 1u);
+    float eref0 = 1.f, eref1 = 1.f, ebr0 = 1.f, ebr1 = 1.f, d0 = 1.f, d1 = 1.f;
+    {
+      float lo0 = 1.f, lo1 = 1.f;
+      float2 tl[4];
+#pragma unroll
+      for (int j = 0; j < 4; ++j) tl[j] = *(const float2*)(sTot + j * 128 + ch0);
+      __builtin_amdgcn_sched_barrier(0);
+#pragma unroll
+      for (int j = 0; j < 4; ++j) {
+        eref0 *= tl[j].x; eref1 *= tl[j].y;
+        if (do_out) { if (j >= tg) { lo0 *= tl[j].x; lo1 *= tl[j].y; } } else { if (j > tg) { d0 *= tl[j].x; d1 *= tl[j].y; } }
+      }
+#pragma unroll
+      for (int j = 0; j < 4; ++j) tl[j] = *(const float2*)(sTot + (4 + j) * 128 + ch0);
+      __builtin_amdgcn_sched_barrier(0);
+#pragma unroll
+      for (int j = 0; j < 4; ++j) {
+        ebr0 *= tl[j].x; ebr1 *= tl[j].y;
+        if (do_out) { if (4 + j < tg) { d0 *= tl[j].x; d1 *= tl[j].y; } } else { if (4 + j > tg) { d0 *= tl[j].x; d1 *= tl[j].y; } }
+      }
+      if (do_out) { d0 *= frcp(lo0); d1 *= frcp(lo1); }
+    }
+    const float be0 = eref0 * ebr0, be1 = eref1 * ebr1;
+    dlog0 *= be0; dlog1 *= be1;
     float kh0[8], kh1[8];
-#pragma unroll
-    for (int i = 0; i < 8; ++i) {
-      const int tau = 8 * tg + i;
-      const float E0 = ex2(g0[i] + d0), E1 = ex2(g1[i] + d1);
-      const float kt0 = kx0[i] * frcp(E0), kt1 = kx1[i] * frcp(E1);
-      if (do_out) {
+    if (do_out) {
+#pragma unroll
+      for (int i = 0; i < 8; ++i) {
+        const int tau = 8 * tg + i;
+        const float E0 = g0[i] * d0, E1 = g1[i] * d1;
+        const float kt0 = kx0[i] * frcp(E0), kt1 = kx1[i] * frcp(E1);
         const float qt0 = lo16(qq[i]) * E0, qt1 = hi16(qq[i]) * E1;
         sQt[tau * KPW + cp] = pk2(qt0, qt1);
         sKt[tau * KPW + cp] = pk2(kt0, kt1);
         sQc[tau * KPW + cp] = pk2(qt0 * eref0, qt1 * eref1);
-      }
-      kh0[i] = kt0 * ebr0; kh1[i] = kt1 * ebr1;
+        kh0[i] = kt0 * ebr0; kh1[i] = kt1 * ebr1;
+      }
+    } else {
+#pragma unroll
+      for (int i = 0; i < 8; ++i) { kh0[i] = kx0[i] * (g0[i] * d0); kh1[i] = kx1[i] * (g1[i] * d1); }
     }
     *(u32x4*)(sKhT + ch0 * 72 + 8 * tg) = CVT8(kh0);
     *(u32x4*)(sKhT + (ch0 + 1) * 72 + 8 * tg) = CVT8(kh1);
     *(u32x4*)(sVT + ch0 * 72 + 8 * tg) = PACK8_LO(vv);
     *(u32x4*)(sVT + (ch0 + 1) * 72 + 8 * tg) = PACK8_HI(vv);
-    if (tg == 0) *(float2*)(sD + ch0) = make_float2(ex2(be0), ex2(be1));
+    if (tg == 0) *(float2*)(sD + ch0) = make_float2(be0, be1);
     if (do_out) scan_write_state<K, V>(smem, S, w, lane);
     if (ci + 1 < SLEN) gloadB(cidx + 1);
     lds_barrier();
@@ -928,14 +1190,16 @@
   }
   if (!do_out) {
     state_store<K, V>(sbuf, S, w, lane);
-    if (tg == 0) *(float2*)((float*)(p.ws + OFF_DB) + ((size_t)it * NSEG + seg) * 128 + ch0) = make_float2(ex2(dlog0), ex2(dlog1));
-  }
+    if (tg == 0) *(float2*)((float*)(p.ws + OFF_DB) + ((size_t)it * NSEG + seg) * 128 + ch0) = make_float2(dlog0, dlog1);
+  }
+  if (tid == 0) ((volatile int*)(smem + LDS_BYTES - 16))[1] = nxt;
   lds_barrier();
 }
 
-DEV void gla_item(const ParamsG& p, int l, int it, int seg, int mode, unsigned char* smem) {
+DEV void gla_item(const ParamsG& p, int l, int it, int seg, int mode, unsigned* ctr, unsigned char* smem) {
   const int j16 = it - 16, bl = j16 >> 3, head = (j16 >> 1) & 3, dir = j16 & 1;
   const bool do_out = (mode == 3);
+  int nxt = 0;
   constexpr int K = 64, V = 128, KPW = 36;
   const int tid = launder(threadIdx.x), lane = tid & 63, w = tid >> 6;
   const int cp = tid & 31, tg = tid >> 5, ch0 = 2 * cp;
@@ -991,6 +1255,7 @@
     const int cidx = seg * SLEN + ci;
     const int chunk = dir ? (63 - cidx) : cidx;
     lds_barrier();
+    if (ci == SLEN - 1 && tid == 0) nxt = (int)atomicAdd(ctr, 1u);
     float off0 = 0.f, off1 = 0.f, ref0 = 0.f, ref1 = 0.f, be0 = 0.f, be1 = 0.f;
     float2 tl[16];
 #pragma unroll
@@ -1035,12 +1300,14 @@
     state_store<K, V>(sbuf, S, w, lane);
     if (tg == 0) *(float2*)((float*)(p.ws + OFF_DB) + ((size_t)it * NSEG + seg) * 128 + ch0) = make_float2(ex2(dlog0), ex2(dlog1));
   }
+  if (tid == 0) ((volatile int*)(smem + LDS_BYTES - 16))[1] = nxt;
   lds_barrier();
 }
 
-DEV void ssd_item(const ParamsG& p, int l, int it, int seg, int mode, unsigned char* smem) {
+DEV void ssd_item(const ParamsG& p, int l, int it, int seg, int mode, unsigned* ctr, unsigned char* smem) {
   const int j32 = it - 32, bl = j32 >> 4, head = (j32 >> 1) & 7, dir = j32 & 1;
   const bool do_out = (mode == 3);
+  int nxt = 0;
   constexpr int K = 128, V = 64, KPW = 68;
   const int tid = launder(threadIdx.x), lane = tid & 63, w = tid >> 6;
   const int cp = tid & 63, tg = tid >> 6, n0 = 2 * cp;
@@ -1055,19 +1322,13 @@
   float* sD = (float*)(smem + L_D);
   const float dtb = p.dt_bias[(l * 2 + dir) * 8 + head];
   const float Acoef = -__expf(p.a_log[(l * 2 + dir) * 8 + head]) * LOG2E;
+  const float dsk = (dir == 0) ? p.ssd_d[l * 8 + head] : 0.f;
   f32x16 S[1]; S[0] = zero16();
+  f32x16 accA = zero16();
   bf16_t* sbuf = (bf16_t*)(p.ws + OFF_SB2) + ((size_t)j32 * NSEG + seg) * 8192;
   if (do_out) state_combine<K, V>((const bf16_t*)(p.ws + OFF_SB2) + (size_t)j32 * NSEG * 8192, 8192, (const float*)(p.ws + OFF_DB) + (size_t)it * NSEG * 128, seg, S, w, lane);
   float dlog = 0.f;
   unsigned bb[8], cc[8], xx[4];
-  float rdt = 0.f;
-  auto gloadA = [&](int cidx) __attribute__((always_inline)) {
-    const int chunk = dir ? (63 - cidx) : cidx;
-    if (w == 0) {
-      const int tok = chunk * 64 + (dir ? (63 - lane) : lane);
-      rdt = SMALL[(rowbase + tok) * 48 + dir * 8 + head];
-    }
-  };
   auto gloadB = [&](int cidx) __attribute__((always_inline)) {
     const int chunk = dir ? (63 - cidx) : cidx;
 #pragma unroll
@@ -1084,25 +1345,26 @@
       xx[i] = ((const unsigned*)(U + (rowbase + tok) * 1024 + head * 64))[xp];
     }
   };
-  auto stage1 = [&](int par) __attribute__((always_inline)) {
-    if (w == 0) {
-      const float xv = rdt + dtb;
-      const float dt = (xv > 20.f) ? xv : log1pf(__expf(xv));
-      float a = dt * Acoef;
-#pragma unroll
-      for (int o = 1; o < 64; o <<= 1) { const float t = __shfl_up(a, o); if (lane >= o) a += t; }
-      ((float*)(smem + L_ACS))[par * 64 + lane] = a; ((float*)(smem + L_DT))[par * 64 + lane] = dt;
-    }
-  };
-  gloadA(seg * SLEN); gloadB(seg * SLEN);
-  stage1(0);
-  if (SLEN > 1) gloadA(seg * SLEN + 1);
+  gloadB(seg * SLEN);
+  static_assert(SLEN == 8, "one wave per chunk");
+  {
+    const int cidx = seg * SLEN + w, chunk = dir ? (63 - cidx) : cidx;
+    const int tok = chunk * 64 + (dir ? (63 - lane) : lane);
+    const float xv = SMALL[(rowbase + tok) * 48 + dir * 8 + head] + dtb;
+    const float dt = (xv > 20.f) ? xv : lg2(1.f + ex2(xv * LOG2E)) * 0.6931471805599453f;
+    float a = dt * Acoef;
+#pragma unroll
+    for (int o = 1; o < 64; o <<= 1) { const float t = __shfl_up(a, o); if (lane >= o) a += t; }
+    ((float*)(smem + L_ACS8))[w * 64 + lane] = a; ((float*)(smem + L_DT8))[w * 64 + lane] = dt;
+  }
   for (int ci = 0; ci < SLEN; ++ci) {
     const int cidx = seg * SLEN + ci;
     const int chunk = dir ? (63 - cidx) : cidx;
-    const float* sAcs = (const float*)(smem + L_ACS) + (ci & 1) * 64;
-    const float* sDt = (const float*)(smem + L_DT) + (ci & 1) * 64;
+    const float* sAcs = (const float*)(smem + L_ACS8) + ci * 64;
+    const float* sDt = (const float*)(smem + L_DT8) + ci * 64;
     lds_barrier();
+    if (ci == SLEN - 1 && tid == 0) nxt = (int)atomicAdd(ctr, 1u);
+    if (do_out && ci > 0) { const int pc = dir ? (63 - (cidx - 1)) : (cidx - 1); scan_finish_split(smem, accA, OB + (rowbase + (size_t)pc * 64) * 512 + head * 64, dir, w, lane); }
     const float aend = sAcs[63];
     dlog += aend;
     {
@@ -1134,17 +1396,87 @@
     if (do_out) scan_write_state<K, V>(smem, S, w, lane);
     if (ci + 1 < SLEN) gloadB(cidx + 1);
     lds_barrier();
-    scan_core<K, V, true>(smem, S, OB + (rowbase + (size_t)chunk * 64) * 512 + head * 64, dir, w, lane, do_out, sAcs);
-    if (ci + 1 < SLEN) { stage1((ci + 1) & 1); if (ci + 2 < SLEN) gloadA(cidx + 2); }
+    if (do_out) scan_core_split(smem, S, accA, w, lane, sAcs, sDt, dsk);
+    else scan_core<K, V, true>(smem, S, OB + (rowbase + (size_t)chunk * 64) * 512 + head * 64, dir, w, lane, do_out, sAcs);
   }
   if (!do_out) {
     state_store<K, V>(sbuf, S, w, lane);
     if (tg == 0) *(float2*)((float*)(p.ws + OFF_DB) + ((size_t)it * NSEG + seg) * 128 + n0) = make_float2(ex2(dlog), ex2(dlog));
   }
+  if (do_out) {
+    lds_barrier();
+    const int lc = seg * SLEN + SLEN - 1, pc = dir ? (63 - lc) : lc;
+    scan_finish_split(smem, accA, OB + (rowbase + (size_t)pc * 64) * 512 + head * 64, dir, w, lane);
+  }
+  if (tid == 0) ((volatile int*)(smem + LDS_BYTES - 16))[1] = nxt;
   lds_barrier();
 }
 
-DEV void ssd_pass1_item(const ParamsG& p, int l, int it, int seg, unsigned char* smem) {
+DEV void gla_pass1_item(const ParamsG& p, int l, int it, int seg, unsigned* ctr, unsigned char* smem) {
+  const int j16 = it - 16, bl = j16 >> 3, head = (j16 >> 1) & 3, dir = j16 & 1;
+  constexpr int K = 64, V = 128, TS = SLEN * 64, KHP = TS + 8;
+  const int tid = launder(threadIdx.x), lane = tid & 63, w = tid >> 6;
+  const int cp = tid & 31, tg = tid >> 5, ch0 = 2 * cp;
+  const int vp2 = tid & 63, vg = tid >> 6;
+  const bf16_t* Hh = (const bf16_t*)(p.ws + OFF_H);
+  const bf16_t* Gb = (const bf16_t*)(p.ws + OFF_G);
+  const size_t rowbase = (size_t)bl * SEQ;
+  bf16_t* sKhT = (bf16_t*)smem;
+  float* sTot = (float*)(smem + 66560);
+  auto tokpos = [&](int n) __attribute__((always_inline)) { const int g = seg * TS + n; return dir ? (SEQ - 1 - g) : g; };
+  unsigned pg[32], kk[32];
+#pragma unroll
+  for (int i = 0; i < 32; ++i) {
+    const size_t row = rowbase + tokpos(tg * 32 + i);
+    pg[i] = ((const unsigned*)(Gb + row * 512 + dir * 256 + head * 64))[cp];
+    kk[i] = ((const unsigned*)(Hh + row * NPAD + G_K + head * 64))[cp];
+  }
+  float g0[32], g1[32];
+  float r0 = 0.f, r1 = 0.f;
+#pragma unroll
+  for (int i = 0; i < 32; ++i) { r0 += lo16(pg[i]); r1 += hi16(pg[i]); g0[i] = r0; g1[i] = r1; }
+  *(float2*)(sTot + tg * 64 + ch0) = make_float2(r0, r1);
+  unsigned vv[SLEN][8];
+#pragma unroll
+  for (int ci = 0; ci < SLEN; ++ci)
+#pragma unroll
+    for (int i = 0; i < 8; ++i) vv[ci][i] = ((const unsigned*)(Hh + (rowbase + tokpos(ci * 64 + 8 * vg + i)) * NPAD + G_V + head * 128))[vp2];
+  lds_barrier();
+  float off0 = 0.f, off1 = 0.f, tot0 = 0.f, tot1 = 0.f;
+  {
+    float2 tl[16];
+#pragma unroll
+    for (int j = 0; j < 16; ++j) tl[j] = *(const float2*)(sTot + j * 64 + ch0);
+#pragma unroll
+    for (int j = 0; j < 16; ++j) { if (j < tg) { off0 += tl[j].x; off1 += tl[j].y; } tot0 += tl[j].x; tot1 += tl[j].y; }
+  }
+  const float d0 = tot0 - off0, d1 = tot1 - off1;
+#pragma unroll
+  for (int j = 0; j < 4; ++j) {
+    float kh0[8], kh1[8];
+#pragma unroll
+    for (int e = 0; e < 8; ++e) { const int i = 8 * j + e; kh0[e] = lo16(kk[i]) * ex2(d0 - g0[i]); kh1[e] = hi16(kk[i]) * ex2(d1 - g1[i]); }
+    *(u32x4*)(sKhT + ch0 * KHP + tg * 32 + 8 * j) = CVT8(kh0);
+    *(u32x4*)(sKhT + (ch0 + 1) * KHP + tg * 32 + 8 * j) = CVT8(kh1);
+  }
+  int nxt = 0;
+  f32x16 S[1]; S[0] = zero16();
+#pragma unroll
+  for (int ci = 0; ci < SLEN; ++ci) {
+    bf16_t* sVT = (bf16_t*)(smem + 70656 + (ci & 1) * 18432);
+    *(u32x4*)(sVT + (2 * vp2) * 72 + 8 * vg) = PACK8_LO(vv[ci]);
+    *(u32x4*)(sVT + (2 * vp2 + 1) * 72 + 8 * vg) = PACK8_HI(vv[ci]);
+    if (ci == SLEN - 3 && tid == 0) nxt = (int)atomicAdd(ctr, 1u);
+    lds_barrier();
+    mma32<64>(S[0], sKhT + (w >> 2) * 32 * KHP + ci * 64, KHP, sVT + (w & 3) * 32 * 72, 72, lane);
+  }
+  state_store<K, V>((bf16_t*)(p.ws + OFF_SB1) + ((size_t)j16 * NSEG + seg) * 8192, S, w, lane);
+  if (tg == 0) *(float2*)((float*)(p.ws + OFF_DB) + ((size_t)it * NSEG + seg) * 128 + ch0) = make_float2(ex2(tot0), ex2(tot1));
+  if (tid == 0) ((volatile int*)(smem + LDS_BYTES - 16))[1] = nxt;
+  lds_barrier();
+}
+
+DEV void ssd_pass1_item(const ParamsG& p, int l, int it, int seg, unsigned* ctr, unsigned char* smem) {
   const int j32 = it - 32, bl = j32 >> 4, head = (j32 >> 1) & 7, dir = j32 & 1;
   constexpr int K = 128, V = 64;
   const int tid = launder(threadIdx.x), lane = tid & 63, w = tid >> 6;
@@ -1170,13 +1502,13 @@
       xx[ci][i] = ((const unsigned*)(U + (rowbase + tok) * 1024 + head * 64))[xp];
     }
   }
-  float dlog;
+  float dlog; int nxt = 0;
   {
     const float dtb = p.dt_bias[(l * 2 + dir) * 8 + head];
     const float Acoef = -__expf(p.a_log[(l * 2 + dir) * 8 + head]) * LOG2E;
     const int n = seg * (SLEN * 64) + tid, pos = dir ? (SEQ - 1 - n) : n;
     const float xv = SMALL[(rowbase + pos) * 48 + dir * 8 + head] + dtb;
-    const float dt = (xv > 20.f) ? xv : log1pf(__expf(xv));
+    const float dt = (xv > 20.f) ? xv : lg2(1.f + ex2(xv * LOG2E)) * 0.6931471805599453f;
     float a = dt * Acoef;
 #pragma unroll
     for (int o = 1; o < 64; o <<= 1) { const float t = __shfl_up(a, o); if (lane >= o) a += t; }
@@ -1200,11 +1532,13 @@
     for (int i = 0; i < 4; ++i) { const float wv = sW[ci * 64 + 4 * xg + i]; x0[i] = lo16(xx[ci][i]) * wv; x1[i] = hi16(xx[ci][i]) * wv; }
     *(uint2*)(sXT + (2 * xp) * 72 + 4 * xg) = make_uint2(pk2(x0[0], x0[1]), pk2(x0[2], x0[3]));
     *(uint2*)(sXT + (2 * xp + 1) * 72 + 4 * xg) = make_uint2(pk2(x1[0], x1[1]), pk2(x1[2], x1[3]));
+    if (ci == SLEN - 3 && tid == 0) nxt = (int)atomicAdd(ctr, 1u);
     lds_barrier();
     mma32<64>(S[0], sBT + (w >> 1) * 32 * 72, 72, sXT + (w & 1) * 32 * 72, 72, lane);
   }
   state_store<K, V>((bf16_t*)(p.ws + OFF_SB2) + ((size_t)j32 * NSEG + seg) * 8192, S, w, lane);
   if (tg == 0) *(float2*)((float*)(p.ws + OFF_DB) + ((size_t)it * NSEG + seg) * 128 + n0) = make_float2(ex2(dlog), ex2(dlog));
+  if (tid == 0) ((volatile int*)(smem + LDS_BYTES - 16))[1] = nxt;
   lds_barrier();
 }
 
@@ -1273,49 +1607,52 @@
     }
     lds_barrier();
     if (rep == 0) {
-#pragma unroll 1
-      for (int ub = 0; ub < 10; ub += 5) {
-        uint2 xq[5];
-#pragma unroll
-        for (int u = 0; u < 5; ++u) {
-          const int pi = (ub + u) * 32 + (tid >> 4), row = r0 + pi / 10, hd = pi % 10;
-          xq[u] = *(const uint2*)(Hh + (size_t)row * NPAD + ((hd < 8) ? (A_Q + hd * 64) : (A_K + (hd - 8) * 64)) + 4 * i16);
+      uint2 xq[2];
+#pragma unroll
+      for (int u = 0; u < 2; ++u) {
+        const int pi = u * 32 + (tid >> 4), row = r0 + (pi >> 1), hd = pi & 1;
+        xq[u] = *(const uint2*)(Hh + (size_t)row * NPAD + A_K + hd * 64 + 4 * i16);
+      }
+#pragma unroll
+      for (int u = 0; u < 2; ++u) {
+        const int pi = u * 32 + (tid >> 4), row = r0 + (pi >> 1), hd = pi & 1;
+        const float x[4] = {lo16(xq[u].x), hi16(xq[u].x), lo16(xq[u].y), hi16(xq[u].y)};
+        float ss = x[0] * x[0] + x[1] * x[1] + x[2] * x[2] + x[3] * x[3];
+        ss += __shfl_xor(ss, 1); ss += __shfl_xor(ss, 2); ss += __shfl_xor(ss, 4); ss += __shfl_xor(ss, 8);
+        const float rstd = rsqrtf(ss * (1.f / 64.f) + 1e-6f);
+        const int t = row & (SEQ - 1);
+        const int pos = (i16 < 8) ? (t >> 6) : (t & 63);
+        float o[4];
+#pragma unroll
+        for (int e = 0; e < 4; ++e) {
+          const float v = x[e] * rstd * gkv[e];
+          const float pv = __shfl_xor(v, 4);
+          const float2 cs = stab[pos * 16 + 4 * (i16 & 3) + e];
+          o[e] = (i16 & 4) ? (v * cs.x + pv * cs.y) : (v * cs.x - pv * cs.y);
         }
-#pragma unroll
-        for (int u = 0; u < 5; ++u) {
-          const int pi = (ub + u) * 32 + (tid >> 4), row = r0 + pi / 10, hd = pi % 10;
-          const bool isq = hd < 8;
-          const float x[4] = {lo16(xq[u].x), hi16(xq[u].x), lo16(xq[u].y), hi16(xq[u].y)};
-          float ss = x[0] * x[0] + x[1] * x[1] + x[2] * x[2] + x[3] * x[3];
-          ss += __shfl_xor(ss, 1); ss += __shfl_xor(ss, 2); ss += __shfl_xor(ss, 4); ss += __shfl_xor(ss, 8);
-          const float rstd = rsqrtf(ss * (1.f / 64.f) + 1e-6f);
-          const int t = row & (SEQ - 1);
-          const int pos = (i16 < 8) ? (t >> 6) : (t & 63);
-          const float osc = isq ? QSCALE : 1.f;
-          float o[4];
-#pragma unroll
-          for (int e = 0; e < 4; ++e) {
-            const float v = x[e] * rstd * (isq ? gqv[e] : gkv[e]);
-            const float pv = __shfl_xor(v, 4);
-            const float2 cs = stab[pos * 16 + 4 * (i16 & 3) + e];
-            o[e] = ((i16 & 4) ? (v * cs.x + pv * cs.y) : (v * cs.x - pv * cs.y)) * osc;
-          }
-          *(uint2*)(Hh + (size_t)row * NPAD + (isq ? (A_Q + hd * 64) : (A_K + (hd - 8) * 64)) + 4 * i16) = make_uint2(pk2(o[0], o[1]), pk2(o[2], o[3]));
+        *(uint2*)(Hh + (size_t)row * NPAD + A_K + hd * 64 + 4 * i16) = make_uint2(pk2(o[0], o[1]), pk2(o[2], o[3]));
+      }
+    }
+    {
+      const int gw = tid >> 6, gcl = lane & 31, gh = lane >> 5;
+#pragma unroll
+      for (int t2 = 0; t2 < 2; ++t2) {
+        const int tile = 2 * gw + t2, gdir = tile >> 3, ch = (tile * 32 + gcl) & 255;
+        union { bf16x8 v; unsigned u[4]; } aw, bw;
+        const float* wp = (const float*)(p.gk_w2 + ((size_t)(l * 2 + gdir) * 16 + 8 * gh) * 256 + ch);
+#pragma unroll
+        for (int j = 0; j < 4; ++j) bw.u[j] = pk2(wp[(2 * j) * 256], wp[(2 * j + 1) * 256]);
+        const f32x4 la = *(const f32x4*)(slow + gcl * 32 + gdir * 16 + 8 * gh), lb = *(const f32x4*)(slow + gcl * 32 + gdir * 16 + 8 * gh + 4);
+        aw.u[0] = pk2(la[0], la[1]); aw.u[1] = pk2(la[2], la[3]); aw.u[2] = pk2(lb[0], lb[1]); aw.u[3] = pk2(lb[2], lb[3]);
+        f32x16 acc = __builtin_amdgcn_mfma_f32_32x32x16_bf16(aw.v, bw.v, zero16(), 0, 0, 0);
+        const float gbias = p.gk_b[(l * 2 + gdir) * 256 + ch];
+#pragma unroll
+        for (int reg = 0; reg < 16; ++reg) {
+          const float gkk = acc[reg] + gbias;
+          acc[reg] = (fminf(gkk, 0.f) * LOG2E - lg2(1.f + ex2(-fabsf(gkk) * LOG2E))) * (1.f / 16.f);
         }
-      }
-    }
-    float w2c[16];
-#pragma unroll
-    for (int r = 0; r < 16; ++r) w2c[r] = p.gk_w2[((size_t)(l * 2 + gd) * 16 + r) * 256 + gc];
-    const float gbias = p.gk_b[(l * 2 + gd) * 256 + gc];
-#pragma unroll 4
-    for (int rr = 0; rr < 32; ++rr) {
-      const float4* lp4 = (const float4*)(slow + rr * 32 + gd * 16);
-      float gkk = gbias;
-#pragma unroll
-      for (int r4 = 0; r4 < 4; ++r4) { const float4 lw = lp4[r4]; gkk += lw.x * w2c[4 * r4] + lw.y * w2c[4 * r4 + 1] + lw.z * w2c[4 * r4 + 2] + lw.w * w2c[4 * r4 + 3]; }
-      const float l2 = (fminf(gkk, 0.f) * LOG2E - lg2(1.f + ex2(-fabsf(gkk) * LOG2E))) * (1.f / 16.f);
-      Gb[(size_t)(r0 + rr) * 512 + tid] = f2bf(l2);
+        store_tile(acc, Gb + (size_t)r0 * 512, 0, tile, 0, lane);
+      }
     }
     {
       const int c = tid >> 2, tq = (tid & 3) * 8;
@@ -1329,38 +1666,49 @@
   lds_barrier();
 }
 
-DEV void phase_mix(const ParamsG& p, int l, int hf, int slot, int mode, int att_lo, int att_hi, int vid_lo, int vid_hi, unsigned char* smem) {
+DEV void filler_item(const ParamsG& p, int fblk, int f, unsigned* ctr, unsigned char* smem) {
+  const int tid = launder(threadIdx.x);
+  int nxt = 0;
+  if (tid == 0) nxt = (int)atomicAdd(ctr, 1u);
+  if (fblk == 0) xconv_item(p, f); else ln_block64(p, (fblk - 1) >> 1, (fblk - 1) & 1, f * 64);
+  if (tid == 0) ((volatile int*)(smem + LDS_BYTES - 16))[1] = nxt;
+  lds_barrier();
+}
+DEV void phase_mix(const ParamsG& p, int l, int hf, int slot, int mode, int att_lo, int att_hi, int vid_lo, int vid_hi, int fblk, unsigned char* smem) {
   unsigned* ctr = (unsigned*)(p.ws + OFF_CTRL) + CTR_WORD0 + slot * 16;
   volatile int* sItem = (volatile int*)(smem + LDS_BYTES - 16);
-  const int n_scan = 64 * NSEG;
-  int hi = n_scan + (att_hi - att_lo); if (vid_hi < hi) hi = vid_hi;
-  bool first = true;
+  const int nsg = (mode == 1) ? NSEG - 1 : NSEG;
+  const int n_scan = 64 * nsg;
+  const int n_main = n_scan + (att_hi - att_lo);
+  int hi = n_main + ((fblk > 0) ? TH / 64 : (fblk == 0) ? TH / 32 : 0); if (vid_hi < hi) hi = vid_hi;
+  bool first = true, have = false;
   for (;;) {
-    lds_barrier();
-    if (threadIdx.x == 0) *sItem = vid_lo + (first ? (int)blockIdx.x : (int)(gridDim.x + atomicAdd(ctr, 1u)));
-    first = false;
-    lds_barrier();
-    const int vid = *sItem;
+    int vid;
+    if (have) vid = vid_lo + (int)gridDim.x + sItem[1];
+    else {
+      lds_barrier();
+      if (threadIdx.x == 0) sItem[0] = vid_lo + (first ? sItem[2]   : (int)(gridDim.x + atomicAdd(ctr, 1u)));
+      lds_barrier();
+      vid = sItem[0];
+    }
+    first = false; have = false;
     if (vid >= hi) break;
     if (vid < n_scan) {
       int seg = vid >> 6, it = vid & 63;
       {
-        if (vid < 16 * NSEG) { it = vid & 15; seg = vid >> 4; }
-        else if (mode == 1) {
-          if (vid < 32 * NSEG) { const int v2 = vid - 16 * NSEG; it = 16 + (v2 & 15); seg = v2 >> 4; }
-          else { const int v2 = vid - 32 * NSEG; it = 32 + (v2 & 31); seg = v2 >> 5; }
-        }
-        else if (vid < 48 * NSEG) { const int v2 = vid - 16 * NSEG; it = 32 + (v2 & 31); seg = v2 >> 5; }
-        else { const int v2 = vid - 48 * NSEG; it = 16 + (v2 & 15); seg = v2 >> 4; }
-      }
-      if (mode == 1 && seg == NSEG - 1) continue;
+        if (vid < 16 * nsg) { it = vid & 15; seg = vid >> 4; }
+        else if (vid < 48 * nsg) { const int v2 = vid - 16 * nsg; it = 32 + (v2 & 31); seg = v2 >> 5; }
+        else { const int v2 = vid - 48 * nsg; it = 16 + (v2 & 15); seg = v2 >> 4; }
+        if (mode == 3) { if (it >= 32) { if (seg >= NSEG / 2) seg = NSEG + NSEG / 2 - 1 - seg; } else if (it >= 16) seg = NSEG - 1 - seg; }
+      }
 #if PROBE_REP > 0
       if (slot >= 40 && PROBE_TYPE >= 0 && ((it < 16) ? 0 : (it < 32) ? 1 : 2) != PROBE_TYPE) continue;
 #endif
-      if (it < 16) { if (PH_MASK & 0x100) hgrn_item(p, l, it, seg, mode, smem); }
-      else if (it < 32) { if (PH_MASK & 0x200) gla_item(p, l, it, seg, mode, smem); }
-      else { if (PH_MASK & 0x400) { if (mode == 1) ssd_pass1_item(p, l, it, seg, smem); else ssd_item(p, l, it, seg, mode, smem); } }
-    } else { if (PH_MASK & 0x800) attn_item(p, l, att_lo + (vid - n_scan), smem); }
+      if (it < 16) { if (PH_MASK & 0x100) { if (mode == 3) hgrn_item<true>(p, l, it, seg, ctr, smem); else hgrn_item<false>(p, l, it, seg, ctr, smem); have = true; } }
+      else if (it < 32) { if (PH_MASK & 0x200) { if (mode == 1) gla_pass1_item(p, l, it, seg, ctr, smem); else gla_item(p, l, it, seg, mode, ctr, smem); have = true; } }
+      else { if (PH_MASK & 0x400) { if (mode == 1) ssd_pass1_item(p, l, it, seg, ctr, smem); else ssd_item(p, l, it, seg, mode, ctr, smem); have = true; } }
+    } else if (vid < n_main) { if (PH_MASK & 0x800) { attn_item(p, l, att_lo + (vid - n_scan), ctr, smem); have = true; } }
+    else { filler_item(p, fblk, vid - n_main, ctr, smem); have = true; }
   }
 }
 
@@ -1391,11 +1739,10 @@
   const float* cw = (const float*)(p.conv_w + (size_t)l * 5 * 1024); const float* cb = (const float*)(p.conv_b + (size_t)l * 1024);
   for (int r0 = (blockIdx.x * 8 + w) * 4; r0 < TH; r0 += gridDim.x * 32) {
     {
-      u32x4 at[4], a[4], b[4], z[4];
+      u32x4 a[4], b[4], z[4];
 #pragma unroll
       for (int i = 0; i < 4; ++i) {
         const bf16_t* hrow = Hh + (size_t)(r0 + i) * NPAD;
-        at[i] = __builtin_nontemporal_load((const u32x4*)(hrow + A_Q + c0));
         a[i] = __builtin_nontemporal_load((const u32x4*)(OB + ((size_t)0 * TH + r0 + i) * 512 + c0)); b[i] = __builtin_nontemporal_load((const u32x4*)(OB + ((size_t)1 * TH + r0 + i) * 512 + c0));
         z[i] = __builtin_nontemporal_load((const u32x4*)(hrow + H_Z + c0));
       }
@@ -1404,7 +1751,6 @@
       for (int j = 0; j < 8; ++j) gn[j] = p.hgrn_norm[l * 512 + c0 + j];
 #pragma unroll
       for (int i = 0; i < 4; ++i) {
-        *(u32x4*)(MX + (size_t)(r0 + i) * DI + c0) = at[i];
         float o[8]; float ss = 0.f;
 #pragma unroll
         for (int j = 0; j < 8; ++j) { o[j] = bfe(a[i], j) + bfe(b[i], j); ss += o[j] * o[j]; }
@@ -1442,38 +1788,22 @@
       }
     }
     {
-      u32x4 a[4], b[4], z[4], xr[8];
-      const int t0 = r0 & (SEQ - 1);
+      u32x4 a[4], b[4], z[4];
 #pragma unroll
       for (int i = 0; i < 4; ++i) {
         a[i] = __builtin_nontemporal_load((const u32x4*)(OB + ((size_t)2 * TH + r0 + i) * 512 + c0)); b[i] = __builtin_nontemporal_load((const u32x4*)(OB + ((size_t)3 * TH + r0 + i) * 512 + c0));
         z[i] = __builtin_nontemporal_load((const u32x4*)(Hh + (size_t)(r0 + i) * NPAD + S_Z + c0));
       }
-#pragma unroll
-      for (int m = 0; m < 8; ++m) {
-        const int sq = t0 + m - 2;
-        xr[m] = (u32x4){0u, 0u, 0u, 0u};
-        if (sq >= 0 && sq < SEQ) xr[m] = __builtin_nontemporal_load((const u32x4*)(Hh + (size_t)(r0 + m - 2) * NPAD + S_X + c0));
-      }
-      float gn[8], cbv[8];
-#pragma unroll
-      for (int j = 0; j < 8; ++j) { gn[j] = p.ssd_norm[l * 512 + c0 + j]; cbv[j] = cb[c0 + j]; }
-      const float dsk = p.ssd_d[l * 8 + (c0 >> 6)];
+      float gn[8];
+#pragma unroll
+      for (int j = 0; j < 8; ++j) gn[j] = p.ssd_norm[l * 512 + c0 + j];
 #pragma unroll
       for (int i = 0; i < 4; ++i) {
-        float u[8];
-#pragma unroll
-        for (int j = 0; j < 8; ++j) u[j] = cbv[j];
-#pragma unroll
-        for (int jj = 0; jj < 5; ++jj)
-#pragma unroll
-          for (int j = 0; j < 8; ++j) u[j] += cw[jj * 1024 + c0 + j] * bfe(xr[i + jj], j);
         float y[8]; float ss = 0.f;
 #pragma unroll
         for (int j = 0; j < 8; ++j) {
           const float zz = bfe(z[i], j);
-          const float xs = u[j] * frcp(1.f + ex2(fminf(-u[j] * LOG2E, 80.f)));
-          y[j] = (bfe(a[i], j) + bfe(b[i], j) + dsk * xs) * (zz * frcp(1.f + ex2(fminf(-zz * LOG2E, 80.f))));
+          y[j] = (bfe(a[i], j) + bfe(b[i], j)) * (zz * frcp(1.f + ex2(fminf(-zz * LOG2E, 80.f))));
           ss += y[j] * y[j];
         }
 #pragma unroll
@@ -1525,6 +1855,7 @@
   if (threadIdx.x == 0) {
     unsigned* bar = b.bar;
     __builtin_amdgcn_s_waitcnt(0);
+    __builtin_amdgcn_fence(__ATOMIC_ACQUIRE, "agent");
     unsigned nloc = b.st[0], nx = b.st[1];
     if (nloc == 0u) { xcd_barrier_complete(bar, b.x, nloc, nx); b.st[0] = nloc; b.st[1] = nx; }
     const unsigned old = xb_add(&bar[XB_XSUB(b.x)], 1u);
@@ -1536,12 +1867,10 @@
       const unsigned tg = og / nx;
       if (og + 1u == (tg + 1u) * nx) xb_add(&bar[XB_TOPGEN], 1u);
       else XB_SPIN(xb_ld(&bar[XB_TOPGEN]) == tg, bar);
-      __builtin_amdgcn_fence(__ATOMIC_ACQUIRE, "agent");
       xb_add(&bar[XB_XGEN(b.x)], 1u);
       asm volatile("s_waitcnt vmcnt(0)" ::: "memory");
     } else {
       XB_SPIN(xb_ld(&bar[XB_XGEN(b.x)]) == gen, bar);
-      __builtin_amdgcn_fence(__ATOMIC_ACQUIRE, "agent");
       asm volatile("s_waitcnt vmcnt(0)" ::: "memory");
     }
   }
@@ -1557,20 +1886,19 @@
     if (blk > 0 && (PH_MASK & 16)) phase_outproj(p, (blk - 1) >> 1, (blk - 1) & 1, smem);
     if (PH_MASK & 2) phase_inproj(p, l, hf, blk > 0 ? 16 : 0, smem);
   } else if (st == 1) {
-    if (blk > 0 && rep == 0 && (PH_MASK & 32)) phase_ln(p, (blk - 1) >> 1, (blk - 1) & 1);
     if (PH_MASK & 4) phase_prep(p, l, hf, rep, smem);
     if ((PH_MASK & 1) && rep == 0 && blk == 1) convert_weights(p, 1, 1, smem);
     if ((PH_MASK & 1) && rep == 0 && blk == 2) convert_weights(p, 1, 2, smem);
   }
-  else if (st == 2) { if (PH_MASK & 0xF00) phase_mix(p, l, hf, ph + 40 * rep, 1, 0, ATT_SPLIT, rep ? PROBE_LO : 0, rep ? PROBE_HI : 100000, smem); }
-  else if (st == 3) { if (PH_MASK & 0xF00) phase_mix(p, l, hf, ph + 40 * rep, 3, ATT_SPLIT, 256, rep ? PROBE_LO : 0, rep ? PROBE_HI : 100000, smem); }
+  else if (st == 2) { if (PH_MASK & 0xF00) phase_mix(p, l, hf, ph + 40 * rep, 1, 0, ATT_SPLIT, rep ? PROBE_LO : 0, rep ? PROBE_HI : 100000, rep ? -1 : blk, smem); }
+  else if (st == 3) { if (PH_MASK & 0xF00) phase_mix(p, l, hf, ph + 40 * rep, 3, ATT_SPLIT, 256, rep ? PROBE_LO : 0, rep ? PROBE_HI : 100000, -1, smem); }
   else { if (PH_MASK & 8) phase_fin(p, l, hf); }
 }
 __global__ void __launch_bounds__(NT) mega(Params p) {
   extern __shared__ __attribute__((aligned(16))) unsigned char smem[];
 #if ONE_LAUNCH
   volatile LAS unsigned* xst = (volatile LAS unsigned*)(smem + LDS_BYTES - 32);
-  if (threadIdx.x == 0) { xst[0] = 0u; xst[1] = 0u; }
+  if (threadIdx.x == 0) { xst[0] = 0u; xst[1] = 0u; ((volatile int*)(smem + LDS_BYTES - 16))[2] = (int)blockIdx.x; }
   __syncthreads();
   XcdBarrier xb = xcd_barrier_post((unsigned*)(p.ws + OFF_CTRL), xst);
 #endif
```

After: 1.537 ms. 12.5% less time.
